# Kernel tuning notes

Measured on AMD Instinct MI355X. Metric: run time of the kernel, lower is better.

## Reference

```python
"""Two-layer hybrid backbone block for a diffusion / flow-matching generator over latent tokens.

Inputs:
  x     (BATCH, SEQ, D_MODEL)      noisy latent tokens (flattened GRID_W-wide grid)
  c     (BATCH, D_MODEL)           per-sample conditioning vector
  ctx   (BATCH, CTX_LEN, D_MODEL)  context tokens (un-noised prefix of the same trunk)
  c_ctx (D_MODEL,)                 learned constant conditioning for context tokens
  + per-layer parameters (stacked over layers of the same type).
Output: latent stream (BATCH, SEQ, D_MODEL).

Layer pattern (post-norm, DeepNorm): even layers = [bidirectional mLSTM || windowed GQA with sink] as
parallel head groups, odd layers = bidirectional GLA; every layer followed by a PEER expert-retrieval FFN.
"""
import jax, jax.numpy as jnp
from jax import lax
import numpy as np

D_MODEL = 1024
BATCH = 8
SEQ = 4096
DEPTH = 2

GRID_W = 64
CTX_LEN = 256
H_M = 4
DH_M = 128
M_W = H_M * DH_M
H_A = 8
H_KV = 2
DH_A = 64
A_Q = H_A * DH_A
A_KV = H_KV * DH_A
GQA_GROUP = H_A // H_KV
WINDOW = 128
WIN_BLOCK = 128
ROPE_THETA = 10000.0
AB_WIDTHS = (M_W, M_W, M_W, M_W, 4 * H_M, A_Q, A_KV, A_KV)
MIX_W = M_W + A_Q
H_C = 4
DK_C = 128
DV_C = 256
C_K = H_C * DK_C
C_V = H_C * DV_C
GATE_RANK = 16
GATE_TAU = 16.0
C_WIDTHS = (C_K, C_K, C_V, C_V, 2 * GATE_RANK)
CHUNK = 64
N_KEYS = 128
N_EXPERTS = N_KEYS * N_KEYS
PEER_HEADS = 8
PEER_TOPK = 16
PEER_KEY_DIM = 256
PEER_HALF = PEER_KEY_DIM // 2
PEER_CHUNK = 128
N_EVEN = (DEPTH + 1) // 2
N_ODD = DEPTH // 2
DEEPNORM_ALPHA = (2 * DEPTH) ** 0.25
DEEPNORM_BETA = (8 * DEPTH) ** -0.25
LN_EPS = 1e-5


def _layernorm(x, w, b):
    xf = x.astype(jnp.float32)
    mu = xf.mean(-1, keepdims=True)
    var = jnp.mean(jnp.square(xf - mu), -1, keepdims=True)
    return ((xf - mu) * lax.rsqrt(var + LN_EPS)).astype(x.dtype) * w + b


def _split(a, widths):
    idx = np.cumsum(widths)[:-1].tolist()
    return jnp.split(a, idx, axis=-1)


def _heads(a, h):
    b, s = a.shape[:2]
    return a.reshape(b, s, h, -1).transpose(0, 2, 1, 3)


def _head_norm(h, w):
    hf = h.astype(jnp.float32)
    hf = hf * lax.rsqrt(jnp.mean(hf * hf, -1, keepdims=True) + LN_EPS)
    b, nh, s, d = h.shape
    return hf.transpose(0, 2, 1, 3).reshape(b, s, nh * d) * w


def _to_chunks(a):
    b, h, s = a.shape[:3]
    a = a.reshape((b, h, s // CHUNK, CHUNK) + a.shape[3:])
    return jnp.moveaxis(a, 2, 0)


def _from_chunks(a):
    a = jnp.moveaxis(a, 0, 2)
    return a.reshape(a.shape[:2] + (-1,) + a.shape[4:])


def _mlstm_scan(q, k, v, log_i, log_f, state):
    """Stabilised chunkwise mLSTM. q,k,v: (B,H,S,d) f32; log_i, log_f: (B,H,S) f32.
    state = (C (B,H,dk,dv), n (B,H,dk), m (B,H)) with true C = exp(m) * C."""
    causal = jnp.tril(jnp.ones((CHUNK, CHUNK), bool))

    def step(carry, inp):
        c_st, n_st, m_st = carry
        qc, kc, vc, li, lf = inp
        cum = jnp.cumsum(lf, axis=-1)
        dmat = cum[..., :, None] - cum[..., None, :] + li[..., None, :]
        dmat = jnp.where(causal, dmat, -jnp.inf)
        m_inter = cum + m_st[..., None]
        m_t = jnp.maximum(m_inter, dmat.max(-1))
        w = jnp.exp(dmat - m_t[..., None]) * jnp.einsum('bhtd,bhsd->bhts', qc, kc)
        a_inter = jnp.exp(m_inter - m_t)
        num = a_inter[..., None] * jnp.einsum('bhtd,bhde->bhte', qc, c_st) + jnp.einsum('bhts,bhse->bhte', w, vc)
        den = a_inter * jnp.einsum('bhtd,bhd->bht', qc, n_st) + w.sum(-1)
        h = num / jnp.maximum(jnp.abs(den), jnp.exp(-m_t))[..., None]
        total = cum[..., -1]
        decay_s = total[..., None] - cum + li
        m_new = jnp.maximum(total + m_st, decay_s.max(-1))
        ws = jnp.exp(decay_s - m_new[..., None])
        a_st = jnp.exp(total + m_st - m_new)
        c_st = a_st[..., None, None] * c_st + jnp.einsum('bhs,bhsd,bhse->bhde', ws, kc, vc)
        n_st = a_st[..., None] * n_st + jnp.einsum('bhs,bhsd->bhd', ws, kc)
        return (c_st, n_st, m_new), h

    state, hs = lax.scan(step, state, tuple(_to_chunks(a) for a in (q, k, v, log_i, log_f)))
    return _from_chunks(hs), state


def _gla_scan(q, k, v, log_a, state):
    """Chunkwise gated linear attention. q,k,log_a: (B,H,S,dk); v: (B,H,S,dv); state (B,H,dk,dv)."""
    causal = jnp.tril(jnp.ones((CHUNK, CHUNK), bool))

    def step(st, inp):
        qc, kc, vc, la = inp
        cum = jnp.cumsum(la, axis=2)
        rel = cum[:, :, :, None, :] - cum[:, :, None, :, :]
        rel = jnp.where(causal[:, :, None], rel, -jnp.inf)
        scores = jnp.einsum('bhtk,bhsk,bhtsk->bhts', qc, kc, jnp.exp(rel))
        out = jnp.einsum('bhtk,bhkv->bhtv', qc * jnp.exp(cum), st) + jnp.einsum('bhts,bhsv->bhtv', scores, vc)
        total = cum[:, :, -1:, :]
        st = jnp.exp(total[:, :, 0, :, None]) * st + jnp.einsum('bhsk,bhsv->bhkv', kc * jnp.exp(total - cum), vc)
        return st, out

    state, outs = lax.scan(step, state, tuple(_to_chunks(a) for a in (q, k, v, log_a)))
    return _from_chunks(outs), state


def _directional(scan_fn, ctx_seq, lat_seq, init, reverse):
    """One direction: context scan from init, then latent scan from the final context state."""
    if reverse:
        ctx_seq = tuple(jnp.flip(a, 2) for a in ctx_seq)
        lat_seq = tuple(jnp.flip(a, 2) for a in lat_seq)
    h_ctx, state = scan_fn(*ctx_seq, init)
    h_lat, _ = scan_fn(*lat_seq, state)
    if reverse:
        h_ctx, h_lat = jnp.flip(h_ctx, 2), jnp.flip(h_lat, 2)
    return h_ctx, h_lat


def _axial_rope(s):
    rows = s // GRID_W
    row = jnp.repeat(jnp.arange(rows), GRID_W).astype(jnp.float32)
    col = jnp.tile(jnp.arange(GRID_W), rows).astype(jnp.float32)
    n_freq = DH_A // 4
    inv = ROPE_THETA ** (-jnp.arange(n_freq, dtype=jnp.float32) / n_freq)
    ang = jnp.concatenate([row[:, None] * inv, col[:, None] * inv], -1)
    return jnp.cos(ang), jnp.sin(ang)


def _rope(x, cos, sin):
    xf = x.astype(jnp.float32)
    x1, x2 = xf[..., 0::2], xf[..., 1::2]
    c = cos[None, :, None, :]
    sn = sin[None, :, None, :]
    return jnp.stack([x1 * c - x2 * sn, x1 * sn + x2 * c], -1).reshape(x.shape).astype(x.dtype)


def _window_attention(q, k, v, k_ctx, v_ctx, sink):
    """Latent queries: one softmax over [sink, all context keys, latent keys with |i-j| <= WINDOW].
    q (B,S,H_A,DH_A); k,v (B,S,H_KV,DH_A); k_ctx,v_ctx (B,Lc,H_KV,DH_A)."""
    b, s = q.shape[:2]
    nb = s // WIN_BLOCK
    lc = k_ctx.shape[1]
    qb = jnp.moveaxis(q.reshape(b, nb, WIN_BLOCK, H_KV, GQA_GROUP, DH_A), 1, 0)

    def bands(a):
        ap = jnp.pad(a, ((0, 0), (WIN_BLOCK, WIN_BLOCK), (0, 0), (0, 0))).reshape(b, nb + 2, WIN_BLOCK, H_KV, DH_A)
        return jnp.moveaxis(jnp.concatenate([ap[:, :-2], ap[:, 1:-1], ap[:, 2:]], 2), 1, 0)

    kw, vw = bands(k), bands(v)
    qi = jnp.arange(WIN_BLOCK)[:, None]
    kj = jnp.arange(3 * WIN_BLOCK)[None, :]
    key_pos = jnp.arange(nb)[:, None, None] * WIN_BLOCK + kj - WIN_BLOCK
    valid = (jnp.abs(kj - WIN_BLOCK - qi) <= WINDOW) & (key_pos >= 0) & (key_pos < s)
    scale = DH_A ** -0.5
    sink_l = sink.reshape(H_KV, GQA_GROUP).astype(jnp.float32)

    def block(args):
        qn, kn, vn, mask = args
        s_ctx = jnp.einsum('bqhgd,bchd->bhgqc', qn, k_ctx).astype(jnp.float32) * scale
        s_win = jnp.einsum('bqhgd,bkhd->bhgqk', qn, kn).astype(jnp.float32) * scale
        s_win = jnp.where(mask, s_win, -jnp.inf)
        sink_col = jnp.broadcast_to(sink_l[None, :, :, None, None], s_ctx.shape[:-1] + (1,))
        p = jax.nn.softmax(jnp.concatenate([sink_col, s_ctx, s_win], -1), -1).astype(qn.dtype)
        return (jnp.einsum('bhgqc,bchd->bqhgd', p[..., 1:1 + lc], v_ctx)
                + jnp.einsum('bhgqk,bkhd->bqhgd', p[..., 1 + lc:], vn))

    out = lax.map(block, (qb, kw, vw, valid))
    return jnp.moveaxis(out, 0, 1).reshape(b, s, H_A, DH_A)


def _context_attention(q, k, v, sink):
    """Context queries attend to all context keys plus the sink (no positions)."""
    b, lc = q.shape[:2]
    qg = q.reshape(b, lc, H_KV, GQA_GROUP, DH_A)
    sc = jnp.einsum('bqhgd,bkhd->bhgqk', qg, k).astype(jnp.float32) * DH_A ** -0.5
    sink_col = jnp.broadcast_to(sink.reshape(H_KV, GQA_GROUP).astype(jnp.float32)[None, :, :, None, None],
                                sc.shape[:-1] + (1,))
    p = jax.nn.softmax(jnp.concatenate([sink_col, sc], -1), -1)[..., 1:].astype(q.dtype)
    return jnp.einsum('bhgqk,bkhd->bqhgd', p, v).reshape(b, lc, H_A, DH_A)


def _ab_streams(h, w_in, gate_b):
    q_m, k_m, v_m, o_m, g_m, q_a, k_a, v_a = _split(h @ w_in, AB_WIDTHS)
    b, s = h.shape[:2]
    g = g_m.reshape(b, s, 2, 2, H_M).astype(jnp.float32) + gate_b.astype(jnp.float32)
    mlstm = (_heads(q_m, H_M).astype(jnp.float32),
             _heads(k_m, H_M).astype(jnp.float32) * DH_M ** -0.5,
             _heads(v_m, H_M).astype(jnp.float32))
    gates = [(g[:, :, d, 0].transpose(0, 2, 1), jax.nn.log_sigmoid(g[:, :, d, 1]).transpose(0, 2, 1))
             for d in range(2)]
    attn = (q_a.reshape(b, s, H_A, DH_A), k_a.reshape(b, s, H_KV, DH_A), v_a.reshape(b, s, H_KV, DH_A))
    return mlstm, gates, o_m, attn


def _merge_ab(m, o, a, norm_w, w_out):
    hm = _head_norm(m, norm_w).astype(o.dtype) * jax.nn.sigmoid(o)
    cat = jnp.concatenate([hm, a.reshape(a.shape[0], a.shape[1], A_Q)], -1)
    return cat @ w_out


def _mixer_ab(hl, hc, w_in, gate_b, norm_w, sink, w_out, ctx_out):
    ml, gl, ol, (ql, kl, vl) = _ab_streams(hl, w_in, gate_b)
    mc, gc, oc, (qc, kc, vc) = _ab_streams(hc, w_in, gate_b)
    b = hl.shape[0]
    init = (jnp.zeros((b, H_M, DH_M, DH_M), jnp.float32), jnp.zeros((b, H_M, DH_M), jnp.float32),
            jnp.zeros((b, H_M), jnp.float32))
    outs = [_directional(_mlstm_scan, mc + gc[d], ml + gl[d], init, d == 1) for d in range(2)]
    cos, sin = _axial_rope(hl.shape[1])
    a_lat = _window_attention(_rope(ql, cos, sin), _rope(kl, cos, sin), vl, kc, vc, sink)
    y_lat = _merge_ab(outs[0][1] + outs[1][1], ol, a_lat, norm_w, w_out)
    if not ctx_out:
        return y_lat, None
    y_ctx = _merge_ab(outs[0][0] + outs[1][0], oc, _context_attention(qc, kc, vc, sink), norm_w, w_out)
    return y_lat, y_ctx


def _c_streams(h, w_in, gate_up, gate_b):
    q, k, v, g, low = _split(h @ w_in, C_WIDTHS)
    b, s = h.shape[:2]
    qkv = (_heads(q, H_C).astype(jnp.float32) * DK_C ** -0.5,
           _heads(k, H_C).astype(jnp.float32),
           _heads(v, H_C).astype(jnp.float32))
    low = low.reshape(b, s, 2, GATE_RANK)
    log_a = [_heads(jax.nn.log_sigmoid((low[:, :, d] @ gate_up[d] + gate_b[d]).astype(jnp.float32)) / GATE_TAU, H_C)
             for d in range(2)]
    return qkv, log_a, g


def _merge_c(h, g, norm_w, w_out):
    return (_head_norm(h, norm_w).astype(g.dtype) * jax.nn.silu(g)) @ w_out


def _mixer_c(hl, hc, w_in, gate_up, gate_b, norm_w, w_out, ctx_out):
    sl, al, gl = _c_streams(hl, w_in, gate_up, gate_b)
    sc, ac, gc = _c_streams(hc, w_in, gate_up, gate_b)
    init = jnp.zeros((hl.shape[0], H_C, DK_C, DV_C), jnp.float32)
    outs = [_directional(_gla_scan, sc + (ac[d],), sl + (al[d],), init, d == 1) for d in range(2)]
    y_lat = _merge_c(outs[0][1] + outs[1][1], gl, norm_w, w_out)
    if not ctx_out:
        return y_lat, None
    return y_lat, _merge_c(outs[0][0] + outs[1][0], gc, norm_w, w_out)


def _peer(h, wq, keys, u, v):
    """PEER: 8 product-key retrieval heads over N_KEYS^2 single-neuron experts. h (B,S,D)."""
    shape = h.shape
    tokens = h.reshape(-1, PEER_CHUNK, shape[-1])

    def block(hb):
        tc = hb.shape[0]
        q = (hb @ wq).reshape(tc, PEER_HEADS, 2, PEER_HALF)
        s = jnp.einsum('thpk,hpnk->thpn', q, keys)
        s_top, i_top = lax.top_k(s, PEER_TOPK)
        cand = s_top[:, :, 0, :, None] + s_top[:, :, 1, None, :]
        cid = i_top[:, :, 0, :, None] * N_KEYS + i_top[:, :, 1, None, :]
        best, pos = lax.top_k(cand.reshape(tc, PEER_HEADS, -1), PEER_TOPK)
        eid = jnp.take_along_axis(cid.reshape(tc, PEER_HEADS, -1), pos, -1)
        g = jax.nn.softmax(best.astype(jnp.float32), -1).astype(hb.dtype)
        act = jax.nn.gelu(jnp.einsum('td,thed->the', hb, u[eid]), approximate=False)
        return jnp.einsum('the,thed->td', g * act, v[eid])

    return lax.map(block, tokens).reshape(shape)


def setup_inputs(seed: int = 0) -> dict:
    key = jax.random.key(seed)
    ks = jax.random.split(key, 26)
    f32 = jnp.float32

    def nrm(k, shape, s):
        return jax.random.normal(k, shape, f32) * s

    d = D_MODEL
    f_bias = 3.0 + 3.0 * jnp.arange(H_M, dtype=f32) / (H_M - 1)
    gate_offset = jnp.stack([jnp.zeros((H_M,), f32), f_bias])[None, None]
    return {
        "x": nrm(ks[0], (BATCH, SEQ, d), 1.0),
        "c": nrm(ks[1], (BATCH, d), 1.0),
        "ctx": nrm(ks[2], (BATCH, CTX_LEN, d), 1.0),
        "c_ctx": nrm(ks[3], (d,), 1.0),
        "w_mod": nrm(ks[4], (DEPTH, d, 6 * d), 0.5 * d ** -0.5),
        "b_mod": nrm(ks[5], (DEPTH, 6 * d), 0.02),
        "ln_w": 1.0 + nrm(ks[6], (DEPTH, 2, d), 0.02),
        "ln_b": nrm(ks[7], (DEPTH, 2, d), 0.02),
        "ab_w_in": nrm(ks[8], (N_EVEN, d, sum(AB_WIDTHS)), d ** -0.5),
        "ab_gate_b": nrm(ks[9], (N_EVEN, 2, 2, H_M), 0.1) + gate_offset,
        "ab_norm_w": 1.0 + nrm(ks[10], (N_EVEN, M_W), 0.02),
        "ab_sink": nrm(ks[11], (N_EVEN, H_A), 0.5),
        "ab_w_out": nrm(ks[12], (N_EVEN, MIX_W, d), DEEPNORM_BETA * MIX_W ** -0.5),
        "gla_w_in": nrm(ks[13], (N_ODD, d, sum(C_WIDTHS)), d ** -0.5),
        "gla_gate_up": nrm(ks[14], (N_ODD, 2, GATE_RANK, C_K), GATE_RANK ** -0.5),
        "gla_gate_b": 1.0 + nrm(ks[15], (N_ODD, 2, C_K), 0.5),
        "gla_norm_w": 1.0 + nrm(ks[16], (N_ODD, C_V), 0.02),
        "gla_w_out": nrm(ks[17], (N_ODD, C_V, d), DEEPNORM_BETA * C_V ** -0.5),
        "peer_wq": nrm(ks[18], (DEPTH, d, PEER_HEADS * PEER_KEY_DIM), d ** -0.5),
        "peer_keys": nrm(ks[19], (DEPTH, PEER_HEADS, 2, N_KEYS, PEER_HALF), PEER_HALF ** -0.5),
        "peer_u": nrm(ks[20], (DEPTH, N_EXPERTS, d), d ** -0.5),
        "peer_v": nrm(ks[21], (DEPTH, N_EXPERTS, d), DEEPNORM_BETA * (PEER_HEADS * PEER_TOPK) ** -0.5),
    }


def reference(x, c, ctx, c_ctx, w_mod, b_mod, ln_w, ln_b, ab_w_in, ab_gate_b, ab_norm_w, ab_sink, ab_w_out,
              gla_w_in, gla_gate_up, gla_gate_b, gla_norm_w, gla_w_out, peer_wq, peer_keys, peer_u, peer_v):
    for layer in range(DEPTH):
        last = layer == DEPTH - 1
        j = layer // 2
        mod_l = jax.nn.silu(c) @ w_mod[layer] + b_mod[layer]
        mod_c = jax.nn.silu(c_ctx) @ w_mod[layer] + b_mod[layer]
        sh1, sc1, g1, sh2, sc2, g2 = jnp.split(mod_l[:, None, :], 6, axis=-1)
        csh1, csc1, cg1, csh2, csc2, cg2 = jnp.split(mod_c, 6)
        hl = x * (1.0 + sc1) + sh1
        hc = ctx * (1.0 + csc1) + csh1
        if layer % 2 == 0:
            y_lat, y_ctx = _mixer_ab(hl, hc, ab_w_in[j], ab_gate_b[j], ab_norm_w[j], ab_sink[j], ab_w_out[j], not last)
        else:
            y_lat, y_ctx = _mixer_c(hl, hc, gla_w_in[j], gla_gate_up[j], gla_gate_b[j], gla_norm_w[j], gla_w_out[j],
                                    not last)
        x = _layernorm(DEEPNORM_ALPHA * x + g1 * y_lat, ln_w[layer, 0], ln_b[layer, 0])
        f_lat = _peer(x * (1.0 + sc2) + sh2, peer_wq[layer], peer_keys[layer], peer_u[layer], peer_v[layer])
        x = _layernorm(DEEPNORM_ALPHA * x + g2 * f_lat, ln_w[layer, 1], ln_b[layer, 1])
        if not last:
            ctx = _layernorm(DEEPNORM_ALPHA * ctx + cg1 * y_ctx, ln_w[layer, 0], ln_b[layer, 0])
            f_ctx = _peer(ctx * (1.0 + csc2) + csh2, peer_wq[layer], peer_keys[layer], peer_u[layer], peer_v[layer])
            ctx = _layernorm(DEEPNORM_ALPHA * ctx + cg2 * f_ctx, ln_w[layer, 1], ln_b[layer, 1])
    return x
```

## Files before the change

kernel.hip:

```cpp
#include <hip/hip_runtime.h>
#include <cstdio>
#include <cstdint>

#define GAS __attribute__((address_space(1)))
#define LAS __attribute__((address_space(3)))
typedef unsigned short bf16;
typedef unsigned v4u __attribute__((ext_vector_type(4)));
typedef unsigned v2u __attribute__((ext_vector_type(2)));
typedef float f32x4 __attribute__((ext_vector_type(4)));
typedef float f32x2 __attribute__((ext_vector_type(2)));
typedef short bf16x8 __attribute__((ext_vector_type(8)));
typedef short s16x4 __attribute__((ext_vector_type(4)));
typedef GAS unsigned gu32;
#define RLX_AGENT __ATOMIC_RELAXED, __HIP_MEMORY_SCOPE_AGENT

constexpr int NB = 8, SEQ = 4096, LC = 256, D = 1024;
constexpr int PB = LC + SEQ;
constexpr int TT = NB * PB;
constexpr int NCH = PB / 64;
constexpr int N_AB = 2816;
constexpr int N_C = 3072;
constexpr float LN_EPS = 1e-5f;
constexpr float DN_ALPHA = 1.41421356237f;
constexpr int NEXP = 16384;
__device__ __forceinline__ int map_row(int i, bool lat_only) { return lat_only ? (i >> 12) * 4352 + 256 + (i & 4095) : i; }

constexpr size_t MiB = 1u << 20;
constexpr size_t WS_CTL = 0, CTL_ZERO_BYTES = 64 * 1024;
constexpr size_t WS_MOD = 1 * MiB;
constexpr size_t WS_ROPE = 2 * MiB;
constexpr size_t WS_WG = 2 * MiB + 64 * 1024;
constexpr size_t WS_WLOW = 2 * MiB + 128 * 1024;
constexpr size_t WS_SCL = 3 * MiB;
constexpr size_t WS_BQ = 4 * MiB, WS_CQ = WS_BQ + 1200 * 1024, WS_EM = WS_CQ + 1200 * 1024, WS_AI = WS_EM + 1200 * 1024;
constexpr size_t WS_AST = WS_AI + 1200 * 1024, WS_CL = WS_AST + 32 * 1024;
constexpr size_t WS_ET = 10 * MiB;
constexpr size_t WS_GL = 13 * MiB;
constexpr size_t WS_WAB = 20 * MiB, WS_WABO = 26 * MiB, WS_WC = 28 * MiB, WS_WCO = 34 * MiB, WS_WQ0 = 36 * MiB, WS_WQ1 = 40 * MiB, WS_KEYS = 44 * MiB;
constexpr size_t WS_NST = 45 * MiB;
constexpr size_t WS_XC = 48 * MiB;
constexpr size_t WS_U = 56 * MiB, WS_V = 88 * MiB;
constexpr size_t WS_HB = 120 * MiB;
constexpr size_t WS_P = 188 * MiB;
constexpr size_t WS_ST = 392 * MiB;
constexpr size_t WS_END = 460 * MiB;

constexpr int LDS_BYTES = 163840;
constexpr int MISC_OFF = LDS_BYTES - 64;

__device__ __forceinline__ unsigned f2bf(float f) { unsigned u = __builtin_bit_cast(unsigned, f); return (u + 0x7fffu + ((u >> 16) & 1u)) >> 16; }
__device__ __forceinline__ unsigned pk2(float lo, float hi) { return f2bf(lo) | (f2bf(hi) << 16); }
__device__ __forceinline__ float bflo(unsigned w) { return __builtin_bit_cast(float, w << 16); }
__device__ __forceinline__ float bfhi(unsigned w) { return __builtin_bit_cast(float, w & 0xffff0000u); }
__device__ __forceinline__ float bf2f(bf16 b) { return __builtin_bit_cast(float, (unsigned)b << 16); }
template <int CTRL> __device__ __forceinline__ float dppmov_f(float x) { return __builtin_bit_cast(float, __builtin_amdgcn_mov_dpp(__builtin_bit_cast(int, x), CTRL, 0xf, 0xf, true)); }
__device__ __forceinline__ float wave_sum(float v) {
    v += dppmov_f<0xB1>(v); v += dppmov_f<0x4E>(v); v += dppmov_f<0x141>(v); v += dppmov_f<0x128>(v);
    v += __shfl_xor(v, 16); v += __shfl_xor(v, 32);
    return v;
}
__device__ __forceinline__ float sigmoidf_(float x) { return 1.f / (1.f + __expf(-x)); }
__device__ __forceinline__ float logsigmoidf_(float x) { return fminf(x, 0.f) - log1pf(__expf(-fabsf(x))); }
__device__ __forceinline__ float siluf_(float x) { return x / (1.f + __expf(-x)); }

namespace pg8 {
#define PG8_LAS __attribute__((address_space(3)))
typedef unsigned short bf16_t;
typedef short bf16x8 __attribute__((ext_vector_type(8)));
typedef float f32x4 __attribute__((ext_vector_type(4)));
typedef unsigned u32x4 __attribute__((ext_vector_type(4)));
constexpr int BM = 256, BK = 64, HALF = 128, HTB = HALF * BK * 2  , STAGE_BYTES = 8 * HTB, NXCD = 8, WGM = 8;

__host__ __device__ __forceinline__ int lds_byte(int r, int c) { const int st = (r >> 4) * 2 + (c >> 5), rr = r & 15, cc = c & 31, ob = rr * 64 + cc * 2; return st * 1024 + (ob ^ (((ob >> 9) & 1) << 5)); }
__host__ __device__ __forceinline__ void stage_rc(int b, int& R, int& C) { const int st = b / 1024, sb = b % 1024, swz = sb ^ (((sb >> 9) & 1) << 5); R = (st >> 1) * 16 + swz / 64; C = (st & 1) * 32 + (swz % 64) / 2; }
__host__ __device__ __forceinline__ int perm32(int rho) { const int n = rho >> 4, i = rho & 15; return 8 * (i >> 2) + 4 * n + (i & 3); }

struct Unit { int pm, pn; };
struct Gemm { const bf16_t* A; const bf16_t* Bt; int M, N, K, lda, ldb; };

struct StaticOrder {
    int nM, nN, nwg, G, c;
    __host__ __device__ void init(int M, int N, int G_, int c_) { nM = M / BM; nN = N / BM; nwg = nM * nN; G = G_; c = c_; }
    __host__ __device__ bool next(int i, Unit& u) const {
        const long L = (long)i * G + c; if (L >= nwg) return false;
        int wgid = (int)L; { const int q = nwg / NXCD, r = nwg % NXCD, xcd = wgid % NXCD, off = wgid / NXCD; wgid = (xcd < r ? xcd * (q + 1) : r * (q + 1) + (xcd - r) * q) + off; }
        const int nig = WGM * nN, gid = wgid / nig, fm = gid * WGM, gsz = (nM - fm) < WGM ? (nM - fm) : WGM;
        u.pm = fm + ((wgid % nig) % gsz); u.pn = (wgid % nig) / gsz; return true;
    }
    __device__ __forceinline__ void a_ready(const Unit&) const {}
    __device__ __forceinline__ void done(const Unit&) const {}
};

struct LatOrder : StaticOrder {
    __host__ __device__ bool next(int i, Unit& u) const { if (!StaticOrder::next(i, u)) return false; u.pm = (u.pm >> 4) * 17 + 1 + (u.pm & 15); return true; }
};
__device__ __forceinline__ unsigned cvt_pk_bf16(float lo, float hi) { unsigned r; asm volatile("v_cvt_pk_bf16_f32 %0, %1, %2" : "=v"(r) : "v"(lo), "v"(hi)); return r; }
struct EpiBf16 {
    static constexpr bool PERM = true, AFTER_DRAIN = false;
    bf16_t* O; int ldc;
    __device__ __forceinline__ void operator()(const f32x4 (&acc)[2][2][4][2], const Unit& u, int wr, int wc, int fr, int fq) const {
        const int row0 = u.pm * BM + wr * 64 + fr; const int col0 = u.pn * BM + wc * 32 + 8 * fq;
#pragma unroll
        for (int ai = 0; ai < 2; ++ai)
#pragma unroll
            for (int m = 0; m < 4; ++m) { bf16_t* rowp = O + (size_t)(row0 + ai * HALF + m * 16) * ldc + col0;
#pragma unroll
                for (int bj = 0; bj < 2; ++bj) { const f32x4 v0 = acc[ai][bj][m][0], v1 = acc[ai][bj][m][1];
                    u32x4 w; w.x = cvt_pk_bf16(v0[0], v0[1]); w.y = cvt_pk_bf16(v0[2], v0[3]); w.z = cvt_pk_bf16(v1[0], v1[1]); w.w = cvt_pk_bf16(v1[2], v1[3]);
                    *(u32x4*)(rowp + bj * HALF) = w; } }
    }
};
struct EpiResid {
    static constexpr bool PERM = false, AFTER_DRAIN = false;
    const float* src_lat; const float* src_ctx; float* dst_lat; float* dst_ctx; const float* gate; float gscale; int dry;
    __device__ __forceinline__ void operator()(const f32x4 (&acc)[2][2][4][2], const Unit& u, int wr, int wc, int fr, int fq) const {
        const int b = u.pm / 17, tb = u.pm - b * 17;
        const float* sbase; float* dbase; const float* gr;
        if (tb == 0) { sbase = src_ctx + (size_t)b * 256 * 1024; dbase = dst_ctx + (size_t)b * 256 * 1024; gr = gate + 8 * 6144; }
        else { sbase = src_lat + ((size_t)b * 4096 + (size_t)(tb - 1) * 256) * 1024; dbase = dst_lat + ((size_t)b * 4096 + (size_t)(tb - 1) * 256) * 1024; gr = gate + b * 6144; }
        const int row0 = wr * 64 + fr, col0 = u.pn * BM + wc * 32 + 4 * fq;
        f32x4 gv[2][2];
#pragma unroll
        for (int bj = 0; bj < 2; ++bj)
#pragma unroll
            for (int n = 0; n < 2; ++n) gv[bj][n] = *(const f32x4*)(gr + col0 + bj * HALF + n * 16) * gscale;
#pragma unroll
        for (int ai = 0; ai < 2; ++ai)
#pragma unroll
            for (int mp = 0; mp < 2; ++mp) {
                f32x4 sv[2][2][2];
#pragma unroll
                for (int mm = 0; mm < 2; ++mm) { const size_t off = (size_t)(row0 + ai * HALF + (2 * mp + mm) * 16) * 1024 + col0;
#pragma unroll
                    for (int bj = 0; bj < 2; ++bj)
#pragma unroll
                        for (int n = 0; n < 2; ++n) sv[mm][bj][n] = __builtin_nontemporal_load((const f32x4*)(sbase + off + bj * HALF + n * 16)); }
                asm volatile("" ::: "memory");
#pragma unroll
                for (int mm = 0; mm < 2; ++mm) { const int m = 2 * mp + mm; const size_t off = (size_t)(row0 + ai * HALF + m * 16) * 1024 + col0;
#pragma unroll
                    for (int bj = 0; bj < 2; ++bj)
#pragma unroll
                        for (int n = 0; n < 2; ++n) { const f32x4 ov = sv[mm][bj][n] * 1.41421356237f + gv[bj][n] * acc[ai][bj][m][n]; if (!dry) *(f32x4*)(dbase + off + bj * HALF + n * 16) = ov; } }
                asm volatile("" ::: "memory");
            }
    }
};

template <class Epi, class Sched>
__device__ __forceinline__ void gemm_phase(PG8_LAS unsigned char* lds, const Gemm g, const Sched& S, const Epi& E, const int tid_in) {
    const int tid = tid_in, wid = __builtin_amdgcn_readfirstlane(tid >> 6), lane = tid & 63, wr = wid >> 2, wc = wid & 3, fr = lane & 15, fq = lane >> 4;
    const int K = g.K, nt = K / BK;
    unsigned voffA[2], voffB[2];
#pragma unroll
    for (int i = 0; i < 2; ++i) { int R, C; stage_rc(tid * 16 + i * 8192, R, C); const int Rb = Epi::PERM ? ((R & ~31) + perm32(R & 31)) : R;
        voffA[i] = (unsigned)(R * g.lda + C) * 2u; voffB[i] = (unsigned)(Rb * g.ldb + C) * 2u; }
    const size_t kstep = (size_t)(BK * 2);
    const size_t hstepA = (size_t)HALF * g.lda * 2, hstepB = (size_t)HALF * g.ldb * 2;
    const size_t tstepA = 2 * hstepA, tstepB = 2 * hstepB;
    const unsigned ldsw = (unsigned)wid * 1024u;
    const int aoff = lds_byte(wr * 64 + fr, fq * 8), boff = lds_byte(wc * 32 + fr, fq * 8);
#define PG8_SA(b, h) (((b) * 2 + (h)) * HTB)
#define PG8_SB(b, h) ((4 + (b) * 2 + (h)) * HTB)
#define PG8_STAGE(bufoff, gbase, voff) do { _Pragma("unroll") for (int _i = 0; _i < 2; ++_i) \
        __builtin_amdgcn_global_load_lds((const unsigned*)((const char*)(gbase) + (voff)[_i]), (PG8_LAS unsigned*)(lds + (bufoff) + ldsw + _i * 8192), 16, 0, 0); } while (0)
#define PG8_LDA(dst, b, h) do { _Pragma("unroll") for (int m = 0; m < 4; ++m) _Pragma("unroll") for (int k = 0; k < 2; ++k) dst[m][k] = *(const PG8_LAS bf16x8*)(lds + PG8_SA(b, h) + aoff + m * 2048 + k * 1024); } while (0)
#define PG8_LDB(dst, b, h) do { _Pragma("unroll") for (int n = 0; n < 2; ++n) _Pragma("unroll") for (int k = 0; k < 2; ++k) dst[n][k] = *(const PG8_LAS bf16x8*)(lds + PG8_SB(b, h) + boff + n * 2048 + k * 1024); } while (0)
#define PG8_MMA(ai, bj, At, Bt) do { __builtin_amdgcn_s_setprio(1); _Pragma("unroll") for (int m = 0; m < 4; ++m) _Pragma("unroll") for (int n = 0; n < 2; ++n) _Pragma("unroll") for (int k = 0; k < 2; ++k) \
        acc[ai][bj][m][n] = __builtin_amdgcn_mfma_f32_16x16x32_bf16(Bt[n][k], At[m][k], acc[ai][bj][m][n], 0, 0, 0); __builtin_amdgcn_s_setprio(0); } while (0)
#define PG8_WAIT_V(n) asm volatile("s_waitcnt vmcnt(" #n ")" ::: "memory")
#define PG8_WAIT_L(n) asm volatile("s_waitcnt lgkmcnt(" #n ")" ::: "memory")
#define PG8_BAR __builtin_amdgcn_s_barrier()
#define PG8_SCHED __builtin_amdgcn_sched_barrier(0)
    Unit cur, nxt; int ui = 0;
    if (!S.next(0, cur)) return;
    f32x4 acc[2][2][4][2];
#pragma unroll
    for (int a = 0; a < 2; ++a)
#pragma unroll
        for (int b = 0; b < 2; ++b)
#pragma unroll
            for (int m = 0; m < 4; ++m)
#pragma unroll
                for (int n = 0; n < 2; ++n) acc[a][b][m][n] = (f32x4){0.f, 0.f, 0.f, 0.f};
    bf16x8 At[4][2], B0[2][2], B1[2][2];
    const char* cA = (const char*)g.A + (size_t)cur.pm * tstepA; const char* cB = (const char*)g.Bt + (size_t)cur.pn * tstepB;
    S.a_ready(cur);
    PG8_STAGE(PG8_SB(0, 0), cB, voffB); PG8_STAGE(PG8_SA(0, 0), cA, voffA); PG8_STAGE(PG8_SB(0, 1), cB + hstepB, voffB); PG8_STAGE(PG8_SA(0, 1), cA + hstepA, voffA);
    if (wr == 1) PG8_BAR;
    PG8_WAIT_V(4); PG8_BAR;
    PG8_STAGE(PG8_SB(1, 0), cB + kstep, voffB); PG8_STAGE(PG8_SA(1, 0), cA + kstep, voffA); PG8_STAGE(PG8_SB(1, 1), cB + hstepB + kstep, voffB);
    PG8_WAIT_V(6); PG8_BAR;
    for (;;) {
        const bool has_next = S.next(ui + 1, nxt);
        const char* nA = has_next ? (const char*)g.A + (size_t)nxt.pm * tstepA : cA; const char* nB = has_next ? (const char*)g.Bt + (size_t)nxt.pn * tstepB : cB;
        for (int t = 0; t < nt; t += 2) {
            const bool last = (t == nt - 2);
            const char* a1 = cA + (size_t)(t + 1) * kstep;
            const char* a2 = last ? nA : cA + (size_t)(t + 2) * kstep; const char* b2 = last ? nB : cB + (size_t)(t + 2) * kstep;
            const char* a3 = a2 + kstep; const char* b3 = b2 + kstep;
            if (last && has_next) S.a_ready(nxt);
            PG8_LDB(B0, 0, 0); PG8_SCHED; PG8_LDA(At, 0, 0); PG8_STAGE(PG8_SA(1, 1), a1 + hstepA, voffA);
            PG8_WAIT_L(8); PG8_BAR; PG8_WAIT_L(0); PG8_MMA(0, 0, At, B0); PG8_BAR; PG8_SCHED;
            PG8_LDB(B1, 0, 1); PG8_STAGE(PG8_SB(0, 0), b2, voffB);
            PG8_BAR; PG8_WAIT_L(0); PG8_MMA(0, 1, At, B1); PG8_BAR;
            PG8_LDA(At, 0, 1); PG8_STAGE(PG8_SA(0, 0), a2, voffA);
            PG8_BAR; PG8_WAIT_L(0); PG8_MMA(1, 0, At, B0); PG8_BAR; PG8_SCHED;
            PG8_STAGE(PG8_SB(0, 1), b2 + hstepB, voffB);
            PG8_WAIT_V(6); PG8_BAR; PG8_MMA(1, 1, At, B1); PG8_BAR;
            PG8_LDB(B0, 1, 0); PG8_SCHED; PG8_LDA(At, 1, 0); PG8_STAGE(PG8_SA(0, 1), a2 + hstepA, voffA);
            PG8_WAIT_L(8); PG8_BAR; PG8_WAIT_L(0); PG8_MMA(0, 0, At, B0); PG8_BAR; PG8_SCHED;
            PG8_LDB(B1, 1, 1); PG8_STAGE(PG8_SB(1, 0), b3, voffB);
            PG8_BAR; PG8_WAIT_L(0); PG8_MMA(0, 1, At, B1); PG8_BAR;
            PG8_LDA(At, 1, 1); PG8_STAGE(PG8_SA(1, 0), a3, voffA);
            PG8_BAR; PG8_WAIT_L(0); PG8_MMA(1, 0, At, B0); PG8_BAR; PG8_SCHED;
            PG8_STAGE(PG8_SB(1, 1), b3 + hstepB, voffB);
            PG8_WAIT_V(6); PG8_BAR; PG8_MMA(1, 1, At, B1); PG8_BAR;
        }
        if constexpr (!Epi::AFTER_DRAIN) { E(acc, cur, wr, wc, fr, fq); S.done(cur); }
        if (!has_next) break;
#pragma unroll
        for (int a = 0; a < 2; ++a)
#pragma unroll
            for (int b = 0; b < 2; ++b)
#pragma unroll
                for (int m = 0; m < 4; ++m)
#pragma unroll
                    for (int n = 0; n < 2; ++n) acc[a][b][m][n] = (f32x4){0.f, 0.f, 0.f, 0.f};
        cur = nxt; cA = nA; cB = nB; ++ui;
    }
    PG8_WAIT_V(0);
    if (wr == 0) PG8_BAR;
    PG8_BAR;
    if constexpr (Epi::AFTER_DRAIN) { E.fused(acc, cur, wr, wc, fr, fq, lds, wid, lane); S.done(cur); }
#undef PG8_SA
#undef PG8_SB
#undef PG8_STAGE
#undef PG8_LDA
#undef PG8_LDB
#undef PG8_MMA
#undef PG8_WAIT_V
#undef PG8_WAIT_L
#undef PG8_BAR
#undef PG8_SCHED
}
}

#define XB_TMO      128
#define XB_XCNT(j)  (256  + 64 * (j))
#define XB_XSUB(j)  (1280 + 64 * (j))
#define XB_XGEN(j)  (2304 + 64 * (j))
#define XB_TOP      3328
#define XB_TOPGEN   3392
#define XCD_BAR_WORDS 3456
#define XB_SPIN_CAP (1u << 18)

__device__ __forceinline__ unsigned xb_ld(unsigned* p)              { return __hip_atomic_load(p, __ATOMIC_RELAXED, __HIP_MEMORY_SCOPE_AGENT); }
__device__ __forceinline__ unsigned xb_add(unsigned* p, unsigned v) { return __hip_atomic_fetch_add(p, v, __ATOMIC_RELAXED, __HIP_MEMORY_SCOPE_AGENT); }
__device__ __forceinline__ unsigned xb_xcc_id() { return (unsigned)__builtin_amdgcn_s_getreg((3 << 11) | 20) & 0xFu; }
#define XB_SPIN(cond, bar) do { unsigned _sp = 0; while (cond) { __builtin_amdgcn_s_sleep(1); \
    if ((++_sp & 255u) == 0u) { if (xb_ld(&(bar)[XB_TMO])) break; if (_sp > XB_SPIN_CAP) { atomicAdd(&(bar)[XB_TMO], 1u); break; } } } } while (0)

struct XcdBarrier {
    unsigned* bar; unsigned x;
    volatile LAS unsigned* st;
};

__device__ __forceinline__ XcdBarrier xcd_barrier_post(unsigned* bar, volatile LAS unsigned* st) {
    XcdBarrier b; b.bar = bar; b.x = xb_xcc_id(); b.st = st;
    if (threadIdx.x == 0) (void)xb_add(&bar[XB_XCNT(b.x)], 1u);
    return b;
}
__device__ __forceinline__ void xcd_barrier_complete(unsigned* bar, unsigned x, unsigned& nloc, unsigned& nx) {
    const unsigned G = gridDim.x * gridDim.y * gridDim.z;
    unsigned sum, cnt, mine, sp = 0u;
    for (;;) {
        sum = 0u; cnt = 0u; mine = 0u;
#pragma unroll
        for (unsigned j = 0; j < 16; ++j) { const unsigned c = xb_ld(&bar[XB_XCNT(j)]); sum += c; cnt += (c > 0u) ? 1u : 0u; mine = (j == x) ? c : mine; }
        if (sum == G) break;
        __builtin_amdgcn_s_sleep(1);
        if ((++sp & 255u) == 0u) { if (xb_ld(&bar[XB_TMO])) break; if (sp > XB_SPIN_CAP) { atomicAdd(&bar[XB_TMO], 1u); break; } }
    }
    nloc = mine > 0u ? mine : 1u; nx = cnt > 0u ? cnt : 1u;
}

__device__ __forceinline__ void xcd_barrier(const XcdBarrier& b) {
    asm volatile("s_waitcnt vmcnt(0)" ::: "memory");
    __syncthreads();
    if (threadIdx.x == 0) {
        unsigned* bar = b.bar;
        __builtin_amdgcn_s_waitcnt(0);
        unsigned nloc = b.st[0], nx = b.st[1];
        if (nloc == 0u) { xcd_barrier_complete(bar, b.x, nloc, nx); b.st[0] = nloc; b.st[1] = nx; }
        const unsigned old = xb_add(&bar[XB_XSUB(b.x)], 1u);
        const unsigned gen = old / nloc;
        if (old + 1u == (gen + 1u) * nloc) {
            __builtin_amdgcn_fence(__ATOMIC_RELEASE, "agent");
            asm volatile("s_waitcnt vmcnt(0)" ::: "memory");
            const unsigned og = xb_add(&bar[XB_TOP], 1u);
            const unsigned tg = og / nx;
            if (og + 1u == (tg + 1u) * nx) xb_add(&bar[XB_TOPGEN], 1u);
            else XB_SPIN(xb_ld(&bar[XB_TOPGEN]) == tg, bar);
            __builtin_amdgcn_fence(__ATOMIC_ACQUIRE, "agent");
            xb_add(&bar[XB_XGEN(b.x)], 1u);
            asm volatile("s_waitcnt vmcnt(0)" ::: "memory");
        } else {
            XB_SPIN(xb_ld(&bar[XB_XGEN(b.x)]) == gen, bar);
            __builtin_amdgcn_fence(__ATOMIC_ACQUIRE, "agent");
            asm volatile("s_waitcnt vmcnt(0)" ::: "memory");
        }
    }
    __syncthreads();
}


__device__ __forceinline__ f32x4 mma(bf16x8 a, bf16x8 b, f32x4 c) { return __builtin_amdgcn_mfma_f32_16x16x32_bf16(a, b, c, 0, 0, 0); }
__device__ __forceinline__ bf16x8 frag_row(const LAS bf16* t, int ld, int r0, int c0, int lane) {
    return *(const LAS bf16x8*)(t + (r0 + (lane & 15)) * ld + c0 + 8 * (lane >> 4));
}
__device__ __forceinline__ bf16x8 frag_tr(const LAS bf16* t, int ld, int r0, int c0, int lane) {
    const int g = lane >> 4, q = (lane & 15) >> 2, p = lane & 3;
    const LAS bf16* a = t + (r0 + 8 * g + q) * ld + c0 + 4 * p;
    const s16x4 lo = __builtin_amdgcn_ds_read_tr16_b64_v4i16((LAS s16x4*)a);
    const s16x4 hi = __builtin_amdgcn_ds_read_tr16_b64_v4i16((LAS s16x4*)(a + 4 * ld));
    return (bf16x8){lo[0], lo[1], lo[2], lo[3], hi[0], hi[1], hi[2], hi[3]};
}
#define LDS_FENCE() do { asm volatile("s_waitcnt lgkmcnt(0)" ::: "memory"); __builtin_amdgcn_wave_barrier(); } while (0)

struct Args {
    const float* in[22]; float* out; unsigned char* ws;
};
enum { I_X = 0, I_C, I_CTX, I_CCTX, I_WMOD, I_BMOD, I_LNW, I_LNB, I_ABWIN, I_ABGB, I_ABNW, I_ABSINK, I_ABWOUT, I_GWIN, I_GGUP, I_GGB, I_GNW, I_GWOUT, I_PWQ, I_PKEYS, I_PU, I_PV };

__device__ __forceinline__ const float* srow_c(const float* lat, const float* ctx, int r) { const int b = r / PB, p = r - b * PB; return p < LC ? ctx + (size_t)(b * LC + p) * D : lat + (size_t)(b * SEQ + p - LC) * D; }
__device__ __forceinline__ float* srow(float* lat, float* ctx, int r) { const int b = r / PB, p = r - b * PB; return p < LC ? ctx + (size_t)(b * LC + p) * D : lat + (size_t)(b * SEQ + p - LC) * D; }

__device__ __forceinline__ void p0_transpose_item(const float* W, int K, int ldw, int c0, int ncols, bf16* WT, int row_off, LAS float* scr, int item, int lane,
                                                  int s0lo, int s0hi, float s0, int s1lo, int s1hi, float s1) {
    const int nblk = ncols / 32, kb = item / nblk, nb = item % nblk, k0 = 64 * kb, n0 = 32 * nb;
#pragma unroll 8
    for (int i = 0; i < 32; ++i) { const int kk = 2 * i + (lane >> 5); scr[kk * 33 + (lane & 31)] = W[(size_t)(k0 + kk) * ldw + c0 + n0 + (lane & 31)]; }
    asm volatile("s_waitcnt lgkmcnt(0)" ::: "memory");
    const int c = lane & 7;
#pragma unroll
    for (int j = 0; j < 4; ++j) { const int n = (lane >> 3) + 8 * j; const LAS float* s = scr + (8 * c) * 33 + n;
        const int dr = row_off + n0 + n; float sc = 1.f; if (dr >= s0lo && dr < s0hi) sc = s0; if (dr >= s1lo && dr < s1hi) sc = s1;
        v4u o; o.x = pk2(s[0 * 33] * sc, s[1 * 33] * sc); o.y = pk2(s[2 * 33] * sc, s[3 * 33] * sc); o.z = pk2(s[4 * 33] * sc, s[5 * 33] * sc); o.w = pk2(s[6 * 33] * sc, s[7 * 33] * sc);
        *(v4u*)(WT + (size_t)dr * K + k0 + 8 * c) = o; }
    asm volatile("s_waitcnt lgkmcnt(0)" ::: "memory");
}
__device__ __forceinline__ void cvt_f32_bf16(const float* src, bf16* dst, size_t n, int gtid, int gthreads) {
    const size_t nch = n / 8;
    for (size_t i = gtid; i < nch; i += gthreads) { const f32x4 a = *(const f32x4*)(src + i * 8), b = *(const f32x4*)(src + i * 8 + 4);
        v4u o; o.x = pk2(a[0], a[1]); o.y = pk2(a[2], a[3]); o.z = pk2(b[0], b[1]); o.w = pk2(b[2], b[3]); *(v4u*)(dst + i * 8) = o; }
}
__device__ __forceinline__ void cvt_rows_fp4(const float* src, unsigned char* dst, float* inv, int nrows, int gw, int NGW, int lane) {
    const int hl = lane & 31, hh = lane >> 5;
    for (int r2 = gw; r2 < nrows / 2; r2 += NGW) {
        const int r = 2 * r2 + hh; const float* sp = src + (size_t)r * 1024 + 32 * hl;
        f32x4 x[8]; float m = 0.f;
#pragma unroll
        for (int q = 0; q < 8; ++q) { x[q] = *(const f32x4*)(sp + 4 * q); m = fmaxf(m, fmaxf(fmaxf(fabsf(x[q][0]), fabsf(x[q][1])), fmaxf(fabsf(x[q][2]), fabsf(x[q][3])))); }
        m = fmaxf(m, dppmov_f<0xB1>(m)); m = fmaxf(m, dppmov_f<0x4E>(m)); m = fmaxf(m, dppmov_f<0x141>(m)); m = fmaxf(m, dppmov_f<0x128>(m)); m = fmaxf(m, __shfl_xor(m, 16));
        const float sc = m > 0.f ? 6.0f / m : 1.f;
        unsigned w[4];
#pragma unroll
        for (int d = 0; d < 4; ++d) { unsigned t = 0u;
            t = __builtin_amdgcn_cvt_scalef32_pk_fp4_f32(t, x[2 * d][0] * sc, x[2 * d][1] * sc, 1.0f, 0); t = __builtin_amdgcn_cvt_scalef32_pk_fp4_f32(t, x[2 * d][2] * sc, x[2 * d][3] * sc, 1.0f, 1);
            t = __builtin_amdgcn_cvt_scalef32_pk_fp4_f32(t, x[2 * d + 1][0] * sc, x[2 * d + 1][1] * sc, 1.0f, 2); t = __builtin_amdgcn_cvt_scalef32_pk_fp4_f32(t, x[2 * d + 1][2] * sc, x[2 * d + 1][3] * sc, 1.0f, 3);
            w[d] = t; }
        *(v4u*)(dst + (size_t)r * 512 + 16 * hl) = (v4u){w[0], w[1], w[2], w[3]};
        if (hl == 0) inv[r] = m > 0.f ? m / 6.0f : 1.f;
    }
}
__device__ __forceinline__ void p0_prologue(const Args& A, LAS unsigned char* lds, int vcu, int G, int wave, int lane, int tid) {
    unsigned char* ws = A.ws;
    const int gw = vcu * 8 + wave, NGW = G * 8, gtid = vcu * 512 + tid, gthreads = G * 512;
    LAS float* sil = (LAS float*)lds;
    for (int i = tid; i < 9 * 1024; i += 512) { const float v = i < 8192 ? A.in[I_C][i] : A.in[I_CCTX][i - 8192]; sil[i] = siluf_(v); }
    __syncthreads();
    float* MOD = (float*)(ws + WS_MOD);
    LAS float* part = (LAS float*)(lds + 40960);
    for (int it = vcu; it < 2 * 96; it += G) {
        const int l = it / 96, n = (it % 96) * 64 + lane; const float* wm = A.in[I_WMOD] + (size_t)l * 1024 * 6144 + (size_t)(128 * wave) * 6144 + n;
        float acc[9];
#pragma unroll
        for (int r = 0; r < 9; ++r) acc[r] = 0.f;
#pragma unroll 8
        for (int k = 0; k < 128; ++k) { const float w = wm[(size_t)k * 6144];
#pragma unroll
            for (int r = 0; r < 9; ++r) acc[r] += sil[r * 1024 + 128 * wave + k] * w; }
        __syncthreads();
#pragma unroll
        for (int r = 0; r < 9; ++r) part[(wave * 9 + r) * 64 + lane] = acc[r];
        __syncthreads();
        for (int i = tid; i < 9 * 64; i += 512) { float sum = 0.f;
#pragma unroll
            for (int w8 = 0; w8 < 8; ++w8) sum += part[w8 * 576 + i];
            const int r = i >> 6, c = (it % 96) * 64 + (i & 63); MOD[(size_t)(l * 9 + r) * 6144 + c] = sum + A.in[I_BMOD][l * 6144 + c]; }
    }
    __syncthreads();
    LAS float* scr = (LAS float*)(lds + 40960 + wave * 8704);
    constexpr int I_AB1 = 16 * 64, I_AB2 = 16 * 24, I_ABO = 16 * 32, I_C1 = 16 * 96, I_CO = 16 * 32, I_Q = 16 * 64;
    constexpr int NITEMS = I_AB1 + I_AB2 + I_ABO + I_C1 + I_CO + 2 * I_Q;
    const float rs128 = 0.08838834764831845f;
    for (int it = gw; it < NITEMS; it += NGW) {
        int r = it;
        if (r < I_AB1) { p0_transpose_item(A.in[I_ABWIN], 1024, 2832, 0, 2048, (bf16*)(ws + WS_WAB), 0, scr, r, lane, 512, 1024, rs128, 0, 0, 1.f); continue; } r -= I_AB1;
        if (r < I_AB2) { p0_transpose_item(A.in[I_ABWIN], 1024, 2832, 2064, 768, (bf16*)(ws + WS_WAB), 2048, scr, r, lane, 2048, 2560, 0.125f, 0, 0, 1.f); continue; } r -= I_AB2;
        if (r < I_ABO) { p0_transpose_item(A.in[I_ABWOUT], 1024, 1024, 0, 1024, (bf16*)(ws + WS_WABO), 0, scr, r, lane, 0, 0, 1.f, 0, 0, 1.f); continue; } r -= I_ABO;
        if (r < I_C1) { p0_transpose_item(A.in[I_GWIN], 1024, 3104, 0, 3072, (bf16*)(ws + WS_WC), 0, scr, r, lane, 0, 512, rs128, 0, 0, 1.f); continue; } r -= I_C1;
        if (r < I_CO) { p0_transpose_item(A.in[I_GWOUT], 1024, 1024, 0, 1024, (bf16*)(ws + WS_WCO), 0, scr, r, lane, 0, 0, 1.f, 0, 0, 1.f); continue; } r -= I_CO;
        if (r < I_Q) { p0_transpose_item(A.in[I_PWQ], 1024, 2048, 0, 2048, (bf16*)(ws + WS_WQ0), 0, scr, r, lane, 0, 0, 1.f, 0, 0, 1.f); continue; } r -= I_Q;
        p0_transpose_item(A.in[I_PWQ] + (size_t)1024 * 2048, 1024, 2048, 0, 2048, (bf16*)(ws + WS_WQ1), 0, scr, r, lane, 0, 0, 1.f, 0, 0, 1.f);
    }
    for (int i = gtid; i < 16 * 1024; i += gthreads) { const int g = i >> 10, k = i & 1023; ((float*)(ws + WS_WG))[i] = A.in[I_ABWIN][(size_t)k * 2832 + 2048 + g]; }
    for (int i = gtid; i < 32 * 1024; i += gthreads) { const int g = i >> 10, k = i & 1023; ((float*)(ws + WS_WLOW))[i] = A.in[I_GWIN][(size_t)k * 3104 + 3072 + g]; }
    for (int i = gtid; i < 64 * 16; i += gthreads) { const int pos = i >> 4, f = i & 15; const float inv = powf(10000.f, -(float)f / 16.f); const float ang = (float)pos * inv;
        ((float*)(ws + WS_ROPE))[2 * i] = cosf(ang); ((float*)(ws + WS_ROPE))[2 * i + 1] = sinf(ang); }
    for (int i = gtid; i < 2 * 8 * 2 * 128 * 16; i += gthreads) { const int mat = i >> 11, n = (i >> 4) & 127, kc = i & 15;
        const f32x4 a = *(const f32x4*)(A.in[I_PKEYS] + (size_t)i * 8), b = *(const f32x4*)(A.in[I_PKEYS] + (size_t)i * 8 + 4);
        v4u o; o.x = pk2(a[0], a[1]); o.y = pk2(a[2], a[3]); o.z = pk2(b[0], b[1]); o.w = pk2(b[2], b[3]);
        *(v4u*)((bf16*)(ws + WS_KEYS) + ((size_t)mat * 2048 + (size_t)(((n >> 4) * 4 + (kc >> 2)) * 64 + 16 * (kc & 3) + (n & 15))) * 8) = o; }
    cvt_rows_fp4(A.in[I_PU], ws + WS_U, (float*)(ws + WS_SCL), 2 * NEXP, gw, NGW, lane);
    cvt_rows_fp4(A.in[I_PV], ws + WS_V, (float*)(ws + WS_SCL) + 2 * NEXP, 2 * NEXP, gw, NGW, lane);
}

__device__ __forceinline__ void split8(const float* v, bf16x8& hi, bf16x8& lo) {
#pragma unroll
    for (int j = 0; j < 8; ++j) { const unsigned h = f2bf(v[j]); const float hf = __builtin_bit_cast(float, h << 16); hi[j] = (short)h; lo[j] = (short)f2bf(v[j] - hf); }
}
template <int NG>
__device__ __forceinline__ void h_phase(const float* lat, const float* ctx, const float* mod  , bf16* HB, const float* WGT, float* GL, LAS unsigned char* lds, int vcu, int G, int wave, int lane, int tid) {
    constexpr int NT = NG / 16;
    LAS float* part = (LAS float*)lds;
    const int g = lane >> 4, c16 = lane & 15;
    bf16x8 bhi[NT][4], blo[NT][4];
#pragma unroll
    for (int nt = 0; nt < NT; ++nt)
#pragma unroll
        for (int ks = 0; ks < 4; ++ks) { const float* wp = WGT + (size_t)(16 * nt + c16) * 1024 + 128 * wave + 32 * ks + 8 * g;
            const f32x4 w0 = *(const f32x4*)wp, w1 = *(const f32x4*)(wp + 4); const float wv[8] = {w0[0], w0[1], w0[2], w0[3], w1[0], w1[1], w1[2], w1[3]}; split8(wv, bhi[nt][ks], blo[nt][ks]); }
    for (int tile = vcu; tile < TT / 16; tile += G) {
        const int r0 = tile * 16, b = r0 / PB, p0 = r0 - b * PB; const float* mr = mod + (size_t)(p0 < LC ? 8 : b) * 6144 + 128 * wave + 8 * g;
        const int row = r0 + c16; const float* xr = srow_c(lat, ctx, row) + 128 * wave + 8 * g;
        f32x4 xa[4][2], sha[4][2], sca[4][2];
#pragma unroll
        for (int ks = 0; ks < 4; ++ks)
#pragma unroll
            for (int q = 0; q < 2; ++q) { xa[ks][q] = *(const f32x4*)(xr + 32 * ks + 4 * q); sha[ks][q] = *(const f32x4*)(mr + 32 * ks + 4 * q); sca[ks][q] = *(const f32x4*)(mr + 1024 + 32 * ks + 4 * q); }
        f32x4 acc[NT];
#pragma unroll
        for (int nt = 0; nt < NT; ++nt) acc[nt] = (f32x4){0.f, 0.f, 0.f, 0.f};
#pragma unroll
        for (int ks = 0; ks < 4; ++ks) {
            float hv[8];
#pragma unroll
            for (int q = 0; q < 2; ++q)
#pragma unroll
                for (int i = 0; i < 4; ++i) hv[4 * q + i] = xa[ks][q][i] * (sca[ks][q][i] + 1.0f) + sha[ks][q][i];
            bf16x8 ahi, alo; split8(hv, ahi, alo);
            *(bf16x8*)(HB + (size_t)row * D + 128 * wave + 32 * ks + 8 * g) = ahi;
#pragma unroll
            for (int nt = 0; nt < NT; ++nt) { acc[nt] = mma(ahi, bhi[nt][ks], acc[nt]); acc[nt] = mma(ahi, blo[nt][ks], acc[nt]); acc[nt] = mma(alo, bhi[nt][ks], acc[nt]); }
        }
        __syncthreads();
#pragma unroll
        for (int nt = 0; nt < NT; ++nt)
#pragma unroll
            for (int r = 0; r < 4; ++r) part[(wave * 16 + 4 * g + r) * NG + 16 * nt + c16] = acc[nt][r];
        __syncthreads();
        for (int i = tid; i < 16 * NG; i += 512) { float sum = 0.f;
#pragma unroll
            for (int w8 = 0; w8 < 8; ++w8) sum += part[w8 * 16 * NG + i];
            GL[(size_t)r0 * NG + i] = sum; }
    }
}

__device__ __forceinline__ void ln_row(const float* sr, float* xr, const bf16* yrow, const float* mr, const float* lnw, const float* lnb, bf16* hrow, int lane, int dry, bool active) {
    f32x4 v[4]; float s = 0.f;
#pragma unroll
    for (int j = 0; j < 4; ++j) { const int c = 4 * lane + 256 * j; const f32x4 x = *(const f32x4*)(sr + c), g1 = *(const f32x4*)(mr + 2048 + c); const v2u yw = *(const v2u*)(yrow + c);
        v[j][0] = DN_ALPHA * x[0] + g1[0] * bflo(yw.x); v[j][1] = DN_ALPHA * x[1] + g1[1] * bfhi(yw.x); v[j][2] = DN_ALPHA * x[2] + g1[2] * bflo(yw.y); v[j][3] = DN_ALPHA * x[3] + g1[3] * bfhi(yw.y);
        s += (v[j][0] + v[j][1]) + (v[j][2] + v[j][3]); }
    const float mean = wave_sum(s) * (1.f / D); float s2 = 0.f;
#pragma unroll
    for (int j = 0; j < 4; ++j) { v[j] = v[j] - mean; s2 += (v[j][0] * v[j][0] + v[j][1] * v[j][1]) + (v[j][2] * v[j][2] + v[j][3] * v[j][3]); }
    const float rstd = 1.f / sqrtf(wave_sum(s2) * (1.f / D) + LN_EPS);
    if (active) {
#pragma unroll
    for (int j = 0; j < 4; ++j) { const int c = 4 * lane + 256 * j; const f32x4 w = *(const f32x4*)(lnw + c), bb = *(const f32x4*)(lnb + c);
        const f32x4 x1 = v[j] * rstd * w + bb; if (!dry) *(f32x4*)(xr + c) = x1;
        const f32x4 sh = *(const f32x4*)(mr + 3072 + c), sc = *(const f32x4*)(mr + 4096 + c); const f32x4 hp = x1 * (sc + 1.0f) + sh;
        v2u o; o.x = pk2(hp[0], hp[1]); o.y = pk2(hp[2], hp[3]); if (!dry) *(v2u*)(hrow + c) = o; }
    }
}
__device__ __forceinline__ void ln_phase(const float* slat, const float* sctx, float* lat, float* ctx, const bf16* Y, const float* mod, const float* lnw, const float* lnb, bf16* HB, int gw, int NGW, int lane, int dry, bool lat_only) {
    const int nrows = lat_only ? NB * SEQ : TT;
    for (int i0 = gw; i0 < nrows; i0 += 2 * NGW) {
        const int i1 = i0 + NGW; const bool has1 = i1 < nrows; const int r0 = map_row(i0, lat_only), r1c = map_row(has1 ? i1 : i0, lat_only);
        const int b0 = r0 / PB, p0 = r0 - b0 * PB, b1 = r1c / PB, p1 = r1c - b1 * PB;
        ln_row(srow_c(slat, sctx, r0), srow(lat, ctx, r0), Y + (size_t)r0 * D, mod + (size_t)(p0 < LC ? 8 : b0) * 6144, lnw, lnb, HB + (size_t)r0 * D, lane, dry, true);
        ln_row(srow_c(slat, sctx, r1c), srow(lat, ctx, r1c), Y + (size_t)r1c * D, mod + (size_t)(p1 < LC ? 8 : b1) * 6144, lnw, lnb, HB + (size_t)r1c * D, lane, dry, has1);
    }
}

constexpr int AT_LD = 72;
__device__ __forceinline__ bf16x8 frag_tr_perm(const LAS bf16* t, int ld, int r0, int c0, int lane) {
    const int g = lane >> 4, q = (lane & 15) >> 2, p = lane & 3;
    const LAS bf16* a = t + (r0 + 4 * g + q) * ld + c0 + 4 * p;
    const s16x4 lo = __builtin_amdgcn_ds_read_tr16_b64_v4i16((LAS s16x4*)a);
    const s16x4 hi = __builtin_amdgcn_ds_read_tr16_b64_v4i16((LAS s16x4*)(a + 16 * ld));
    return (bf16x8){lo[0], lo[1], lo[2], lo[3], hi[0], hi[1], hi[2], hi[3]};
}
__device__ __forceinline__ void attn_phase(const bf16* P, bf16* CAT, const float* sink, const float* ropetab, LAS unsigned char* lds, unsigned* qctr, int vcu, int G, int wave, int lane, int tid) {
    LAS bf16* Kt = (LAS bf16*)lds;
    LAS bf16* Vt = (LAS bf16*)(lds + 9216);
    LAS bf16* Qw = (LAS bf16*)(lds + 18432 + wave * 4608);
    const int g = lane >> 4, c16 = lane & 15;
    volatile LAS int* qslot = (volatile LAS int*)(lds + MISC_OFF) + 12;
    for (;;) {
        if (tid == 0) *qslot = (int)__hip_atomic_fetch_add(qctr, 1u, __ATOMIC_RELAXED, __HIP_MEMORY_SCOPE_AGENT);
        __syncthreads();
        const int item = *qslot;
        if (item >= 1024 + 64) break;
        const bool is_ctx = item >= 1024;
        int b, hk, nb;
        if (!is_ctx) { b = item >> 7; hk = (item >> 6) & 1; nb = item & 63; } else { const int it = item - 1024; b = it >> 3; hk = (it >> 2) & 1; nb = it & 3; }
        const int head = hk * 4 + (wave >> 1);
        const int qrow0 = b * PB + (is_ctx ? 0 : LC) + nb * 64 + (wave & 1) * 32;
        const int qlat0 = nb * 64 + (wave & 1) * 32;
        __syncthreads();
#pragma unroll
        for (int i = 0; i < 4; ++i) { const int cidx = lane + 64 * i, rr = cidx >> 3, ch = cidx & 7;
            const v4u raw = *(const v4u*)(P + (size_t)(qrow0 + rr) * N_AB + 2048 + head * 64 + ch * 8); v4u o = raw;
            if (!is_ctx) { const int tl = qlat0 + rr; const int pos = (ch < 4) ? (tl >> 6) : (tl & 63); const float* tb = ropetab + (size_t)(pos * 16 + (ch & 3) * 4) * 2;
                const unsigned wv[4] = {raw.x, raw.y, raw.z, raw.w}; unsigned ov[4];
#pragma unroll
                for (int k = 0; k < 4; ++k) { const float x1 = bflo(wv[k]), x2 = bfhi(wv[k]), c = tb[2 * k], s = tb[2 * k + 1]; ov[k] = pk2(x1 * c - x2 * s, x1 * s + x2 * c); }
                o.x = ov[0]; o.y = ov[1]; o.z = ov[2]; o.w = ov[3]; }
            *(LAS v4u*)(Qw + rr * AT_LD + ch * 8) = o; }
        LDS_FENCE();
        bf16x8 qf[2][2];
#pragma unroll
        for (int mt = 0; mt < 2; ++mt)
#pragma unroll
            for (int ks = 0; ks < 2; ++ks) qf[mt][ks] = frag_row(Qw, AT_LD, 16 * mt, 32 * ks, lane);
        LDS_FENCE();
        f32x4 o[2][4]; float mrun[2], lrun[2];
        const float sk = sink[head];
#pragma unroll
        for (int qt = 0; qt < 2; ++qt) { mrun[qt] = sk; lrun[qt] = 1.f; }
#pragma unroll
        for (int qt = 0; qt < 2; ++qt)
#pragma unroll
            for (int nt = 0; nt < 4; ++nt) o[qt][nt] = (f32x4){0.f, 0.f, 0.f, 0.f};
        const int nkt = is_ctx ? 4 : 9;
        const int srr = tid >> 3, sch = tid & 7;
        int kt = 0; f32x2 trope[4];
#pragma unroll
        for (int i = 0; i < 4; ++i) trope[i] = (f32x2){1.f, 0.f};
        v4u kraw = *(const v4u*)(P + (size_t)(b * PB + srr) * N_AB + 2560 + hk * 64 + sch * 8), vraw = *(const v4u*)(P + (size_t)(b * PB + srr) * N_AB + 2688 + hk * 64 + sch * 8);
        while (kt < nkt) {
            const int kp0 = nb * 64 - 128 + 64 * (kt - 4);
            int kn = kt + 1;
            while (kn < nkt && kn >= 4 && ((nb * 64 - 128 + 64 * (kn - 4)) < 0 || (nb * 64 - 128 + 64 * (kn - 4)) >= SEQ)) ++kn;
            __syncthreads();
            { v4u o = kraw;
              if (kt >= 4) { const unsigned wv[4] = {kraw.x, kraw.y, kraw.z, kraw.w}; unsigned ov[4];
#pragma unroll
                  for (int i = 0; i < 4; ++i) { const float x1 = bflo(wv[i]), x2 = bfhi(wv[i]), c = trope[i][0], sn = trope[i][1]; ov[i] = pk2(x1 * c - x2 * sn, x1 * sn + x2 * c); }
                  o.x = ov[0]; o.y = ov[1]; o.z = ov[2]; o.w = ov[3]; }
              *(LAS v4u*)(Kt + srr * AT_LD + sch * 8) = o; *(LAS v4u*)(Vt + srr * AT_LD + sch * 8) = vraw; }
            if (kn < nkt) { const int kpn = nb * 64 - 128 + 64 * (kn - 4); const int krn = b * PB + (kn < 4 ? 64 * kn : LC + kpn);
                kraw = *(const v4u*)(P + (size_t)(krn + srr) * N_AB + 2560 + hk * 64 + sch * 8); vraw = *(const v4u*)(P + (size_t)(krn + srr) * N_AB + 2688 + hk * 64 + sch * 8);
                if (kn >= 4) { const int tl = kpn + srr; const int pos = (sch < 4) ? (tl >> 6) : (tl & 63); const f32x2* tb = (const f32x2*)(ropetab + (size_t)(pos * 16 + (sch & 3) * 4) * 2);
#pragma unroll
                    for (int i = 0; i < 4; ++i) trope[i] = tb[i]; } }
            __syncthreads();
            const bool need_mask = (kt == 4) || (kt == 8);
            bf16x8 kf[4][2];
#pragma unroll
            for (int km = 0; km < 4; ++km)
#pragma unroll
                for (int ks = 0; ks < 2; ++ks) kf[km][ks] = frag_row(Kt, AT_LD, 16 * km, 32 * ks, lane);
            bf16x8 pa[2][2];
#pragma unroll
            for (int qt = 0; qt < 2; ++qt) {
                f32x4 st[4];
#pragma unroll
                for (int km = 0; km < 4; ++km) { st[km] = (f32x4){0.f, 0.f, 0.f, 0.f};
#pragma unroll
                    for (int ks = 0; ks < 2; ++ks) st[km] = mma(kf[km][ks], qf[qt][ks], st[km]); }
                if (need_mask) {
#pragma unroll
                    for (int km = 0; km < 4; ++km)
#pragma unroll
                        for (int r = 0; r < 4; ++r) { const int dq = (kp0 + 16 * km + 4 * g + r) - (qlat0 + 16 * qt + c16); if (dq > 128 || dq < -128) st[km][r] = -3.0e38f; } }
                float mx = fmaxf(fmaxf(fmaxf(st[0][0], st[0][1]), fmaxf(st[0][2], st[0][3])), fmaxf(fmaxf(st[1][0], st[1][1]), fmaxf(st[1][2], st[1][3])));
                mx = fmaxf(mx, fmaxf(fmaxf(fmaxf(st[2][0], st[2][1]), fmaxf(st[2][2], st[2][3])), fmaxf(fmaxf(st[3][0], st[3][1]), fmaxf(st[3][2], st[3][3]))));
                mx = fmaxf(mx, __shfl_xor(mx, 16)); mx = fmaxf(mx, __shfl_xor(mx, 32));
                const float mnew = fmaxf(mrun[qt], mx), alpha = __expf(mrun[qt] - mnew);
                float ps = 0.f;
#pragma unroll
                for (int km = 0; km < 4; ++km)
#pragma unroll
                    for (int r = 0; r < 4; ++r) { const float pv = __expf(st[km][r] - mnew); st[km][r] = pv; ps += pv; }
                ps += __shfl_xor(ps, 16); ps += __shfl_xor(ps, 32);
                lrun[qt] = lrun[qt] * alpha + ps; mrun[qt] = mnew;
#pragma unroll
                for (int ks2 = 0; ks2 < 2; ++ks2) { const unsigned w0 = pk2(st[2 * ks2][0], st[2 * ks2][1]), w1 = pk2(st[2 * ks2][2], st[2 * ks2][3]), w2 = pk2(st[2 * ks2 + 1][0], st[2 * ks2 + 1][1]), w3 = pk2(st[2 * ks2 + 1][2], st[2 * ks2 + 1][3]);
                    const v4u wv = (v4u){w0, w1, w2, w3}; pa[qt][ks2] = __builtin_bit_cast(bf16x8, wv); }
#pragma unroll
                for (int r = 0; r < 4; ++r) { const float ar = __shfl(alpha, (lane & 48) + 4 * g + r);
#pragma unroll
                    for (int nt = 0; nt < 4; ++nt) o[qt][nt][r] *= ar; }
            }
#pragma unroll
            for (int ks2 = 0; ks2 < 2; ++ks2) {
                bf16x8 vf[4];
#pragma unroll
                for (int nt = 0; nt < 4; ++nt) vf[nt] = frag_tr_perm(Vt, AT_LD, 32 * ks2, 16 * nt, lane);
#pragma unroll
                for (int qt = 0; qt < 2; ++qt)
#pragma unroll
                    for (int nt = 0; nt < 4; ++nt) o[qt][nt] = mma(pa[qt][ks2], vf[nt], o[qt][nt]); }
            LDS_FENCE();
            kt = kn;
        }
#pragma unroll
        for (int qt = 0; qt < 2; ++qt)
#pragma unroll
            for (int r = 0; r < 4; ++r) { const float inv = 1.f / __shfl(lrun[qt], (lane & 48) + 4 * g + r); bf16* orow = CAT + (size_t)(qrow0 + 16 * qt + 4 * g + r) * D + 512 + head * 64;
#pragma unroll
                for (int nt = 0; nt < 4; ++nt) orow[16 * nt + c16] = (bf16)f2bf(o[qt][nt][r] * inv); }
    }
}

__device__ __forceinline__ float wave_prefix_sum(float v) {
    v += __builtin_bit_cast(float, __builtin_amdgcn_update_dpp(0, __builtin_bit_cast(int, v), 0x111, 0xf, 0xf, true)); v += __builtin_bit_cast(float, __builtin_amdgcn_update_dpp(0, __builtin_bit_cast(int, v), 0x112, 0xf, 0xf, true));
    v += __builtin_bit_cast(float, __builtin_amdgcn_update_dpp(0, __builtin_bit_cast(int, v), 0x114, 0xf, 0xf, true)); v += __builtin_bit_cast(float, __builtin_amdgcn_update_dpp(0, __builtin_bit_cast(int, v), 0x118, 0xf, 0xf, true));
    v += __builtin_bit_cast(float, __builtin_amdgcn_update_dpp(0, __builtin_bit_cast(int, v), 0x142, 0xa, 0xf, false)); v += __builtin_bit_cast(float, __builtin_amdgcn_update_dpp(0, __builtin_bit_cast(int, v), 0x143, 0xc, 0xf, false));
    return v;
}
__device__ __forceinline__ float wave_prefix_max(float v) {
    const int ninf = (int)0xff800000u;
    v = fmaxf(v, __builtin_bit_cast(float, __builtin_amdgcn_update_dpp(ninf, __builtin_bit_cast(int, v), 0x111, 0xf, 0xf, false))); v = fmaxf(v, __builtin_bit_cast(float, __builtin_amdgcn_update_dpp(ninf, __builtin_bit_cast(int, v), 0x112, 0xf, 0xf, false)));
    v = fmaxf(v, __builtin_bit_cast(float, __builtin_amdgcn_update_dpp(ninf, __builtin_bit_cast(int, v), 0x114, 0xf, 0xf, false))); v = fmaxf(v, __builtin_bit_cast(float, __builtin_amdgcn_update_dpp(ninf, __builtin_bit_cast(int, v), 0x118, 0xf, 0xf, false)));
    v = fmaxf(v, __builtin_bit_cast(float, __builtin_amdgcn_update_dpp(ninf, __builtin_bit_cast(int, v), 0x142, 0xa, 0xf, false))); v = fmaxf(v, __builtin_bit_cast(float, __builtin_amdgcn_update_dpp(ninf, __builtin_bit_cast(int, v), 0x143, 0xc, 0xf, false)));
    return v;
}
__device__ __forceinline__ void mlstm_gate_scan(const float* GL  , const float* gate_b  , unsigned char* ws, int gw, int NGW, int lane) {
    float* BQ = (float*)(ws + WS_BQ); float* CQ = (float*)(ws + WS_CQ); float* EM = (float*)(ws + WS_EM); float* AI = (float*)(ws + WS_AI);
    float* AST = (float*)(ws + WS_AST); float* CL = (float*)(ws + WS_CL);
    for (int chain = gw; chain < 64; chain += NGW) {
        const int dir = chain >> 5, b = (chain >> 2) & 7, h = chain & 3;
        const float bi = gate_b[dir * 8 + h], bfg = gate_b[dir * 8 + 4 + h];
        float m_st = 0.f;
        float gi_n, gf_n;
        { const int j0 = dir == 0 ? 0 : 3; const int p0 = j0 * 64 + (dir == 0 ? lane : 63 - lane); const float* gr = GL + (size_t)(b * PB + p0) * 16 + dir * 8; gi_n = gr[h]; gf_n = gr[4 + h]; }
        for (int sc = 0; sc < NCH; ++sc) {
            const int j = dir == 0 ? sc : (sc < 4 ? 3 - sc : 71 - sc);
            const int p = j * 64 + (dir == 0 ? lane : 63 - lane);
            const float li = gi_n + bi, lf = logsigmoidf_(gf_n + bfg);
            if (sc + 1 < NCH) { const int sn = sc + 1; const int jn = dir == 0 ? sn : (sn < 4 ? 3 - sn : 71 - sn); const int pn = jn * 64 + (dir == 0 ? lane : 63 - lane);
                const float* gr = GL + (size_t)(b * PB + pn) * 16 + dir * 8; gi_n = gr[h]; gf_n = gr[4 + h]; }
            const float cum = wave_prefix_sum(lf);
            const float bb = li - cum; const float pm = wave_prefix_max(bb);
            const float c = fmaxf(m_st, pm);
            const size_t ti = (size_t)chain * PB + p;
            BQ[ti] = bb; CQ[ti] = c; EM[ti] = __expf(-(cum + c)); AI[ti] = __expf(m_st - c);
            const float cl = __builtin_bit_cast(float, __builtin_amdgcn_readlane(__builtin_bit_cast(int, c), 63)), tot = __builtin_bit_cast(float, __builtin_amdgcn_readlane(__builtin_bit_cast(int, cum), 63));
            if (lane == 0) { CL[chain * NCH + j] = cl; AST[chain * NCH + j] = __expf(m_st - cl); }
            m_st = tot + cl;
        }
    }
}


__device__ __forceinline__ float logsig_fast(float x) { return fminf(x, 0.f) - __logf(1.f + __expf(-fabsf(x))); }
__device__ __forceinline__ void gla_prep(bf16* P, bf16* QKR, const float* LOW  , const float* gate_up  , const float* gate_b  , unsigned char* ws,
                                         LAS unsigned char* lds, int vcu, int G, int tid, int dry) {
    float* ET = (float*)(ws + WS_ET);
    LAS float* lowt = (LAS float*)lds;
    LAS bf16* qs = (LAS bf16*)(lds + 8192);
    LAS bf16* ks = (LAS bf16*)(lds + 24576);
    LAS float* LA = (LAS float*)(lds + 40960);
    LAS float* HT = (LAS float*)(lds + 106496);
    const int dc = tid & 255, dir = dc >> 7, ch = dc & 127, half = tid >> 8;
    for (int item = vcu; item < NB * NCH * 4; item += G) {
        const int b = item / (NCH * 4), j = (item >> 2) % NCH, h = item & 3;
        const int row0 = b * PB + j * 64, c = h * 128 + ch;
        __syncthreads();
        for (int i = tid; i < 64 * 32; i += 512) lowt[i] = LOW[(size_t)row0 * 32 + i];
#pragma unroll
        for (int i = 0; i < 2; ++i) { const int cidx = tid + 512 * i, rr = cidx >> 4, c8 = cidx & 15; const bf16* src = P + (size_t)(row0 + rr) * N_C + h * 128 + c8 * 8;
            *(LAS v4u*)(qs + rr * 128 + c8 * 8) = *(const v4u*)src; *(LAS v4u*)(ks + rr * 128 + c8 * 8) = *(const v4u*)(src + 512); }
        float gu[16];
#pragma unroll
        for (int k = 0; k < 16; ++k) gu[k] = gate_up[(size_t)(dir * 16 + k) * 512 + c];
        const float gb = gate_b[dir * 512 + c];
        __syncthreads();
        float hsum = 0.f;
#pragma unroll 4
        for (int i = 0; i < 32; ++i) { const int t = half * 32 + i; float x = gb;
#pragma unroll
            for (int k = 0; k < 16; ++k) x += lowt[t * 32 + dir * 16 + k] * gu[k];
            const float la = logsig_fast(x) * (1.f / 16.f); LA[t * 256 + dc] = la; hsum += la; }
        HT[half * 256 + dc] = hsum;
        __syncthreads();
        float cum = (dir == 0) ? (half == 1 ? HT[dc] : 0.f) : (half == 0 ? HT[256 + dc] : 0.f);
#pragma unroll 4
        for (int i = 0; i < 32; ++i) { const int t = half * 32 + (dir == 0 ? i : 31 - i);
            cum += LA[t * 256 + dc];
            const float e = __expf(cum), ei = __expf(-cum);
            const size_t ro = (size_t)(row0 + t) * N_C;
            const float qv = bf2f(qs[t * 128 + ch]), kv = bf2f(ks[t * 128 + ch]);
            if (dir == 0) { if (!dry) { P[ro + c] = (bf16)f2bf(qv * e); P[ro + 512 + c] = (bf16)f2bf(kv * ei); } }
            else { QKR[(size_t)(row0 + t) * 1024 + c] = (bf16)f2bf(qv * e); QKR[(size_t)(row0 + t) * 1024 + 512 + c] = (bf16)f2bf(kv * ei); } }
        if (half == 0) ET[((size_t)((dir * 8 + b) * 4 + h) * NCH + j) * 128 + ch] = __expf(HT[dc] + HT[256 + dc]);
    }
}


__device__ __forceinline__ unsigned f2sort(float f) { const unsigned u = __builtin_bit_cast(unsigned, f); return (u & 0x80000000u) ? ~u : (u | 0x80000000u); }
__device__ __forceinline__ float sort2f(unsigned s) { const unsigned u = (s & 0x80000000u) ? (s & 0x7fffffffu) : ~s; return __builtin_bit_cast(float, u); }
template <int CTRL> __device__ __forceinline__ unsigned dppmov_u(unsigned x) { return (unsigned)__builtin_amdgcn_mov_dpp((int)x, CTRL, 0xf, 0xf, true); }
__device__ __forceinline__ unsigned gmax16(unsigned x) { unsigned y;
    y = dppmov_u<0xB1>(x); x = x > y ? x : y; y = dppmov_u<0x4E>(x); x = x > y ? x : y; y = dppmov_u<0x141>(x); x = x > y ? x : y; y = dppmov_u<0x128>(x); x = x > y ? x : y; return x; }
__device__ __forceinline__ float gsum16(float x) {
    x += __builtin_bit_cast(float, dppmov_u<0xB1>(__builtin_bit_cast(unsigned, x))); x += __builtin_bit_cast(float, dppmov_u<0x4E>(__builtin_bit_cast(unsigned, x)));
    x += __builtin_bit_cast(float, dppmov_u<0x141>(__builtin_bit_cast(unsigned, x))); x += __builtin_bit_cast(float, dppmov_u<0x128>(__builtin_bit_cast(unsigned, x))); return x; }
#define CSWAP(a, b) do { const unsigned hi_ = (a) > (b) ? (a) : (b), lo_ = (a) > (b) ? (b) : (a); (a) = hi_; (b) = lo_; } while (0)
__device__ __forceinline__ void peer_route(const bf16* Q, const bf16* KEYS, int* EID, float* GWT, int gw, int NGW, int lane, bool lat_only) {
    const int g = lane >> 4, c16 = lane & 15, gbase = lane & 48;
    const int nwi = (lat_only ? NB * SEQ / 16 : TT / 16) * 8;
    const unsigned tw = (c16 == 0 ? 0x03020100u : (c16 == 1 ? 0x07060504u : (c16 == 2 ? 0x0b0a0908u : (c16 == 3 ? 0x0f0e0d0cu : (c16 == 4 ? 0x13121110u : (c16 == 5 ? 0x17161514u : (c16 == 6 ? 0x23222120u : (c16 == 7 ? 0x32313024u : (c16 == 8 ? 0x42414033u : (c16 == 9 ? 0x61605150u : (c16 == 10 ? 0x90807170u : (c16 == 11 ? 0xd0c0b0a0u : (c16 == 12 ? 0xfffff0e0u : 0xffffffffu)))))))))))));
    for (int wi = gw; wi < nwi; wi += NGW) {
        const int t0 = map_row((wi >> 3) * 16, lat_only), head = wi & 7;
        unsigned tops[2][4];
#pragma unroll
        for (int p = 0; p < 2; ++p) {
            const bf16* qrow = Q + (size_t)(t0 + c16) * 2048 + head * 256 + p * 128 + 8 * g;
            bf16x8 qf[4];
#pragma unroll
            for (int ks = 0; ks < 4; ++ks) qf[ks] = *(const bf16x8*)(qrow + 32 * ks);
            const bf16* kb = KEYS + (size_t)(head * 2 + p) * 128 * 128 + 8 * lane;
            unsigned key[8][4];
#pragma unroll
            for (int nt = 0; nt < 8; ++nt) { f32x4 s = (f32x4){0.f, 0.f, 0.f, 0.f};
#pragma unroll
                for (int ks = 0; ks < 4; ++ks) s = mma(qf[ks], *(const bf16x8*)(kb + (nt * 4 + ks) * 512), s);
#pragma unroll
                for (int r = 0; r < 4; ++r) key[nt][r] = (f2sort(s[r]) & ~127u) | (unsigned)(127 - (16 * nt + c16)); }
            unsigned kk[4][8];
#pragma unroll
            for (int r = 0; r < 4; ++r) {
#pragma unroll
                for (int nt = 0; nt < 8; ++nt) kk[r][nt] = key[nt][r];
                CSWAP(kk[r][0], kk[r][1]); CSWAP(kk[r][2], kk[r][3]); CSWAP(kk[r][4], kk[r][5]); CSWAP(kk[r][6], kk[r][7]); CSWAP(kk[r][0], kk[r][2]); CSWAP(kk[r][1], kk[r][3]); CSWAP(kk[r][4], kk[r][6]); CSWAP(kk[r][5], kk[r][7]);
                CSWAP(kk[r][1], kk[r][2]); CSWAP(kk[r][5], kk[r][6]); CSWAP(kk[r][0], kk[r][4]); CSWAP(kk[r][1], kk[r][5]); CSWAP(kk[r][2], kk[r][6]); CSWAP(kk[r][3], kk[r][7]); CSWAP(kk[r][2], kk[r][4]); CSWAP(kk[r][3], kk[r][5]);
                CSWAP(kk[r][1], kk[r][2]); CSWAP(kk[r][3], kk[r][4]); CSWAP(kk[r][5], kk[r][6]); }
            unsigned tt[4] = {0u, 0u, 0u, 0u};
#pragma unroll 2
            for (int rd = 0; rd < 16; ++rd) {
#pragma unroll
                for (int r = 0; r < 4; ++r) { const unsigned m = gmax16(kk[r][0]); const bool w = (kk[r][0] == m);
#pragma unroll
                    for (int q = 0; q < 7; ++q) kk[r][q] = w ? kk[r][q + 1] : kk[r][q];
                    kk[r][7] = w ? 0u : kk[r][7];
                    tt[r] = (c16 == rd) ? m : tt[r]; } }
#pragma unroll
            for (int r = 0; r < 4; ++r) tops[p][r] = tt[r];
        }
        unsigned res[4]; unsigned kq[4][4];
#pragma unroll
        for (int r = 0; r < 4; ++r) { res[r] = 0u;
#pragma unroll
            for (int sl = 0; sl < 4; ++sl) { const unsigned byte = (tw >> (8 * sl)) & 255u; const int ii = (int)(byte >> 4), jj = (int)(byte & 15u);
                const float a = sort2f((unsigned)__shfl((int)tops[0][r], gbase + ii) & ~127u), bq = sort2f((unsigned)__shfl((int)tops[1][r], gbase + jj) & ~127u);
                kq[r][sl] = byte == 255u ? 0u : ((f2sort(a + bq) & ~255u) | (unsigned)((15 - ii) << 4) | (unsigned)(15 - jj)); }
            CSWAP(kq[r][0], kq[r][1]); CSWAP(kq[r][2], kq[r][3]); CSWAP(kq[r][0], kq[r][2]); CSWAP(kq[r][1], kq[r][3]); CSWAP(kq[r][1], kq[r][2]); }
#pragma unroll 2
        for (int rd = 0; rd < 16; ++rd) {
#pragma unroll
            for (int r = 0; r < 4; ++r) { const unsigned m = gmax16(kq[r][0]); const bool w = (kq[r][0] == m);
                kq[r][0] = w ? kq[r][1] : kq[r][0]; kq[r][1] = w ? kq[r][2] : kq[r][1]; kq[r][2] = w ? kq[r][3] : kq[r][2]; kq[r][3] = w ? 0u : kq[r][3];
                res[r] = (c16 == rd) ? m : res[r]; } }
#pragma unroll
        for (int r = 0; r < 4; ++r) {
            const float val = sort2f(res[r] & ~255u); const int ii = 15 - (int)((res[r] >> 4) & 15u), jj = 15 - (int)(res[r] & 15u);
            const float mx = __shfl(val, gbase);
            const float ex = __expf(val - mx), sum = gsum16(ex);
            const unsigned i0 = 127u - ((unsigned)__shfl((int)tops[0][r], gbase + ii) & 127u), i1 = 127u - ((unsigned)__shfl((int)tops[1][r], gbase + jj) & 127u);
            const size_t o = (size_t)(t0 + 4 * g + r) * 128 + head * 16 + c16;
            EID[o] = (int)(i0 * 128u + i1); GWT[o] = ex / sum;
        }
    }
}

__device__ __forceinline__ void unpack8(const v4u w, float* o) { o[0] = bflo(w.x); o[1] = bfhi(w.x); o[2] = bflo(w.y); o[3] = bfhi(w.y); o[4] = bflo(w.z); o[5] = bfhi(w.z); o[6] = bflo(w.w); o[7] = bfhi(w.w); }
typedef int v8i __attribute__((ext_vector_type(8)));
constexpr int P1_PAIR = 1040, P1_BUF = 8 * P1_PAIR, P1_HQ = 2 * P1_BUF, P1_DOTS = P1_HQ, P1_WAVE_LDS = 19968;
__device__ __forceinline__ int p1_pair(int m) { return m < 4 ? m : (m < 12 ? m - 4 : m - 8); }
__device__ __forceinline__ int p1_exp(int m) { return m < 4 ? 2 * m : (m < 12 ? 2 * (m - 4) + 1 : 2 * (m - 8)); }
__device__ __forceinline__ void peer_pass1(const bf16* HB, const int* EID, const float* GWT, const unsigned char* U4, const float* SUi, const float* SVi, float* COEF,
                                           LAS unsigned char* lds, int wave, int gw, int NGW, int lane, bool lat_only) {
    LAS unsigned char* wl = lds + wave * P1_WAVE_LDS;
    LAS float* dots = (LAS float*)(wl + P1_DOTS);
    const int n = lane & 15, g = lane >> 4;
    const int nrows = lat_only ? NB * SEQ : TT;
    const unsigned aoff = (unsigned)(p1_pair(n) * P1_PAIR + ((n >= 4 && n < 12) ? 512 : 0) + 128 * g);
    const unsigned boff = (unsigned)(P1_HQ + (n < 6 ? 512 * n : 0) + 128 * g);
    const float wn = n == 0 ? 1.f : (n == 1 ? 0.25f : (n == 2 ? 0.0625f : (n == 3 ? 0.015625f : (n == 4 ? 0.00390625f : (n == 5 ? 0.0009765625f : 0.f)))));
    int ri = gw;
    if (ri >= nrows) return;
    int r = map_row(ri, lat_only);
    v4u hn0 = *(const v4u*)(HB + (size_t)r * D + 16 * lane), hn1 = *(const v4u*)(HB + (size_t)r * D + 16 * lane + 8);
    int eidAn = EID[(size_t)r * 128 + lane], eidBn = EID[(size_t)r * 128 + 64 + lane];
#define P1_DMA(src_e, base_, bufo_) do { _Pragma("unroll") for (int p_ = 0; p_ < 8; ++p_) { \
        const int ia_ = __builtin_amdgcn_readlane((src_e), (base_) + 2 * p_), ib_ = __builtin_amdgcn_readlane((src_e), (base_) + 2 * p_ + 1); const int id_ = lane < 32 ? ia_ : ib_; \
        __builtin_amdgcn_global_load_lds((const unsigned*)(U4 + (size_t)id_ * 512 + 16 * (lane & 31)), (LAS unsigned*)(wl + (bufo_) + p_ * P1_PAIR), 16, 0, 0); } } while (0)
    P1_DMA(eidAn, 0, 0); P1_DMA(eidAn, 16, P1_BUF);
    for (; ri < nrows; ri += NGW) {
        r = map_row(ri, lat_only);
        const int eidA = eidAn, eidB = eidBn;
        { float h[16]; unpack8(hn0, h); unpack8(hn1, h + 8);
#pragma unroll
          for (int part = 0; part < 6; ++part) {
              unsigned w[2];
#pragma unroll
              for (int d = 0; d < 2; ++d) { unsigned t = 0u;
                  t = __builtin_amdgcn_cvt_scalef32_pk_fp4_f32(t, h[8 * d], h[8 * d + 1], 1.0f, 0); t = __builtin_amdgcn_cvt_scalef32_pk_fp4_f32(t, h[8 * d + 2], h[8 * d + 3], 1.0f, 1);
                  t = __builtin_amdgcn_cvt_scalef32_pk_fp4_f32(t, h[8 * d + 4], h[8 * d + 5], 1.0f, 2); t = __builtin_amdgcn_cvt_scalef32_pk_fp4_f32(t, h[8 * d + 6], h[8 * d + 7], 1.0f, 3);
                  w[d] = t; }
              *(LAS v2u*)(wl + P1_HQ + 512 * part + 8 * lane) = (v2u){w[0], w[1]};
              if (part < 5) {
#pragma unroll
                  for (int d = 0; d < 2; ++d) {
                      const f32x2 q0 = __builtin_amdgcn_cvt_scalef32_pk_f32_fp4(w[d], 1.0f, 0), q1 = __builtin_amdgcn_cvt_scalef32_pk_f32_fp4(w[d], 1.0f, 1);
                      const f32x2 q2 = __builtin_amdgcn_cvt_scalef32_pk_f32_fp4(w[d], 1.0f, 2), q3 = __builtin_amdgcn_cvt_scalef32_pk_f32_fp4(w[d], 1.0f, 3);
                      h[8 * d] = (h[8 * d] - q0[0]) * 4.f; h[8 * d + 1] = (h[8 * d + 1] - q0[1]) * 4.f; h[8 * d + 2] = (h[8 * d + 2] - q1[0]) * 4.f; h[8 * d + 3] = (h[8 * d + 3] - q1[1]) * 4.f;
                      h[8 * d + 4] = (h[8 * d + 4] - q2[0]) * 4.f; h[8 * d + 5] = (h[8 * d + 5] - q2[1]) * 4.f; h[8 * d + 6] = (h[8 * d + 6] - q3[0]) * 4.f; h[8 * d + 7] = (h[8 * d + 7] - q3[1]) * 4.f; } } } }
        const float gwtA = GWT[(size_t)r * 128 + lane], gwtB = GWT[(size_t)r * 128 + 64 + lane];
        const float suA = SUi[eidA], suB = SUi[eidB], svA = SVi[eidA], svB = SVi[eidB];
        const int rin = ri + NGW; const bool more = rin < nrows; const int rn = map_row(more ? rin : ri, lat_only);
        hn0 = *(const v4u*)(HB + (size_t)rn * D + 16 * lane); hn1 = *(const v4u*)(HB + (size_t)rn * D + 16 * lane + 8);
        eidAn = EID[(size_t)rn * 128 + lane]; eidBn = EID[(size_t)rn * 128 + 64 + lane];
        LDS_FENCE();
        v4u bw[8];
#pragma unroll
        for (int c = 0; c < 8; ++c) bw[c] = *(LAS const v4u*)(wl + boff + 16 * c);
#pragma unroll 1
        for (int G = 0; G < 8; ++G) {
            if (G < 7 || more) asm volatile("s_waitcnt vmcnt(8)" ::: "memory"); else asm volatile("s_waitcnt vmcnt(0)" ::: "memory");
            const unsigned bufo = (G & 1) ? (unsigned)P1_BUF : 0u;
            v4u aw[8];
#pragma unroll
            for (int c = 0; c < 8; ++c) aw[c] = *(LAS const v4u*)(wl + bufo + aoff + 16 * c);
            asm volatile("s_waitcnt lgkmcnt(0)" ::: "memory");
            { const int srcsel = G < 2 ? eidA : (G < 6 ? eidB : eidAn); const int base = 16 * ((G + 2) & 3);
              if (G < 6 || more) { if (G & 1) P1_DMA(srcsel, base, P1_BUF); else P1_DMA(srcsel, base, 0); } }
            f32x4 acc = (f32x4){0.f, 0.f, 0.f, 0.f};
#pragma unroll
            for (int c = 0; c < 8; ++c) {
                const v8i A = (v8i){(int)aw[c].x, (int)aw[c].y, (int)aw[c].z, (int)aw[c].w, 0, 0, 0, 0};
                const v8i Bv = (v8i){(int)bw[c].x, (int)bw[c].y, (int)bw[c].z, (int)bw[c].w, 0, 0, 0, 0};
                acc = __builtin_amdgcn_mfma_scale_f32_16x16x128_f8f6f4(A, Bv, acc, 4, 4, 0, 0, 0, 0); }
            f32x4 dv;
#pragma unroll
            for (int k = 0; k < 4; ++k) dv[k] = gsum16(acc[k] * wn);
            if (n == 0) { LAS float* dp = dots + 16 * G + p1_exp(4 * g); dp[0] = dv[0]; dp[2] = dv[1]; dp[4] = dv[2]; dp[6] = dv[3]; }
        }
        LDS_FENCE();
        { const float dot = dots[lane] * suA; COEF[(size_t)r * 128 + lane] = gwtA * 0.5f * dot * (1.f + erff(dot * 0.70710678118f)) * svA; }
        { const float dot = dots[64 + lane] * suB; COEF[(size_t)r * 128 + 64 + lane] = gwtB * 0.5f * dot * (1.f + erff(dot * 0.70710678118f)) * svB; }
    }
#undef P1_DMA
}
constexpr int P2_CPART = 16384, P2_CSTAGE = P2_CPART + 256, P2_FSTAGE = P2_CSTAGE + 512;
typedef int v2i __attribute__((ext_vector_type(2)));
template <bool USE_PEER>
__device__ __forceinline__ void peer_expert(const float* COEF, const int* EID, const unsigned char* V4,
                                            float* lat, float* ctx, const float* mod, const float* lnw, const float* lnb, LAS unsigned char* lds, int wave, int gw, int NGW, int lane, int dry, bool lat_only) {
    LAS unsigned char* wl = lds + wave * P1_WAVE_LDS;
    LAS float* cstage = (LAS float*)(wl + P2_CSTAGE); LAS float* fstage = (LAS float*)(wl + P2_FSTAGE);
    const int c = lane & 15, kb = lane >> 4, drow = lane >> 3, dpos = lane & 7, fk = (c >> 1) & 7;
    const unsigned trbase = (unsigned)((32 * kb + c) * 128);
    const int nrows = lat_only ? NB * SEQ : TT;
    int ri = gw;
    if (ri >= nrows) return;
    unsigned roff[16];
#define P2_ROFF(row_) do { _Pragma("unroll") for (int i_ = 0; i_ < 16; ++i_) roff[i_] = (unsigned)EID[(size_t)(row_) * 128 + 8 * i_ + drow] * 512u + 16u * (unsigned)(dpos ^ ((4 * i_ + (drow >> 1)) & 7)); } while (0)
    P2_ROFF(map_row(ri, lat_only));
#define P2_DMA(cqo_) do { _Pragma("unroll") for (int i_ = 0; i_ < 16; ++i_) \
        __builtin_amdgcn_global_load_lds((const unsigned*)(V4 + (size_t)(roff[i_] + (cqo_))), (LAS unsigned*)(wl + 1024 * i_), 16, 0, 0); } while (0)
    if (USE_PEER) P2_DMA(0u);
    for (; ri < nrows; ri += NGW) {
        const int r = map_row(ri, lat_only);
        const int b = r / PB, p = r - b * PB; float* xr = srow(lat, ctx, r); const float* mr = mod + (size_t)(p < LC ? 8 : b) * 6144;
        float f[16];
#pragma unroll
        for (int i = 0; i < 16; ++i) f[i] = 0.f;
        if (USE_PEER) {
        const int rin = ri + NGW; const bool more = rin < nrows; const int rn = map_row(more ? rin : ri, lat_only);
        const float cA = COEF[(size_t)r * 128 + lane], cB = COEF[(size_t)r * 128 + 64 + lane];
        float cm = fmaxf(fabsf(cA), fabsf(cB));
        cm = fmaxf(cm, dppmov_f<0xB1>(cm)); cm = fmaxf(cm, dppmov_f<0x4E>(cm)); cm = fmaxf(cm, dppmov_f<0x141>(cm)); cm = fmaxf(cm, dppmov_f<0x128>(cm)); cm = fmaxf(cm, __shfl_xor(cm, 16)); cm = fmaxf(cm, __shfl_xor(cm, 32));
        const float sc = cm > 0.f ? 6.0f / cm : 1.f, isc = cm > 0.f ? cm * (1.f / 6.0f) : 1.f;
        cstage[lane] = cA * sc; cstage[64 + lane] = cB * sc;
        LDS_FENCE();
        if (lane < 16) {
            float h[8]; { const f32x4 x0 = *(LAS const f32x4*)(cstage + 8 * lane), x1 = *(LAS const f32x4*)(cstage + 8 * lane + 4); h[0] = x0[0]; h[1] = x0[1]; h[2] = x0[2]; h[3] = x0[3]; h[4] = x1[0]; h[5] = x1[1]; h[6] = x1[2]; h[7] = x1[3]; }
#pragma unroll
            for (int part = 0; part < 4; ++part) {
                unsigned t = 0u;
                t = __builtin_amdgcn_cvt_scalef32_pk_fp4_f32(t, h[0], h[1], 1.0f, 0); t = __builtin_amdgcn_cvt_scalef32_pk_fp4_f32(t, h[2], h[3], 1.0f, 1);
                t = __builtin_amdgcn_cvt_scalef32_pk_fp4_f32(t, h[4], h[5], 1.0f, 2); t = __builtin_amdgcn_cvt_scalef32_pk_fp4_f32(t, h[6], h[7], 1.0f, 3);
                *(LAS unsigned*)(wl + P2_CPART + 64 * part + 4 * lane) = t;
                if (part < 3) { const f32x2 q0 = __builtin_amdgcn_cvt_scalef32_pk_f32_fp4(t, 1.0f, 0), q1 = __builtin_amdgcn_cvt_scalef32_pk_f32_fp4(t, 1.0f, 1), q2 = __builtin_amdgcn_cvt_scalef32_pk_f32_fp4(t, 1.0f, 2), q3 = __builtin_amdgcn_cvt_scalef32_pk_f32_fp4(t, 1.0f, 3);
                    h[0] = (h[0] - q0[0]) * 4.f; h[1] = (h[1] - q0[1]) * 4.f; h[2] = (h[2] - q1[0]) * 4.f; h[3] = (h[3] - q1[1]) * 4.f; h[4] = (h[4] - q2[0]) * 4.f; h[5] = (h[5] - q2[1]) * 4.f; h[6] = (h[6] - q3[0]) * 4.f; h[7] = (h[7] - q3[1]) * 4.f; } } }
        LDS_FENCE();
        v4u aw = (v4u){0u, 0u, 0u, 0u};
        if (c < 4) aw = *(LAS const v4u*)(wl + P2_CPART + 64 * c + 16 * kb);
        const v8i A = (v8i){(int)aw.x, (int)aw.y, (int)aw.z, (int)aw.w, 0, 0, 0, 0};
#pragma unroll 1
        for (int cq = 0; cq < 4; ++cq) {
            asm volatile("s_waitcnt vmcnt(0)" ::: "memory");
#define P2_TILES(t0_) do { v2i r1[8], r2[8]; \
            _Pragma("unroll") for (int t = 0; t < 8; ++t) { const unsigned a = trbase + 16u * (unsigned)((((t0_) + t) >> 1) ^ fk) + 8u * (unsigned)(t & 1); \
                r1[t] = __builtin_amdgcn_ds_read_tr4_b64_v2i32((LAS v2i*)(wl + a)); r2[t] = __builtin_amdgcn_ds_read_tr4_b64_v2i32((LAS v2i*)(wl + a + 2048)); } \
            if ((t0_) == 8) { asm volatile("s_waitcnt lgkmcnt(0)" ::: "memory");     \
                if (cq < 3) { P2_DMA(128u * (unsigned)(cq + 1)); if (cq == 2 && more) P2_ROFF(rn); } else if (more) P2_DMA(0u); } \
            _Pragma("unroll") for (int t = 0; t < 8; ++t) { \
                const v8i Bv = (v8i){r1[t].x, r1[t].y, r2[t].x, r2[t].y, 0, 0, 0, 0}; \
                const f32x4 d = __builtin_amdgcn_mfma_scale_f32_16x16x128_f8f6f4(A, Bv, (f32x4){0.f, 0.f, 0.f, 0.f}, 4, 4, 0, 0, 0, 0); \
                const float fv = (d[0] + 0.25f * d[1] + 0.0625f * d[2] + 0.015625f * d[3]) * isc; \
                if (kb == 0) fstage[16 * ((t0_) + t) + c] = fv; } } while (0)
            P2_TILES(0); P2_TILES(8);
#undef P2_TILES
            LDS_FENCE();
            const f32x4 fq = *(LAS const f32x4*)(fstage + 4 * lane);
            if (cq == 0) { f[0] = fq[0]; f[1] = fq[1]; f[2] = fq[2]; f[3] = fq[3]; } else if (cq == 1) { f[4] = fq[0]; f[5] = fq[1]; f[6] = fq[2]; f[7] = fq[3]; }
            else if (cq == 2) { f[8] = fq[0]; f[9] = fq[1]; f[10] = fq[2]; f[11] = fq[3]; } else { f[12] = fq[0]; f[13] = fq[1]; f[14] = fq[2]; f[15] = fq[3]; }
        }
        }
        float v[16]; float s = 0.f;
#pragma unroll
        for (int q = 0; q < 4; ++q) { const int cc = 256 * q + 4 * lane; const f32x4 x1 = *(const f32x4*)(xr + cc), g2 = *(const f32x4*)(mr + 5120 + cc);
#pragma unroll
            for (int i = 0; i < 4; ++i) { v[4 * q + i] = DN_ALPHA * x1[i] + g2[i] * f[4 * q + i]; s += v[4 * q + i]; } }
        const float mean = wave_sum(s) * (1.f / D); float s2 = 0.f;
#pragma unroll
        for (int i = 0; i < 16; ++i) { v[i] -= mean; s2 += v[i] * v[i]; }
        const float rstd = 1.f / sqrtf(wave_sum(s2) * (1.f / D) + LN_EPS);
#pragma unroll
        for (int q = 0; q < 4; ++q) { const int cc = 256 * q + 4 * lane; const f32x4 w = *(const f32x4*)(lnw + cc), bb2 = *(const f32x4*)(lnb + cc); f32x4 o;
#pragma unroll
            for (int i = 0; i < 4; ++i) o[i] = v[4 * q + i] * rstd * w[i] + bb2[i];
            if (!dry) *(f32x4*)(xr + cc) = o; }
    }
#undef P2_DMA
#undef P2_ROFF
}

__device__ __forceinline__ bf16* od_row_base(unsigned char* ws, int dir, int b) {
    if (dir == 0) return (bf16*)(ws + WS_ST) + (size_t)b * SEQ * 1024;
    return b < 7 ? (bf16*)(ws + WS_ST + 64 * MiB) + (size_t)b * SEQ * 1024 : (bf16*)(ws + WS_XC);
}
__device__ __forceinline__ void gla_fused_scan(const bf16* P, const bf16* QKR, unsigned char* ws, LAS unsigned char* lds, int vcu, int G, int wave, int lane, int tid, int dry) {
    const float* ET = (const float*)(ws + WS_ET);
    LAS bf16* Qt = (LAS bf16*)lds;
    LAS bf16* Kt = (LAS bf16*)(lds + 34816);
    LAS bf16* Vt = (LAS bf16*)(lds + 69632);
    LAS bf16* SL = (LAS bf16*)(lds + 88064);
    LAS bf16* Pw = (LAS bf16*)(lds + 122880 + wave * 2304);
    const int g = lane >> 4, c16 = lane & 15, mt = wave & 3, cw = wave >> 2;
    for (int item = vcu; item < 256; item += G) {
        const int dir = item >> 7, b = (item >> 4) & 7, h = (item >> 2) & 3, eb = item & 3;
        const bf16* qsrc = dir == 0 ? P + h * 128 : QKR + h * 128; const int qld = dir == 0 ? N_C : 1024;
        const bf16* vsrc = P + 1024 + h * 256 + 64 * eb;
        const float* etp = ET + ((size_t)((dir * 8 + b) * 4 + h) * NCH) * 128 + 16 * wave + c16;
        bf16* odb = od_row_base(ws, dir, b) + h * 256 + 64 * eb;
        f32x4 acc[4];
#pragma unroll
        for (int et = 0; et < 4; ++et) acc[et] = (f32x4){0.f, 0.f, 0.f, 0.f};
        v4u qreg[2][2], kreg[2][2], vreg[2]; float etn[2];
#define GLA_JOF(sc_) (dir == 0 ? (sc_) : ((sc_) < 4 ? 3 - (sc_) : 71 - (sc_)))
#define GLA_PREFETCH(sc0_) do { _Pragma("unroll") for (int u = 0; u < 2; ++u) { const int jj = GLA_JOF((sc0_) + u); const int row0 = b * PB + jj * 64; \
            _Pragma("unroll") for (int i = 0; i < 2; ++i) { const int cidx = tid + 512 * i, rr = cidx >> 4, ch = cidx & 15; const bf16* sp = qsrc + (size_t)(row0 + rr) * qld + ch * 8; qreg[u][i] = *(const v4u*)sp; kreg[u][i] = *(const v4u*)(sp + 512); } \
            vreg[u] = *(const v4u*)(vsrc + (size_t)(row0 + (tid >> 3)) * N_C + (tid & 7) * 8); etn[u] = etp[(size_t)jj * 128]; } } while (0)
        GLA_PREFETCH(0);
        unsigned opk[8]; int ojc = -1;
#pragma unroll
        for (int i = 0; i < 8; ++i) opk[i] = 0u;
        for (int sc = 0; sc < NCH; sc += 2) {
            const int ja = GLA_JOF(sc), jb = GLA_JOF(sc + 1);
            __syncthreads();
            if (ojc >= 4 && !dry) {
#pragma unroll
                for (int nt = 0; nt < 4; ++nt) { bf16* orow = odb + (size_t)((ojc - 4) * 64 + 16 * mt + 4 * g) * 1024 + 16 * nt + c16;
#pragma unroll
                    for (int r = 0; r < 4; ++r) orow[(size_t)r * 1024] = (bf16)((opk[2 * nt + (r >> 1)] >> (16 * (r & 1))) & 0xffffu); } }
#pragma unroll
            for (int u = 0; u < 2; ++u) {
#pragma unroll
                for (int i = 0; i < 2; ++i) { const int cidx = tid + 512 * i, rr = cidx >> 4, ch = cidx & 15; *(LAS v4u*)(Qt + u * 8704 + rr * 136 + ch * 8) = qreg[u][i]; *(LAS v4u*)(Kt + u * 8704 + rr * 136 + ch * 8) = kreg[u][i]; }
                *(LAS v4u*)(Vt + u * 4608 + (tid >> 3) * 72 + (tid & 7) * 8) = vreg[u]; }
#pragma unroll
            for (int et = 0; et < 4; ++et)
#pragma unroll
                for (int r = 0; r < 4; ++r) SL[(16 * et + 4 * g + r) * 136 + 16 * wave + c16] = (bf16)f2bf(acc[et][r]);
            const float et_a = etn[0], et_b = etn[1];
            if (sc + 2 < NCH) GLA_PREFETCH(sc + 2);
            __syncthreads();
#pragma unroll
            for (int ks = 0; ks < 2; ++ks) { const bf16x8 kb = frag_tr(Kt, 136, 32 * ks, 16 * wave, lane);
#pragma unroll
                for (int et = 0; et < 4; ++et) acc[et] = mma(frag_tr(Vt, 72, 32 * ks, 16 * et, lane), kb, acc[et]); }
#pragma unroll
            for (int et = 0; et < 4; ++et) { acc[et] = acc[et] * et_a;
#pragma unroll
                for (int r = 0; r < 4; ++r) SL[8704 + (16 * et + 4 * g + r) * 136 + 16 * wave + c16] = (bf16)f2bf(acc[et][r]); }
            __syncthreads();
            const int jc = cw == 0 ? ja : jb;
            ojc = jc;
            if (jc >= 4) {
                const LAS bf16* Qc = Qt + cw * 8704; const LAS bf16* Kc = Kt + cw * 8704; const LAS bf16* Vc = Vt + cw * 4608; const LAS bf16* Sc = SL + cw * 8704;
                bf16x8 qf[4];
#pragma unroll
                for (int ks = 0; ks < 4; ++ks) qf[ks] = frag_row(Qc, 136, 16 * mt, 32 * ks, lane);
                bf16x8 pa[2];
                { f32x4 st[4];
#pragma unroll
                  for (int ns = 0; ns < 4; ++ns) { st[ns] = (f32x4){0.f, 0.f, 0.f, 0.f};
#pragma unroll
                      for (int ks = 0; ks < 4; ++ks) st[ns] = mma(frag_row(Kc, 136, 16 * ns, 32 * ks, lane), qf[ks], st[ns]);
#pragma unroll
                      for (int r = 0; r < 4; ++r) { const int sidx = 16 * ns + 4 * g + r, t = 16 * mt + c16; const bool ok = dir == 0 ? (sidx <= t) : (sidx >= t); st[ns][r] = ok ? st[ns][r] : 0.f; } }
#pragma unroll
                  for (int ks2 = 0; ks2 < 2; ++ks2) { const v4u wv = (v4u){pk2(st[2 * ks2][0], st[2 * ks2][1]), pk2(st[2 * ks2][2], st[2 * ks2][3]), pk2(st[2 * ks2 + 1][0], st[2 * ks2 + 1][1]), pk2(st[2 * ks2 + 1][2], st[2 * ks2 + 1][3])};
                      pa[ks2] = __builtin_bit_cast(bf16x8, wv); } }
#pragma unroll
                for (int nt = 0; nt < 4; ++nt) { f32x4 a = (f32x4){0.f, 0.f, 0.f, 0.f};
#pragma unroll
                    for (int ks = 0; ks < 4; ++ks) a = mma(qf[ks], frag_row(Sc, 136, 16 * nt, 32 * ks, lane), a);
                    a = mma(pa[0], frag_tr_perm(Vc, 72, 0, 16 * nt, lane), a); a = mma(pa[1], frag_tr_perm(Vc, 72, 32, 16 * nt, lane), a);
                    opk[2 * nt] = pk2(a[0], a[1]); opk[2 * nt + 1] = pk2(a[2], a[3]); }
                LDS_FENCE();
            }
#pragma unroll
            for (int ks = 0; ks < 2; ++ks) { const bf16x8 kb = frag_tr(Kt + 8704, 136, 32 * ks, 16 * wave, lane);
#pragma unroll
                for (int et = 0; et < 4; ++et) acc[et] = mma(frag_tr(Vt + 4608, 72, 32 * ks, 16 * et, lane), kb, acc[et]); }
#pragma unroll
            for (int et = 0; et < 4; ++et) acc[et] = acc[et] * et_b;
        }
        if (ojc >= 4 && !dry) {
#pragma unroll
            for (int nt = 0; nt < 4; ++nt) { bf16* orow = odb + (size_t)((ojc - 4) * 64 + 16 * mt + 4 * g) * 1024 + 16 * nt + c16;
#pragma unroll
                for (int r = 0; r < 4; ++r) orow[(size_t)r * 1024] = (bf16)((opk[2 * nt + (r >> 1)] >> (16 * (r & 1))) & 0xffffu); } }
#undef GLA_PREFETCH
#undef GLA_JOF
    }
}
__device__ __forceinline__ void gla_merge(bf16* P, const float* norm_w, unsigned char* ws, int gw, int NGW, int lane, int dry) {
    for (int i = gw; i < NB * SEQ; i += NGW) {
        const int b = i >> 12, lp = i & 4095; const size_t r = (size_t)b * PB + LC + lp;
        const bf16* of = od_row_base(ws, 0, b) + (size_t)lp * 1024 + 16 * lane; const bf16* orv = od_row_base(ws, 1, b) + (size_t)lp * 1024 + 16 * lane;
        bf16* grow = P + r * N_C + 2048 + 16 * lane;
        float x[16], y[16], gg[16];
        unpack8(*(const v4u*)of, x); unpack8(*(const v4u*)(of + 8), x + 8); unpack8(*(const v4u*)orv, y); unpack8(*(const v4u*)(orv + 8), y + 8);
        unpack8(*(const v4u*)grow, gg); unpack8(*(const v4u*)(grow + 8), gg + 8);
        float ss = 0.f;
#pragma unroll
        for (int k = 0; k < 16; ++k) { x[k] += y[k]; ss += x[k] * x[k]; }
        ss = gsum16(ss);
        const float rn = 1.f / sqrtf(ss * (1.f / 256.f) + LN_EPS);
        unsigned ow[8];
#pragma unroll
        for (int k = 0; k < 8; ++k) { const float4 dummy = make_float4(0.f, 0.f, 0.f, 0.f); (void)dummy;
            const float a = x[2 * k] * rn * norm_w[16 * lane + 2 * k] * siluf_(gg[2 * k]), c = x[2 * k + 1] * rn * norm_w[16 * lane + 2 * k + 1] * siluf_(gg[2 * k + 1]); ow[k] = pk2(a, c); }
        if (!dry) { v4u o0, o1; o0.x = ow[0]; o0.y = ow[1]; o0.z = ow[2]; o0.w = ow[3]; o1.x = ow[4]; o1.y = ow[5]; o1.z = ow[6]; o1.w = ow[7]; *(v4u*)grow = o0; *(v4u*)(grow + 8) = o1; }
    }
}

__device__ __forceinline__ void mlstm_fused_scan(const bf16* P, unsigned char* ws, LAS unsigned char* lds, int vcu, int G, int wave, int lane, int tid) {
    const float* BQ = (const float*)(ws + WS_BQ); const float* CQ = (const float*)(ws + WS_CQ); const float* EM = (const float*)(ws + WS_EM); const float* AI = (const float*)(ws + WS_AI);
    const float* AST = (const float*)(ws + WS_AST); const float* CL = (const float*)(ws + WS_CL);
    LAS bf16* Qt = (LAS bf16*)lds;
    LAS bf16* Kt = (LAS bf16*)(lds + 17408);
    LAS bf16* Vt = (LAS bf16*)(lds + 34816);
    LAS bf16* Vw = (LAS bf16*)(lds + 41984);
    LAS bf16* CT = (LAS bf16*)(lds + 49152);
    LAS bf16* Pw = (LAS bf16*)(lds + 62208 + wave * 2304);
    const int g = lane >> 4, c16 = lane & 15, mt = wave & 3, hf = wave >> 2;
    const int vrow = tid < 256 ? (tid >> 2) : ((tid - 256) & 63), vch = tid & 3;
    for (int item = vcu; item < 256; item += G) {
        const int dir = item >> 7, b = (item >> 4) & 7, h = (item >> 2) & 3, eb = item & 3;
        const int chain = dir * 32 + b * 4 + h;
        const bf16* qsrc = P + h * 128; const bf16* vsrc = P + 1024 + h * 128 + 32 * eb;
        bf16* odb = (bf16*)(ws + WS_ST) + (size_t)dir * TT * 512 + h * 128 + 32 * eb;
        f32x4 acc[3];
#pragma unroll
        for (int et = 0; et < 3; ++et) acc[et] = (f32x4){0.f, 0.f, 0.f, 0.f};
        v4u qreg[2], kreg[2], vreg; float bqr, cln, astn, cqn; f32x4 bqn[4], ain, emn;
        { const int j0 = dir == 0 ? 0 : 3; const int row0 = b * PB + j0 * 64; const size_t tb = (size_t)chain * PB + j0 * 64;
#pragma unroll
          for (int i = 0; i < 2; ++i) { const int cidx = tid + 512 * i, rr = cidx >> 4, ch = cidx & 15; const bf16* s = qsrc + (size_t)(row0 + rr) * N_AB + ch * 8; qreg[i] = *(const v4u*)s; kreg[i] = *(const v4u*)(s + 512); }
          vreg = *(const v4u*)(vsrc + (size_t)(row0 + vrow) * N_AB + vch * 8); bqr = BQ[tb + vrow]; cln = CL[chain * NCH + j0]; astn = AST[chain * NCH + j0];
#pragma unroll
          for (int k = 0; k < 4; ++k) bqn[k] = *(const f32x4*)(BQ + tb + 16 * k + 4 * g);
          cqn = CQ[tb + 16 * mt + c16]; ain = *(const f32x4*)(AI + tb + 16 * mt + 4 * g); emn = *(const f32x4*)(EM + tb + 16 * mt + 4 * g); }
        for (int sc = 0; sc < NCH; ++sc) {
            const int j = dir == 0 ? sc : (sc < 4 ? 3 - sc : 71 - sc);
            __syncthreads();
#pragma unroll
            for (int i = 0; i < 2; ++i) { const int cidx = tid + 512 * i, rr = cidx >> 4, ch = cidx & 15; *(LAS v4u*)(Qt + rr * 136 + ch * 8) = qreg[i]; *(LAS v4u*)(Kt + rr * 136 + ch * 8) = kreg[i]; }
            { const float wsv = __expf(bqr - cln);
              if (tid < 256) { const v4u raw = vreg; v4u o;
                  o.x = pk2(bflo(raw.x) * wsv, bfhi(raw.x) * wsv); o.y = pk2(bflo(raw.y) * wsv, bfhi(raw.y) * wsv); o.z = pk2(bflo(raw.z) * wsv, bfhi(raw.z) * wsv); o.w = pk2(bflo(raw.w) * wsv, bfhi(raw.w) * wsv);
                  *(LAS v4u*)(Vt + vrow * 56 + vch * 8) = raw; *(LAS v4u*)(Vw + vrow * 56 + vch * 8) = o;
              } else if (tid < 320) { v4u o; o.x = 0x3f80u; o.y = 0u; o.z = 0u; o.w = 0u; *(LAS v4u*)(Vt + vrow * 56 + 32) = o; o.x = f2bf(wsv); *(LAS v4u*)(Vw + vrow * 56 + 32) = o;
                  o.x = 0u; *(LAS v4u*)(Vt + vrow * 56 + 40) = o; *(LAS v4u*)(Vw + vrow * 56 + 40) = o; } }
#pragma unroll
            for (int et = 0; et < 3; ++et)
#pragma unroll
                for (int r = 0; r < 4; ++r) CT[(16 * et + 4 * g + r) * 136 + 16 * wave + c16] = (bf16)f2bf(acc[et][r]);
            const float ast = astn, cqt = cqn; f32x4 bq[4]; const f32x4 ai = ain, em = emn;
#pragma unroll
            for (int k = 0; k < 4; ++k) bq[k] = bqn[k];
            if (sc + 1 < NCH) { const int sn = sc + 1; const int jn = dir == 0 ? sn : (sn < 4 ? 3 - sn : 71 - sn); const int row0 = b * PB + jn * 64; const size_t tb = (size_t)chain * PB + jn * 64;
#pragma unroll
                for (int i = 0; i < 2; ++i) { const int cidx = tid + 512 * i, rr = cidx >> 4, ch = cidx & 15; const bf16* s = qsrc + (size_t)(row0 + rr) * N_AB + ch * 8; qreg[i] = *(const v4u*)s; kreg[i] = *(const v4u*)(s + 512); }
                vreg = *(const v4u*)(vsrc + (size_t)(row0 + vrow) * N_AB + vch * 8); bqr = BQ[tb + vrow]; cln = CL[chain * NCH + jn]; astn = AST[chain * NCH + jn];
#pragma unroll
                for (int k = 0; k < 4; ++k) bqn[k] = *(const f32x4*)(BQ + tb + 16 * k + 4 * g);
                cqn = CQ[tb + 16 * mt + c16]; ain = *(const f32x4*)(AI + tb + 16 * mt + 4 * g); emn = *(const f32x4*)(EM + tb + 16 * mt + 4 * g); }
            __syncthreads();
            bf16x8 qf[4];
#pragma unroll
            for (int ks = 0; ks < 4; ++ks) qf[ks] = frag_row(Qt, 136, 16 * mt, 32 * ks, lane);
            bf16x8 pa[2];
            { f32x4 st[4];
#pragma unroll
              for (int ns = 0; ns < 4; ++ns) { st[ns] = (f32x4){0.f, 0.f, 0.f, 0.f};
#pragma unroll
                  for (int ks = 0; ks < 4; ++ks) st[ns] = mma(frag_row(Kt, 136, 16 * ns, 32 * ks, lane), qf[ks], st[ns]);
#pragma unroll
                  for (int r = 0; r < 4; ++r) { const int sidx = 16 * ns + 4 * g + r, t = 16 * mt + c16; const bool ok = dir == 0 ? (sidx <= t) : (sidx >= t);
                      st[ns][r] = ok ? st[ns][r] * __expf(bq[ns][r] - cqt) : 0.f; } }
#pragma unroll
              for (int ks2 = 0; ks2 < 2; ++ks2) { const v4u wv = (v4u){pk2(st[2 * ks2][0], st[2 * ks2][1]), pk2(st[2 * ks2][2], st[2 * ks2][3]), pk2(st[2 * ks2 + 1][0], st[2 * ks2 + 1][1]), pk2(st[2 * ks2 + 1][2], st[2 * ks2 + 1][3])};
                  pa[ks2] = __builtin_bit_cast(bf16x8, wv); } }
            f32x4 av, ad;
            { f32x4 a = (f32x4){0.f, 0.f, 0.f, 0.f}, d = (f32x4){0.f, 0.f, 0.f, 0.f};
#pragma unroll
              for (int ks = 0; ks < 4; ++ks) { a = mma(qf[ks], frag_row(CT, 136, 16 * hf, 32 * ks, lane), a); d = mma(qf[ks], frag_row(CT, 136, 32, 32 * ks, lane), d); }
#pragma unroll
              for (int r = 0; r < 4; ++r) { a[r] *= ai[r]; d[r] *= ai[r]; }
#pragma unroll
              for (int ks = 0; ks < 2; ++ks) { a = mma(pa[ks], frag_tr_perm(Vt, 56, 32 * ks, 16 * hf, lane), a); d = mma(pa[ks], frag_tr_perm(Vt, 56, 32 * ks, 32, lane), d); }
              av = a; ad = d; }
            { bf16* orow = odb + (size_t)(b * PB + j * 64 + 16 * mt + 4 * g) * 512 + 16 * hf + c16;
#pragma unroll
              for (int r = 0; r < 4; ++r) { const float den = __shfl(ad[r], lane & 48); orow[(size_t)r * 512] = (bf16)f2bf(av[r] / fmaxf(fabsf(den), em[r])); } }
#pragma unroll
            for (int et = 0; et < 3; ++et) acc[et] = acc[et] * ast;
#pragma unroll
            for (int ks = 0; ks < 2; ++ks) { const bf16x8 kb = frag_tr(Kt, 136, 32 * ks, 16 * wave, lane);
#pragma unroll
                for (int et = 0; et < 3; ++et) acc[et] = mma(frag_tr(Vw, 56, 32 * ks, 16 * et, lane), kb, acc[et]); }
        }
    }
}
__device__ __forceinline__ void mlstm_merge(const bf16* P, bf16* CAT, const float* norm_w, unsigned char* ws, int gw, int NGW, int lane) {
    const bf16* OD = (const bf16*)(ws + WS_ST);
    for (int r = gw; r < TT; r += NGW) {
        float x[8], y[8], og[8];
        unpack8(*(const v4u*)(OD + (size_t)r * 512 + 8 * lane), x); unpack8(*(const v4u*)(OD + (size_t)TT * 512 + (size_t)r * 512 + 8 * lane), y);
        unpack8(*(const v4u*)(P + (size_t)r * N_AB + 1536 + 8 * lane), og);
        float ss = 0.f;
#pragma unroll
        for (int k = 0; k < 8; ++k) { x[k] += y[k]; ss += x[k] * x[k]; }
        ss = gsum16(ss);
        const float rn = 1.f / sqrtf(ss * (1.f / 128.f) + LN_EPS);
        unsigned ow[4];
#pragma unroll
        for (int k = 0; k < 4; ++k) ow[k] = pk2(x[2 * k] * rn * norm_w[8 * lane + 2 * k] * sigmoidf_(og[2 * k]), x[2 * k + 1] * rn * norm_w[8 * lane + 2 * k + 1] * sigmoidf_(og[2 * k + 1]));
        v4u o; o.x = ow[0]; o.y = ow[1]; o.z = ow[2]; o.w = ow[3]; *(v4u*)(CAT + (size_t)r * D + 8 * lane) = o;
    }
}

#ifndef PHMASK
#define PHMASK 0xffffffffu
#endif
#define PH(k) ((PHMASK >> (k)) & 1u)
#ifndef REPMASK
#define REPMASK 0u
#endif
#define REPS(k) (1 + (int)((REPMASK >> (k)) & 1u))
#if REPMASK
#define DRYV(k) ({ int d_ = (rep_ + 1 < REPS(k)) ? 1 : 0; asm volatile("" : "+s"(d_)); d_; })
#else
#define DRYV(k) 0
#endif
#ifndef DBG_LEVEL
#define DBG_LEVEL 3
#endif
typedef const __attribute__((address_space(4))) Args* KArgsP;
__device__ __forceinline__ KArgsP kargs() { KArgsP p = (KArgsP)__builtin_amdgcn_kernarg_segment_ptr(); asm volatile("" : "+s"(p)); return p; }
#define WSP(off) (ws + (off))
__global__ void __launch_bounds__(512, 2) fwd_megakernel(Args A_unused) {
    extern __shared__ __attribute__((aligned(16))) unsigned char lds_raw[];
    LAS unsigned char* lds = (LAS unsigned char*)lds_raw;
    const int tid0 = threadIdx.x;
    const int G = gridDim.x; const int bx = blockIdx.x; const int vcu = (G % 8 == 0) ? (bx % 8) * (G / 8) + bx / 8 : bx;
    const int NGW = G * 8;
    volatile LAS unsigned* MISC = (volatile LAS unsigned*)(lds + MISC_OFF);
    if (tid0 < 16) MISC[tid0] = 0u;
    __syncthreads();
    XcdBarrier bar;
    { KArgsP ap = kargs(); bar = xcd_barrier_post((unsigned*)(ap->ws + WS_CTL) + 1024, MISC + 8); }
#define GRID_BAR() xcd_barrier(bar)
#define PROLOG KArgsP ap = kargs(); unsigned char* ws = ap->ws; (void)ws; int tid = tid0; asm volatile("" : "+v"(tid)); const int lane = tid & 63, wave = __builtin_amdgcn_readfirstlane(tid >> 6), gw = vcu * 8 + wave; (void)lane; (void)wave; (void)gw;

    if (PH(0)) for (int rep_ = 0; rep_ < REPS(0); ++rep_) { int tid = tid0; asm volatile("" : "+v"(tid)); const int lane = tid & 63, wave = __builtin_amdgcn_readfirstlane(tid >> 6); Args A; { KArgsP ap = kargs();
#pragma unroll
        for (int i = 0; i < 22; ++i) A.in[i] = ap->in[i];
        A.out = ap->out; A.ws = ap->ws; }
        p0_prologue(A, lds, vcu, G, wave, lane, tid); }
    GRID_BAR();

    if (PH(1)) for (int rep_ = 0; rep_ < REPS(1); ++rep_) { PROLOG h_phase<16>(ap->in[I_X], ap->in[I_CTX], (const float*)WSP(WS_MOD), (bf16*)WSP(WS_HB), (const float*)WSP(WS_WG), (float*)WSP(WS_GL), lds, vcu, G, wave, lane, tid); }
    GRID_BAR();
    if (PH(2)) for (int rep_ = 0; rep_ < REPS(2); ++rep_) { PROLOG pg8::Gemm g{(const bf16*)WSP(WS_HB), (const bf16*)WSP(WS_WAB), TT, N_AB, 1024, 1024, 1024}; pg8::StaticOrder S; S.init(TT, N_AB, G, bx);
      pg8::EpiBf16 E{(bf16*)WSP(WS_P), N_AB}; pg8::gemm_phase<pg8::EpiBf16, pg8::StaticOrder>(lds, g, S, E, tid); }
    GRID_BAR();
#if DBG_LEVEL >= 2
    if (PH(3)) for (int rep_ = 0; rep_ < REPS(3); ++rep_) { PROLOG mlstm_gate_scan((const float*)WSP(WS_GL), ap->in[I_ABGB], ws, gw, NGW, lane); }
    if (PH(4)) for (int rep_ = 0; rep_ < REPS(4); ++rep_) { PROLOG attn_phase((const bf16*)WSP(WS_P), (bf16*)WSP(WS_HB), ap->in[I_ABSINK], (const float*)WSP(WS_ROPE), lds, (unsigned*)WSP(WS_CTL) + 6144 + 64 * rep_, vcu, G, wave, lane, tid); }
    GRID_BAR();
    if (PH(5)) for (int rep_ = 0; rep_ < REPS(5); ++rep_) { PROLOG mlstm_fused_scan((const bf16*)WSP(WS_P), ws, lds, vcu, G, wave, lane, tid); }
    GRID_BAR();
    if (PH(6)) for (int rep_ = 0; rep_ < REPS(6); ++rep_) { PROLOG mlstm_merge((const bf16*)WSP(WS_P), (bf16*)WSP(WS_HB), ap->in[I_ABNW], ws, gw, NGW, lane); }
    GRID_BAR();
#endif
    if (PH(7)) for (int rep_ = 0; rep_ < REPS(7); ++rep_) { PROLOG pg8::Gemm g{(const bf16*)WSP(WS_HB), (const bf16*)WSP(WS_WABO), TT, 1024, 1024, 1024, 1024}; pg8::StaticOrder S; S.init(TT, 1024, G, bx);
      pg8::EpiBf16 E{(bf16*)WSP(WS_P), 1024}; pg8::gemm_phase<pg8::EpiBf16, pg8::StaticOrder>(lds, g, S, E, tid); }
    GRID_BAR();
    if (PH(8)) for (int rep_ = 0; rep_ < REPS(8); ++rep_) { PROLOG ln_phase(ap->in[I_X], ap->in[I_CTX], ap->out, (float*)WSP(WS_XC), (const bf16*)WSP(WS_P), (const float*)WSP(WS_MOD), ap->in[I_LNW], ap->in[I_LNB], (bf16*)WSP(WS_HB), gw, NGW, lane, DRYV(8), false); }
    GRID_BAR();
#if DBG_LEVEL >= 3
    if (PH(9)) for (int rep_ = 0; rep_ < REPS(9); ++rep_) { PROLOG pg8::Gemm g{(const bf16*)WSP(WS_HB), (const bf16*)WSP(WS_WQ0), TT, 2048, 1024, 1024, 1024}; pg8::StaticOrder S; S.init(TT, 2048, G, bx);
      pg8::EpiBf16 E{(bf16*)WSP(WS_P), 2048}; pg8::gemm_phase<pg8::EpiBf16, pg8::StaticOrder>(lds, g, S, E, tid); }
    GRID_BAR();
    if (PH(10)) for (int rep_ = 0; rep_ < REPS(10); ++rep_) { PROLOG peer_route((const bf16*)WSP(WS_P), (const bf16*)WSP(WS_KEYS), (int*)WSP(WS_ST), (float*)WSP(WS_ST + 17 * MiB), gw, NGW, lane, false); }
    GRID_BAR();
#endif
    if (PH(11)) for (int rep_ = 0; rep_ < REPS(22); ++rep_) { PROLOG peer_pass1((const bf16*)WSP(WS_HB), (const int*)WSP(WS_ST), (const float*)WSP(WS_ST + 17 * MiB), WSP(WS_U), (const float*)WSP(WS_SCL), (const float*)WSP(WS_SCL) + 2 * NEXP, (float*)WSP(WS_ST + 34 * MiB), lds, wave, gw, NGW, lane, false); }
    if (PH(11)) for (int rep_ = 0; rep_ < REPS(11); ++rep_) { PROLOG peer_expert<(DBG_LEVEL >= 3)>((const float*)WSP(WS_ST + 34 * MiB), (const int*)WSP(WS_ST), WSP(WS_V),
        ap->out, (float*)WSP(WS_XC), (const float*)WSP(WS_MOD), ap->in[I_LNW] + 1024, ap->in[I_LNB] + 1024, lds, wave, gw, NGW, lane, DRYV(11), false); }
    GRID_BAR();

    if (PH(12)) for (int rep_ = 0; rep_ < REPS(12); ++rep_) { PROLOG h_phase<32>(ap->out, (const float*)WSP(WS_XC), (const float*)WSP(WS_MOD) + 9 * 6144, (bf16*)WSP(WS_HB), (const float*)WSP(WS_WLOW), (float*)WSP(WS_GL), lds, vcu, G, wave, lane, tid);
 }
    GRID_BAR();
    if (PH(13)) for (int rep_ = 0; rep_ < REPS(13); ++rep_) { PROLOG pg8::Gemm g{(const bf16*)WSP(WS_HB), (const bf16*)WSP(WS_WC), TT, N_C, 1024, 1024, 1024}; pg8::StaticOrder S; S.init(TT, N_C, G, bx);
      pg8::EpiBf16 E{(bf16*)WSP(WS_P), N_C}; pg8::gemm_phase<pg8::EpiBf16, pg8::StaticOrder>(lds, g, S, E, tid); }
    GRID_BAR();
#if DBG_LEVEL >= 2
    if (PH(14)) for (int rep_ = 0; rep_ < REPS(14); ++rep_) { PROLOG gla_prep((bf16*)WSP(WS_P), (bf16*)WSP(WS_HB), (const float*)WSP(WS_GL), ap->in[I_GGUP], ap->in[I_GGB], ws, lds, vcu, G, tid, DRYV(14)); }
    GRID_BAR();
    if (PH(15)) for (int rep_ = 0; rep_ < REPS(15); ++rep_) { PROLOG gla_fused_scan((const bf16*)WSP(WS_P), (const bf16*)WSP(WS_HB), ws, lds, vcu, G, wave, lane, tid, DRYV(15)); }
    GRID_BAR();
    if (PH(16)) for (int rep_ = 0; rep_ < REPS(16); ++rep_) { PROLOG gla_merge((bf16*)WSP(WS_P), ap->in[I_GNW], ws, gw, NGW, lane, DRYV(16)); }
    GRID_BAR();
#endif
    if (PH(17)) for (int rep_ = 0; rep_ < REPS(17); ++rep_) { PROLOG pg8::Gemm g{(const bf16*)WSP(WS_P) + 2048, (const bf16*)WSP(WS_WCO), TT, 1024, 1024, N_C, 1024}; pg8::LatOrder S; S.init(NB * SEQ, 1024, G, bx);
      pg8::EpiBf16 E{(bf16*)WSP(WS_HB), 1024}; pg8::gemm_phase<pg8::EpiBf16, pg8::LatOrder>(lds, g, S, E, tid); }
    GRID_BAR();
    if (PH(18)) for (int rep_ = 0; rep_ < REPS(18); ++rep_) { PROLOG ln_phase(ap->out, (const float*)WSP(WS_XC), ap->out, (float*)WSP(WS_XC), (const bf16*)WSP(WS_HB), (const float*)WSP(WS_MOD) + 9 * 6144, ap->in[I_LNW] + 2048, ap->in[I_LNB] + 2048, (bf16*)WSP(WS_HB), gw, NGW, lane, DRYV(18), true); }
    GRID_BAR();
#if DBG_LEVEL >= 3
    if (PH(19)) for (int rep_ = 0; rep_ < REPS(19); ++rep_) { PROLOG pg8::Gemm g{(const bf16*)WSP(WS_HB), (const bf16*)WSP(WS_WQ1), TT, 2048, 1024, 1024, 1024}; pg8::LatOrder S; S.init(NB * SEQ, 2048, G, bx);
      pg8::EpiBf16 E{(bf16*)WSP(WS_P), 2048}; pg8::gemm_phase<pg8::EpiBf16, pg8::LatOrder>(lds, g, S, E, tid); }
    GRID_BAR();
    if (PH(20)) for (int rep_ = 0; rep_ < REPS(20); ++rep_) { PROLOG peer_route((const bf16*)WSP(WS_P), (const bf16*)WSP(WS_KEYS) + (size_t)8 * 2 * 128 * 128, (int*)WSP(WS_ST), (float*)WSP(WS_ST + 17 * MiB), gw, NGW, lane, true); }
    GRID_BAR();
#endif
    if (PH(21)) for (int rep_ = 0; rep_ < REPS(22); ++rep_) { PROLOG peer_pass1((const bf16*)WSP(WS_HB), (const int*)WSP(WS_ST), (const float*)WSP(WS_ST + 17 * MiB), WSP(WS_U) + (size_t)NEXP * 512, (const float*)WSP(WS_SCL) + NEXP, (const float*)WSP(WS_SCL) + 3 * NEXP, (float*)WSP(WS_ST + 34 * MiB), lds, wave, gw, NGW, lane, true); }
    if (PH(21)) for (int rep_ = 0; rep_ < REPS(21); ++rep_) { PROLOG peer_expert<(DBG_LEVEL >= 3)>((const float*)WSP(WS_ST + 34 * MiB), (const int*)WSP(WS_ST), WSP(WS_V) + (size_t)NEXP * 512,
        ap->out, (float*)WSP(WS_XC), (const float*)WSP(WS_MOD) + 9 * 6144, ap->in[I_LNW] + 3072, ap->in[I_LNB] + 3072, lds, wave, gw, NGW, lane, DRYV(21), true); }
}

extern "C" void kernel_launch(void* const* d_in, const int* in_sizes, int n_in, void* d_out, int out_size, void* d_ws, size_t ws_size, hipStream_t stream) {
    static int grid = 0;
    if (grid == 0) {
        if (n_in != 22 || out_size != NB * SEQ * D || ws_size < 512 * MiB) { fprintf(stderr, "kernel_launch: unexpected shapes: n_in %d out %d ws %zu (need %zu)\n", n_in, out_size, ws_size, (size_t)WS_END); grid = -1; return; }
        int dev = 0, cus = 0, per_cu = 0;
        if (hipGetDevice(&dev) != hipSuccess || hipDeviceGetAttribute(&cus, hipDeviceAttributeMultiprocessorCount, dev) != hipSuccess) { grid = -1; return; }
        if (hipFuncSetAttribute((const void*)fwd_megakernel, hipFuncAttributeMaxDynamicSharedMemorySize, LDS_BYTES) != hipSuccess) { fprintf(stderr, "kernel_launch: hipFuncSetAttribute failed\n"); grid = -1; return; }
        if (hipOccupancyMaxActiveBlocksPerMultiprocessor(&per_cu, (const void*)fwd_megakernel, 512, LDS_BYTES) != hipSuccess || per_cu < 1) { fprintf(stderr, "kernel_launch: occupancy query says %d blocks per CU\n", per_cu); }
        (void)hipGetLastError();
        grid = cus;
        fprintf(stderr, "kernel_launch: grid %d, per_cu %d, ws %zu\n", grid, per_cu, ws_size);
    }
    if (grid < 0) return;
    if (hipMemsetAsync((char*)d_ws + WS_CTL, 0, CTL_ZERO_BYTES, stream) != hipSuccess) return;
    Args a{};
    for (int i = 0; i < 22; ++i) a.in[i] = (const float*)d_in[i];
    a.out = (float*)d_out; a.ws = (unsigned char*)d_ws;
    hipLaunchKernelGGL(fwd_megakernel, dim3(grid), dim3(512), LDS_BYTES, stream, a);
}
```

Measured before the change: 3.073 ms.

## Double-buffer attention K/V, use exp2 softmax, restructure LN and GEMM phases

Several unrelated changes land together. Attention K/V staging is double-buffered in LDS, dropping one barrier per tile, and softmax switches to exp2 with log2e folded into the query weight scale and the sink; output rescaling is skipped when no lane's max changed. bf16 packing now uses the hardware convert. The LayerNorm phase caches modulation and LN weights in registers and works on contiguous row ranges, and the out-projection GEMM is split into latent and context parts so latent LN can start without a full barrier between them. The mLSTM gate scan gets deeper prefetch, peer_route gains an LDS-based signature, and norm weights are hoisted, at the cost of more LDS use and more complex code.

Result: faster. 2.825 ms (-8.0%).

```diff
diff --git a/kernel.hip b/kernel.hip
--- a/kernel.hip
+++ b/kernel.hip
@@ -48,8 +48,9 @@
 constexpr int LDS_BYTES = 163840;
 constexpr int MISC_OFF = LDS_BYTES - 64;
 
-__device__ __forceinline__ unsigned f2bf(float f) { unsigned u = __builtin_bit_cast(unsigned, f); return (u + 0x7fffu + ((u >> 16) & 1u)) >> 16; }
-__device__ __forceinline__ unsigned pk2(float lo, float hi) { return f2bf(lo) | (f2bf(hi) << 16); }
+typedef __bf16 hwbf2 __attribute__((ext_vector_type(2)));
+__device__ __forceinline__ unsigned pk2(float lo, float hi) { const f32x2 v = {lo, hi}; const hwbf2 r = __builtin_convertvector(v, hwbf2); return __builtin_bit_cast(unsigned, r); }
+__device__ __forceinline__ unsigned f2bf(float f) { return pk2(f, f) & 0xffffu; }
 __device__ __forceinline__ float bflo(unsigned w) { return __builtin_bit_cast(float, w << 16); }
 __device__ __forceinline__ float bfhi(unsigned w) { return __builtin_bit_cast(float, w & 0xffff0000u); }
 __device__ __forceinline__ float bf2f(bf16 b) { return __builtin_bit_cast(float, (unsigned)b << 16); }
@@ -93,6 +94,9 @@
 
 struct LatOrder : StaticOrder {
     __host__ __device__ bool next(int i, Unit& u) const { if (!StaticOrder::next(i, u)) return false; u.pm = (u.pm >> 4) * 17 + 1 + (u.pm & 15); return true; }
+};
+struct CtxOrder : StaticOrder {
+    __host__ __device__ bool next(int i, Unit& u) const { if (i != 0 || c >= 32) return false; u.pm = (c >> 2) * 17; u.pn = c & 3; return true; }
 };
 __device__ __forceinline__ unsigned cvt_pk_bf16(float lo, float hi) { unsigned r; asm volatile("v_cvt_pk_bf16_f32 %0, %1, %2" : "=v"(r) : "v"(lo), "v"(hi)); return r; }
 struct EpiBf16 {
@@ -387,7 +391,7 @@
         float acc[9];
 #pragma unroll
         for (int r = 0; r < 9; ++r) acc[r] = 0.f;
-#pragma unroll 8
+#pragma unroll 32
         for (int k = 0; k < 128; ++k) { const float w = wm[(size_t)k * 6144];
 #pragma unroll
             for (int r = 0; r < 9; ++r) acc[r] += sil[r * 1024 + 128 * wave + k] * w; }
@@ -408,7 +412,7 @@
     for (int it = gw; it < NITEMS; it += NGW) {
         int r = it;
         if (r < I_AB1) { p0_transpose_item(A.in[I_ABWIN], 1024, 2832, 0, 2048, (bf16*)(ws + WS_WAB), 0, scr, r, lane, 512, 1024, rs128, 0, 0, 1.f); continue; } r -= I_AB1;
-        if (r < I_AB2) { p0_transpose_item(A.in[I_ABWIN], 1024, 2832, 2064, 768, (bf16*)(ws + WS_WAB), 2048, scr, r, lane, 2048, 2560, 0.125f, 0, 0, 1.f); continue; } r -= I_AB2;
+        if (r < I_AB2) { p0_transpose_item(A.in[I_ABWIN], 1024, 2832, 2064, 768, (bf16*)(ws + WS_WAB), 2048, scr, r, lane, 2048, 2560, 0.125f * 1.44269504089f, 0, 0, 1.f); continue; }     r -= I_AB2;
         if (r < I_ABO) { p0_transpose_item(A.in[I_ABWOUT], 1024, 1024, 0, 1024, (bf16*)(ws + WS_WABO), 0, scr, r, lane, 0, 0, 1.f, 0, 0, 1.f); continue; } r -= I_ABO;
         if (r < I_C1) { p0_transpose_item(A.in[I_GWIN], 1024, 3104, 0, 3072, (bf16*)(ws + WS_WC), 0, scr, r, lane, 0, 512, rs128, 0, 0, 1.f); continue; } r -= I_C1;
         if (r < I_CO) { p0_transpose_item(A.in[I_GWOUT], 1024, 1024, 0, 1024, (bf16*)(ws + WS_WCO), 0, scr, r, lane, 0, 0, 1.f, 0, 0, 1.f); continue; } r -= I_CO;
@@ -478,10 +482,10 @@
     }
 }
 
-__device__ __forceinline__ void ln_row(const float* sr, float* xr, const bf16* yrow, const float* mr, const float* lnw, const float* lnb, bf16* hrow, int lane, int dry, bool active) {
+__device__ __forceinline__ void ln_row(const float* sr, float* xr, const bf16* yrow, const f32x4* g1v, const f32x4* shv, const f32x4* scv, const f32x4* lw, const f32x4* lb, bf16* hrow, int lane, int dry, bool active) {
     f32x4 v[4]; float s = 0.f;
 #pragma unroll
-    for (int j = 0; j < 4; ++j) { const int c = 4 * lane + 256 * j; const f32x4 x = *(const f32x4*)(sr + c), g1 = *(const f32x4*)(mr + 2048 + c); const v2u yw = *(const v2u*)(yrow + c);
+    for (int j = 0; j < 4; ++j) { const int c = 4 * lane + 256 * j; const f32x4 x = *(const f32x4*)(sr + c), g1 = g1v[j]; const v2u yw = *(const v2u*)(yrow + c);
         v[j][0] = DN_ALPHA * x[0] + g1[0] * bflo(yw.x); v[j][1] = DN_ALPHA * x[1] + g1[1] * bfhi(yw.x); v[j][2] = DN_ALPHA * x[2] + g1[2] * bflo(yw.y); v[j][3] = DN_ALPHA * x[3] + g1[3] * bfhi(yw.y);
         s += (v[j][0] + v[j][1]) + (v[j][2] + v[j][3]); }
     const float mean = wave_sum(s) * (1.f / D); float s2 = 0.f;
@@ -490,19 +494,31 @@
     const float rstd = 1.f / sqrtf(wave_sum(s2) * (1.f / D) + LN_EPS);
     if (active) {
 #pragma unroll
-    for (int j = 0; j < 4; ++j) { const int c = 4 * lane + 256 * j; const f32x4 w = *(const f32x4*)(lnw + c), bb = *(const f32x4*)(lnb + c);
+    for (int j = 0; j < 4; ++j) { const int c = 4 * lane + 256 * j; const f32x4 w = lw[j], bb = lb[j];
         const f32x4 x1 = v[j] * rstd * w + bb; if (!dry) *(f32x4*)(xr + c) = x1;
-        const f32x4 sh = *(const f32x4*)(mr + 3072 + c), sc = *(const f32x4*)(mr + 4096 + c); const f32x4 hp = x1 * (sc + 1.0f) + sh;
+        const f32x4 hp = x1 * (scv[j] + 1.0f) + shv[j];
         v2u o; o.x = pk2(hp[0], hp[1]); o.y = pk2(hp[2], hp[3]); if (!dry) *(v2u*)(hrow + c) = o; }
     }
 }
-__device__ __forceinline__ void ln_phase(const float* slat, const float* sctx, float* lat, float* ctx, const bf16* Y, const float* mod, const float* lnw, const float* lnb, bf16* HB, int gw, int NGW, int lane, int dry, bool lat_only) {
-    const int nrows = lat_only ? NB * SEQ : TT;
-    for (int i0 = gw; i0 < nrows; i0 += 2 * NGW) {
-        const int i1 = i0 + NGW; const bool has1 = i1 < nrows; const int r0 = map_row(i0, lat_only), r1c = map_row(has1 ? i1 : i0, lat_only);
-        const int b0 = r0 / PB, p0 = r0 - b0 * PB, b1 = r1c / PB, p1 = r1c - b1 * PB;
-        ln_row(srow_c(slat, sctx, r0), srow(lat, ctx, r0), Y + (size_t)r0 * D, mod + (size_t)(p0 < LC ? 8 : b0) * 6144, lnw, lnb, HB + (size_t)r0 * D, lane, dry, true);
-        ln_row(srow_c(slat, sctx, r1c), srow(lat, ctx, r1c), Y + (size_t)r1c * D, mod + (size_t)(p1 < LC ? 8 : b1) * 6144, lnw, lnb, HB + (size_t)r1c * D, lane, dry, has1);
+__device__ __forceinline__ int map_row3(int i, int mode) { return mode == 1 ? (i >> 12) * 4352 + 256 + (i & 4095) : mode == 2 ? (i >> 8) * 4352 + (i & 255) : i; }
+__device__ __forceinline__ void ln_phase(const float* slat, const float* sctx, float* lat, float* ctx, const bf16* Y, const float* mod, const float* lnw, const float* lnb, bf16* HB, int gw, int NGW, int lane, int dry, int lat_only, int ibeg = -1, int iend = 0) {
+    const int nrows = lat_only == 1 ? NB * SEQ : lat_only == 2 ? NB * LC : TT;
+    if (ibeg < 0) { const int rpw = (nrows + NGW - 1) / NGW; ibeg = gw * rpw; iend = ibeg + rpw < nrows ? ibeg + rpw : nrows; }
+    f32x4 lw[4], lb[4], g1v[4], shv[4], scv[4];
+#pragma unroll
+    for (int j = 0; j < 4; ++j) { lw[j] = *(const f32x4*)(lnw + 4 * lane + 256 * j); lb[j] = *(const f32x4*)(lnb + 4 * lane + 256 * j); g1v[j] = shv[j] = scv[j] = (f32x4){0.f, 0.f, 0.f, 0.f}; }
+    int mcur = -1;
+    for (int i0 = ibeg; i0 < iend; ) {
+        const int r0 = map_row3(i0, lat_only), b0 = r0 / PB, p0 = r0 - b0 * PB, m0 = p0 < LC ? 8 : b0;
+        int r1c = r0; bool has1 = false;
+        if (i0 + 1 < iend) { const int r1 = map_row3(i0 + 1, lat_only), b1 = r1 / PB, p1 = r1 - b1 * PB; if ((p1 < LC ? 8 : b1) == m0) { has1 = true; r1c = r1; } }
+        if (m0 != mcur) { const float* mr = mod + (size_t)m0 * 6144;
+#pragma unroll
+            for (int j = 0; j < 4; ++j) { const int c = 4 * lane + 256 * j; g1v[j] = *(const f32x4*)(mr + 2048 + c); shv[j] = *(const f32x4*)(mr + 3072 + c); scv[j] = *(const f32x4*)(mr + 4096 + c); }
+            mcur = m0; }
+        ln_row(srow_c(slat, sctx, r0), srow(lat, ctx, r0), Y + (size_t)r0 * D, g1v, shv, scv, lw, lb, HB + (size_t)r0 * D, lane, dry, true);
+        ln_row(srow_c(slat, sctx, r1c), srow(lat, ctx, r1c), Y + (size_t)r1c * D, g1v, shv, scv, lw, lb, HB + (size_t)r1c * D, lane, dry, has1);
+        i0 += has1 ? 2 : 1;
     }
 }
 
@@ -515,8 +531,6 @@
     return (bf16x8){lo[0], lo[1], lo[2], lo[3], hi[0], hi[1], hi[2], hi[3]};
 }
 __device__ __forceinline__ void attn_phase(const bf16* P, bf16* CAT, const float* sink, const float* ropetab, LAS unsigned char* lds, unsigned* qctr, int vcu, int G, int wave, int lane, int tid) {
-    LAS bf16* Kt = (LAS bf16*)lds;
-    LAS bf16* Vt = (LAS bf16*)(lds + 9216);
     LAS bf16* Qw = (LAS bf16*)(lds + 18432 + wave * 4608);
     const int g = lane >> 4, c16 = lane & 15;
     volatile LAS int* qslot = (volatile LAS int*)(lds + MISC_OFF) + 12;
@@ -549,7 +563,7 @@
             for (int ks = 0; ks < 2; ++ks) qf[mt][ks] = frag_row(Qw, AT_LD, 16 * mt, 32 * ks, lane);
         LDS_FENCE();
         f32x4 o[2][4]; float mrun[2], lrun[2];
-        const float sk = sink[head];
+        const float sk = sink[head] * 1.44269504089f;
 #pragma unroll
         for (int qt = 0; qt < 2; ++qt) { mrun[qt] = sk; lrun[qt] = 1.f; }
 #pragma unroll
@@ -562,23 +576,26 @@
 #pragma unroll
         for (int i = 0; i < 4; ++i) trope[i] = (f32x2){1.f, 0.f};
         v4u kraw = *(const v4u*)(P + (size_t)(b * PB + srr) * N_AB + 2560 + hk * 64 + sch * 8), vraw = *(const v4u*)(P + (size_t)(b * PB + srr) * N_AB + 2688 + hk * 64 + sch * 8);
+#define AT_NEXT(k_) ({ int n_ = (k_) + 1; while (n_ < nkt && n_ >= 4 && ((nb * 64 - 128 + 64 * (n_ - 4)) < 0 || (nb * 64 - 128 + 64 * (n_ - 4)) >= SEQ)) ++n_; n_; })
+#define AT_STAGE(kk_, bo_) do { v4u o_ = kraw; \
+            if ((kk_) >= 4) { const unsigned wv_[4] = {kraw.x, kraw.y, kraw.z, kraw.w}; unsigned ov_[4]; \
+                _Pragma("unroll") for (int i = 0; i < 4; ++i) { const float x1 = bflo(wv_[i]), x2 = bfhi(wv_[i]), c = trope[i][0], sn = trope[i][1]; ov_[i] = pk2(x1 * c - x2 * sn, x1 * sn + x2 * c); } \
+                o_.x = ov_[0]; o_.y = ov_[1]; o_.z = ov_[2]; o_.w = ov_[3]; } \
+            *(LAS v4u*)(lds + (bo_) + (srr * AT_LD + sch * 8) * 2) = o_; *(LAS v4u*)(lds + (bo_) + 9216 + (srr * AT_LD + sch * 8) * 2) = vraw; } while (0)
+#define AT_FETCH(kk_) do { const int kpn_ = nb * 64 - 128 + 64 * ((kk_) - 4); const int krn_ = b * PB + ((kk_) < 4 ? 64 * (kk_) : LC + kpn_); \
+            kraw = *(const v4u*)(P + (size_t)(krn_ + srr) * N_AB + 2560 + hk * 64 + sch * 8); vraw = *(const v4u*)(P + (size_t)(krn_ + srr) * N_AB + 2688 + hk * 64 + sch * 8); \
+            if ((kk_) >= 4) { const int tl_ = kpn_ + srr; const int pos_ = (sch < 4) ? (tl_ >> 6) : (tl_ & 63); const f32x2* tb_ = (const f32x2*)(ropetab + (size_t)(pos_ * 16 + (sch & 3) * 4) * 2); \
+                _Pragma("unroll") for (int i = 0; i < 4; ++i) trope[i] = tb_[i]; } } while (0)
+        AT_STAGE(0, 0);
+        int kn = AT_NEXT(0);
+        if (kn < nkt) AT_FETCH(kn);
+        unsigned cur = 0u;
         while (kt < nkt) {
             const int kp0 = nb * 64 - 128 + 64 * (kt - 4);
-            int kn = kt + 1;
-            while (kn < nkt && kn >= 4 && ((nb * 64 - 128 + 64 * (kn - 4)) < 0 || (nb * 64 - 128 + 64 * (kn - 4)) >= SEQ)) ++kn;
             __syncthreads();
-            { v4u o = kraw;
-              if (kt >= 4) { const unsigned wv[4] = {kraw.x, kraw.y, kraw.z, kraw.w}; unsigned ov[4];
-#pragma unroll
-                  for (int i = 0; i < 4; ++i) { const float x1 = bflo(wv[i]), x2 = bfhi(wv[i]), c = trope[i][0], sn = trope[i][1]; ov[i] = pk2(x1 * c - x2 * sn, x1 * sn + x2 * c); }
-                  o.x = ov[0]; o.y = ov[1]; o.z = ov[2]; o.w = ov[3]; }
-              *(LAS v4u*)(Kt + srr * AT_LD + sch * 8) = o; *(LAS v4u*)(Vt + srr * AT_LD + sch * 8) = vraw; }
-            if (kn < nkt) { const int kpn = nb * 64 - 128 + 64 * (kn - 4); const int krn = b * PB + (kn < 4 ? 64 * kn : LC + kpn);
-                kraw = *(const v4u*)(P + (size_t)(krn + srr) * N_AB + 2560 + hk * 64 + sch * 8); vraw = *(const v4u*)(P + (size_t)(krn + srr) * N_AB + 2688 + hk * 64 + sch * 8);
-                if (kn >= 4) { const int tl = kpn + srr; const int pos = (sch < 4) ? (tl >> 6) : (tl & 63); const f32x2* tb = (const f32x2*)(ropetab + (size_t)(pos * 16 + (sch & 3) * 4) * 2);
-#pragma unroll
-                    for (int i = 0; i < 4; ++i) trope[i] = tb[i]; } }
-            __syncthreads();
+            const int kn2 = kn < nkt ? AT_NEXT(kn) : nkt;
+            if (kn < nkt) { AT_STAGE(kn, cur ? 0u : 55296u); if (kn2 < nkt) AT_FETCH(kn2); }
+            LAS bf16* Kt = (LAS bf16*)(lds + (cur ? 55296u : 0u)); LAS bf16* Vt = Kt + 4608;
             const bool need_mask = (kt == 4) || (kt == 8);
             bf16x8 kf[4][2];
 #pragma unroll
@@ -601,21 +618,22 @@
                 float mx = fmaxf(fmaxf(fmaxf(st[0][0], st[0][1]), fmaxf(st[0][2], st[0][3])), fmaxf(fmaxf(st[1][0], st[1][1]), fmaxf(st[1][2], st[1][3])));
                 mx = fmaxf(mx, fmaxf(fmaxf(fmaxf(st[2][0], st[2][1]), fmaxf(st[2][2], st[2][3])), fmaxf(fmaxf(st[3][0], st[3][1]), fmaxf(st[3][2], st[3][3]))));
                 mx = fmaxf(mx, __shfl_xor(mx, 16)); mx = fmaxf(mx, __shfl_xor(mx, 32));
-                const float mnew = fmaxf(mrun[qt], mx), alpha = __expf(mrun[qt] - mnew);
+                const float mnew = fmaxf(mrun[qt], mx), alpha = __builtin_amdgcn_exp2f(mrun[qt] - mnew);
                 float ps = 0.f;
 #pragma unroll
                 for (int km = 0; km < 4; ++km)
 #pragma unroll
-                    for (int r = 0; r < 4; ++r) { const float pv = __expf(st[km][r] - mnew); st[km][r] = pv; ps += pv; }
+                    for (int r = 0; r < 4; ++r) { const float pv = __builtin_amdgcn_exp2f(st[km][r] - mnew); st[km][r] = pv; ps += pv; }
                 ps += __shfl_xor(ps, 16); ps += __shfl_xor(ps, 32);
                 lrun[qt] = lrun[qt] * alpha + ps; mrun[qt] = mnew;
 #pragma unroll
                 for (int ks2 = 0; ks2 < 2; ++ks2) { const unsigned w0 = pk2(st[2 * ks2][0], st[2 * ks2][1]), w1 = pk2(st[2 * ks2][2], st[2 * ks2][3]), w2 = pk2(st[2 * ks2 + 1][0], st[2 * ks2 + 1][1]), w3 = pk2(st[2 * ks2 + 1][2], st[2 * ks2 + 1][3]);
                     const v4u wv = (v4u){w0, w1, w2, w3}; pa[qt][ks2] = __builtin_bit_cast(bf16x8, wv); }
+                if (__builtin_amdgcn_ballot_w64(alpha != 1.f) != 0ull) {
 #pragma unroll
                 for (int r = 0; r < 4; ++r) { const float ar = __shfl(alpha, (lane & 48) + 4 * g + r);
 #pragma unroll
-                    for (int nt = 0; nt < 4; ++nt) o[qt][nt][r] *= ar; }
+                    for (int nt = 0; nt < 4; ++nt) o[qt][nt][r] *= ar; } }
             }
 #pragma unroll
             for (int ks2 = 0; ks2 < 2; ++ks2) {
@@ -627,8 +645,11 @@
 #pragma unroll
                     for (int nt = 0; nt < 4; ++nt) o[qt][nt] = mma(pa[qt][ks2], vf[nt], o[qt][nt]); }
             LDS_FENCE();
-            kt = kn;
+            kt = kn; kn = kn2; cur ^= 1u;
         }
+#undef AT_NEXT
+#undef AT_STAGE
+#undef AT_FETCH
 #pragma unroll
         for (int qt = 0; qt < 2; ++qt)
 #pragma unroll
@@ -658,23 +679,30 @@
         const int dir = chain >> 5, b = (chain >> 2) & 7, h = chain & 3;
         const float bi = gate_b[dir * 8 + h], bfg = gate_b[dir * 8 + 4 + h];
         float m_st = 0.f;
-        float gi_n, gf_n;
-        { const int j0 = dir == 0 ? 0 : 3; const int p0 = j0 * 64 + (dir == 0 ? lane : 63 - lane); const float* gr = GL + (size_t)(b * PB + p0) * 16 + dir * 8; gi_n = gr[h]; gf_n = gr[4 + h]; }
-        for (int sc = 0; sc < NCH; ++sc) {
-            const int j = dir == 0 ? sc : (sc < 4 ? 3 - sc : 71 - sc);
-            const int p = j * 64 + (dir == 0 ? lane : 63 - lane);
-            const float li = gi_n + bi, lf = logsigmoidf_(gf_n + bfg);
-            if (sc + 1 < NCH) { const int sn = sc + 1; const int jn = dir == 0 ? sn : (sn < 4 ? 3 - sn : 71 - sn); const int pn = jn * 64 + (dir == 0 ? lane : 63 - lane);
-                const float* gr = GL + (size_t)(b * PB + pn) * 16 + dir * 8; gi_n = gr[h]; gf_n = gr[4 + h]; }
-            const float cum = wave_prefix_sum(lf);
-            const float bb = li - cum; const float pm = wave_prefix_max(bb);
-            const float c = fmaxf(m_st, pm);
-            const size_t ti = (size_t)chain * PB + p;
-            BQ[ti] = bb; CQ[ti] = c; EM[ti] = __expf(-(cum + c)); AI[ti] = __expf(m_st - c);
-            const float cl = __builtin_bit_cast(float, __builtin_amdgcn_readlane(__builtin_bit_cast(int, c), 63)), tot = __builtin_bit_cast(float, __builtin_amdgcn_readlane(__builtin_bit_cast(int, cum), 63));
-            if (lane == 0) { CL[chain * NCH + j] = cl; AST[chain * NCH + j] = __expf(m_st - cl); }
-            m_st = tot + cl;
+        float gi_q[4], gf_q[4];
+#define MGS_LOAD(sn_, k_) do { const int jn_ = dir == 0 ? (sn_) : ((sn_) < 4 ? 3 - (sn_) : 71 - (sn_)); const int pn_ = jn_ * 64 + (dir == 0 ? lane : 63 - lane); \
+            const float* gr_ = GL + (size_t)(b * PB + pn_) * 16 + dir * 8; gi_q[k_] = gr_[h]; gf_q[k_] = gr_[4 + h]; } while (0)
+        MGS_LOAD(0, 0); MGS_LOAD(1, 1); MGS_LOAD(2, 2); MGS_LOAD(3, 3);
+#pragma unroll 1
+        for (int sc4 = 0; sc4 < NCH; sc4 += 4) {
+#pragma unroll
+            for (int k = 0; k < 4; ++k) {
+                const int sc = sc4 + k;
+                const int j = dir == 0 ? sc : (sc < 4 ? 3 - sc : 71 - sc);
+                const int p = j * 64 + (dir == 0 ? lane : 63 - lane);
+                const float li = gi_q[k] + bi, lf = logsigmoidf_(gf_q[k] + bfg);
+                if (sc + 4 < NCH) MGS_LOAD(sc + 4, k);
+                const float cum = wave_prefix_sum(lf);
+                const float bb = li - cum; const float pm = wave_prefix_max(bb);
+                const float c = fmaxf(m_st, pm);
+                const size_t ti = (size_t)chain * PB + p;
+                BQ[ti] = bb; CQ[ti] = c; EM[ti] = __expf(-(cum + c)); AI[ti] = __expf(m_st - c);
+                const float cl = __builtin_bit_cast(float, __builtin_amdgcn_readlane(__builtin_bit_cast(int, c), 63)), tot = __builtin_bit_cast(float, __builtin_amdgcn_readlane(__builtin_bit_cast(int, cum), 63));
+                if (lane == 0) { CL[chain * NCH + j] = cl; AST[chain * NCH + j] = __expf(m_st - cl); }
+                m_st = tot + cl;
+            }
         }
+#undef MGS_LOAD
     }
 }
 
@@ -689,6 +717,9 @@
     LAS float* LA = (LAS float*)(lds + 40960);
     LAS float* HT = (LAS float*)(lds + 106496);
     const int dc = tid & 255, dir = dc >> 7, ch = dc & 127, half = tid >> 8;
+    float gu[16], gb = 0.f; int hcur = -1;
+#pragma unroll
+    for (int k = 0; k < 16; ++k) gu[k] = 0.f;
     for (int item = vcu; item < NB * NCH * 4; item += G) {
         const int b = item / (NCH * 4), j = (item >> 2) % NCH, h = item & 3;
         const int row0 = b * PB + j * 64, c = h * 128 + ch;
@@ -697,10 +728,10 @@
 #pragma unroll
         for (int i = 0; i < 2; ++i) { const int cidx = tid + 512 * i, rr = cidx >> 4, c8 = cidx & 15; const bf16* src = P + (size_t)(row0 + rr) * N_C + h * 128 + c8 * 8;
             *(LAS v4u*)(qs + rr * 128 + c8 * 8) = *(const v4u*)src; *(LAS v4u*)(ks + rr * 128 + c8 * 8) = *(const v4u*)(src + 512); }
-        float gu[16];
-#pragma unroll
-        for (int k = 0; k < 16; ++k) gu[k] = gate_up[(size_t)(dir * 16 + k) * 512 + c];
-        const float gb = gate_b[dir * 512 + c];
+        if (h != hcur) {
+#pragma unroll
+            for (int k = 0; k < 16; ++k) gu[k] = gate_up[(size_t)(dir * 16 + k) * 512 + c];
+            gb = gate_b[dir * 512 + c]; hcur = h; }
         __syncthreads();
         float hsum = 0.f;
 #pragma unroll 4
@@ -733,12 +764,19 @@
     x += __builtin_bit_cast(float, dppmov_u<0xB1>(__builtin_bit_cast(unsigned, x))); x += __builtin_bit_cast(float, dppmov_u<0x4E>(__builtin_bit_cast(unsigned, x)));
     x += __builtin_bit_cast(float, dppmov_u<0x141>(__builtin_bit_cast(unsigned, x))); x += __builtin_bit_cast(float, dppmov_u<0x128>(__builtin_bit_cast(unsigned, x))); return x; }
 #define CSWAP(a, b) do { const unsigned hi_ = (a) > (b) ? (a) : (b), lo_ = (a) > (b) ? (b) : (a); (a) = hi_; (b) = lo_; } while (0)
-__device__ __forceinline__ void peer_route(const bf16* Q, const bf16* KEYS, int* EID, float* GWT, int gw, int NGW, int lane, bool lat_only) {
+__device__ __forceinline__ void peer_route(const bf16* Q, const bf16* KEYS, int* EID, float* GWT, LAS unsigned char* lds, int vcu, int G, int wave, int tid, int lane, bool lat_only) {
     const int g = lane >> 4, c16 = lane & 15, gbase = lane & 48;
-    const int nwi = (lat_only ? NB * SEQ / 16 : TT / 16) * 8;
+    const int head = vcu & 7, ntb = lat_only ? NB * SEQ / 16 : TT / 16, cgrp = G >> 3;
+    { const v4u* ksrc = (const v4u*)(KEYS + (size_t)head * 2 * 128 * 128);
+#pragma unroll
+      for (int i = 0; i < 8; ++i) *(LAS v4u*)(lds + (size_t)(tid + 512 * i) * 16) = ksrc[tid + 512 * i];
+      __syncthreads(); }
+    LAS unsigned* wk = (LAS unsigned*)(lds + 65536 + wave * 9216) + lane;
+#pragma unroll
+    for (int r = 0; r < 4; ++r) wk[(r * 9 + 8) * 64] = 0u;
     const unsigned tw = (c16 == 0 ? 0x03020100u : (c16 == 1 ? 0x07060504u : (c16 == 2 ? 0x0b0a0908u : (c16 == 3 ? 0x0f0e0d0cu : (c16 == 4 ? 0x13121110u : (c16 == 5 ? 0x17161514u : (c16 == 6 ? 0x23222120u : (c16 == 7 ? 0x32313024u : (c16 == 8 ? 0x42414033u : (c16 == 9 ? 0x61605150u : (c16 == 10 ? 0x90807170u : (c16 == 11 ? 0xd0c0b0a0u : (c16 == 12 ? 0xfffff0e0u : 0xffffffffu)))))))))))));
-    for (int wi = gw; wi < nwi; wi += NGW) {
-        const int t0 = map_row((wi >> 3) * 16, lat_only), head = wi & 7;
+    for (int tb = (vcu >> 3) + cgrp * wave; tb < ntb; tb += cgrp * 8) {
+        const int t0 = map_row(tb * 16, lat_only);
         unsigned tops[2][4];
 #pragma unroll
         for (int p = 0; p < 2; ++p) {
@@ -746,12 +784,13 @@
             bf16x8 qf[4];
 #pragma unroll
             for (int ks = 0; ks < 4; ++ks) qf[ks] = *(const bf16x8*)(qrow + 32 * ks);
-            const bf16* kb = KEYS + (size_t)(head * 2 + p) * 128 * 128 + 8 * lane;
+            unsigned kbo = (unsigned)(p * 32768 + 16 * lane); asm volatile("" : "+v"(kbo));
+            LAS const unsigned char* kb = lds + kbo;
             unsigned key[8][4];
 #pragma unroll
             for (int nt = 0; nt < 8; ++nt) { f32x4 s = (f32x4){0.f, 0.f, 0.f, 0.f};
 #pragma unroll
-                for (int ks = 0; ks < 4; ++ks) s = mma(qf[ks], *(const bf16x8*)(kb + (nt * 4 + ks) * 512), s);
+                for (int ks = 0; ks < 4; ++ks) s = mma(qf[ks], *(LAS const bf16x8*)(kb + (nt * 4 + ks) * 1024), s);
 #pragma unroll
                 for (int r = 0; r < 4; ++r) key[nt][r] = (f2sort(s[r]) & ~127u) | (unsigned)(127 - (16 * nt + c16)); }
             unsigned kk[4][8];
@@ -762,14 +801,17 @@
                 CSWAP(kk[r][0], kk[r][1]); CSWAP(kk[r][2], kk[r][3]); CSWAP(kk[r][4], kk[r][5]); CSWAP(kk[r][6], kk[r][7]); CSWAP(kk[r][0], kk[r][2]); CSWAP(kk[r][1], kk[r][3]); CSWAP(kk[r][4], kk[r][6]); CSWAP(kk[r][5], kk[r][7]);
                 CSWAP(kk[r][1], kk[r][2]); CSWAP(kk[r][5], kk[r][6]); CSWAP(kk[r][0], kk[r][4]); CSWAP(kk[r][1], kk[r][5]); CSWAP(kk[r][2], kk[r][6]); CSWAP(kk[r][3], kk[r][7]); CSWAP(kk[r][2], kk[r][4]); CSWAP(kk[r][3], kk[r][5]);
                 CSWAP(kk[r][1], kk[r][2]); CSWAP(kk[r][3], kk[r][4]); CSWAP(kk[r][5], kk[r][6]); }
-            unsigned tt[4] = {0u, 0u, 0u, 0u};
+            unsigned tt[4] = {0u, 0u, 0u, 0u}, hd[4]; int cnt[4];
+#pragma unroll
+            for (int r = 0; r < 4; ++r) { hd[r] = kk[r][0]; cnt[r] = 0;
+#pragma unroll
+                for (int q = 0; q < 8; ++q) wk[(r * 9 + q) * 64] = kk[r][q]; }
+            LDS_FENCE();
 #pragma unroll 2
             for (int rd = 0; rd < 16; ++rd) {
 #pragma unroll
-                for (int r = 0; r < 4; ++r) { const unsigned m = gmax16(kk[r][0]); const bool w = (kk[r][0] == m);
-#pragma unroll
-                    for (int q = 0; q < 7; ++q) kk[r][q] = w ? kk[r][q + 1] : kk[r][q];
-                    kk[r][7] = w ? 0u : kk[r][7];
+                for (int r = 0; r < 4; ++r) { const unsigned m = gmax16(hd[r]); cnt[r] += (hd[r] == m) ? 1 : 0;
+                    hd[r] = wk[(r * 9 + cnt[r]) * 64];
                     tt[r] = (c16 == rd) ? m : tt[r]; } }
 #pragma unroll
             for (int r = 0; r < 4; ++r) tops[p][r] = tt[r];
@@ -782,11 +824,18 @@
                 const float a = sort2f((unsigned)__shfl((int)tops[0][r], gbase + ii) & ~127u), bq = sort2f((unsigned)__shfl((int)tops[1][r], gbase + jj) & ~127u);
                 kq[r][sl] = byte == 255u ? 0u : ((f2sort(a + bq) & ~255u) | (unsigned)((15 - ii) << 4) | (unsigned)(15 - jj)); }
             CSWAP(kq[r][0], kq[r][1]); CSWAP(kq[r][2], kq[r][3]); CSWAP(kq[r][0], kq[r][2]); CSWAP(kq[r][1], kq[r][3]); CSWAP(kq[r][1], kq[r][2]); }
+        unsigned hq[4]; int cq4[4];
+#pragma unroll
+        for (int r = 0; r < 4; ++r) { hq[r] = kq[r][0]; cq4[r] = 0;
+#pragma unroll
+            for (int sl = 0; sl < 4; ++sl) wk[(r * 9 + sl) * 64] = kq[r][sl];
+            wk[(r * 9 + 4) * 64] = 0u; }
+        LDS_FENCE();
 #pragma unroll 2
         for (int rd = 0; rd < 16; ++rd) {
 #pragma unroll
-            for (int r = 0; r < 4; ++r) { const unsigned m = gmax16(kq[r][0]); const bool w = (kq[r][0] == m);
-                kq[r][0] = w ? kq[r][1] : kq[r][0]; kq[r][1] = w ? kq[r][2] : kq[r][1]; kq[r][2] = w ? kq[r][3] : kq[r][2]; kq[r][3] = w ? 0u : kq[r][3];
+            for (int r = 0; r < 4; ++r) { const unsigned m = gmax16(hq[r]); cq4[r] += (hq[r] == m) ? 1 : 0;
+                hq[r] = wk[(r * 9 + cq4[r]) * 64];
                 res[r] = (c16 == rd) ? m : res[r]; } }
 #pragma unroll
         for (int r = 0; r < 4; ++r) {
@@ -879,23 +928,24 @@
     }
 #undef P1_DMA
 }
-constexpr int P2_CPART = 16384, P2_CSTAGE = P2_CPART + 256, P2_FSTAGE = P2_CSTAGE + 512;
+constexpr int P2_INSTR = 1040, P2_CPART = 16 * P2_INSTR, P2_CSTAGE = P2_CPART + 256, P2_FSTAGE = P2_CSTAGE + 512;
 typedef int v2i __attribute__((ext_vector_type(2)));
 template <bool USE_PEER>
-__device__ __forceinline__ void peer_expert(const float* COEF, const int* EID, const unsigned char* V4,
-                                            float* lat, float* ctx, const float* mod, const float* lnw, const float* lnb, LAS unsigned char* lds, int wave, int gw, int NGW, int lane, int dry, bool lat_only) {
+__device__ __forceinline__ void peer_expert_tail(const float* COEF, const int* EID, const unsigned char* V4,
+                                            float* lat, float* ctx, const float* mod, const float* lnw, const float* lnb, LAS unsigned char* lds, int wave, int gw, int NGW, int lane, int dry, bool lat_only, int k0) {
     LAS unsigned char* wl = lds + wave * P1_WAVE_LDS;
     LAS float* cstage = (LAS float*)(wl + P2_CSTAGE); LAS float* fstage = (LAS float*)(wl + P2_FSTAGE);
-    const int c = lane & 15, kb = lane >> 4, drow = lane >> 3, dpos = lane & 7, fk = (c >> 1) & 7;
-    const unsigned trbase = (unsigned)((32 * kb + c) * 128);
+    const int c = lane & 15, kb = lane >> 4, drow = lane >> 3, dpos = lane & 7;
+    const unsigned trbase = (unsigned)(c * P2_INSTR + 256 * kb);
+    LAS float* fdst = kb == 0 ? fstage + c : (LAS float*)(wl + P2_FSTAGE + 1024) + lane;
     const int nrows = lat_only ? NB * SEQ : TT;
-    int ri = gw;
+    int ri = gw + k0 * NGW;
     if (ri >= nrows) return;
     unsigned roff[16];
-#define P2_ROFF(row_) do { _Pragma("unroll") for (int i_ = 0; i_ < 16; ++i_) roff[i_] = (unsigned)EID[(size_t)(row_) * 128 + 8 * i_ + drow] * 512u + 16u * (unsigned)(dpos ^ ((4 * i_ + (drow >> 1)) & 7)); } while (0)
+#define P2_ROFF(row_) do { _Pragma("unroll") for (int i_ = 0; i_ < 16; ++i_) roff[i_] = (unsigned)EID[(size_t)(row_) * 128 + 16 * drow + i_] * 512u + 16u * (unsigned)dpos; } while (0)
     P2_ROFF(map_row(ri, lat_only));
 #define P2_DMA(cqo_) do { _Pragma("unroll") for (int i_ = 0; i_ < 16; ++i_) \
-        __builtin_amdgcn_global_load_lds((const unsigned*)(V4 + (size_t)(roff[i_] + (cqo_))), (LAS unsigned*)(wl + 1024 * i_), 16, 0, 0); } while (0)
+        __builtin_amdgcn_global_load_lds((const unsigned*)(V4 + (size_t)(roff[i_] + (cqo_))), (LAS unsigned*)(wl + P2_INSTR * i_), 16, 0, 0); } while (0)
     if (USE_PEER) P2_DMA(0u);
     for (; ri < nrows; ri += NGW) {
         const int r = map_row(ri, lat_only);
@@ -929,15 +979,18 @@
         for (int cq = 0; cq < 4; ++cq) {
             asm volatile("s_waitcnt vmcnt(0)" ::: "memory");
 #define P2_TILES(t0_) do { v2i r1[8], r2[8]; \
-            _Pragma("unroll") for (int t = 0; t < 8; ++t) { const unsigned a = trbase + 16u * (unsigned)((((t0_) + t) >> 1) ^ fk) + 8u * (unsigned)(t & 1); \
-                r1[t] = __builtin_amdgcn_ds_read_tr4_b64_v2i32((LAS v2i*)(wl + a)); r2[t] = __builtin_amdgcn_ds_read_tr4_b64_v2i32((LAS v2i*)(wl + a + 2048)); } \
+            _Pragma("unroll") for (int t = 0; t < 8; ++t) { const unsigned a = trbase + 8u * (unsigned)((t0_) + t); \
+                r1[t] = __builtin_amdgcn_ds_read_tr4_b64_v2i32((LAS v2i*)(wl + a)); r2[t] = __builtin_amdgcn_ds_read_tr4_b64_v2i32((LAS v2i*)(wl + a + 128)); } \
             if ((t0_) == 8) { asm volatile("s_waitcnt lgkmcnt(0)" ::: "memory");     \
                 if (cq < 3) { P2_DMA(128u * (unsigned)(cq + 1)); if (cq == 2 && more) P2_ROFF(rn); } else if (more) P2_DMA(0u); } \
+            f32x4 dq[8]; \
             _Pragma("unroll") for (int t = 0; t < 8; ++t) { \
                 const v8i Bv = (v8i){r1[t].x, r1[t].y, r2[t].x, r2[t].y, 0, 0, 0, 0}; \
-                const f32x4 d = __builtin_amdgcn_mfma_scale_f32_16x16x128_f8f6f4(A, Bv, (f32x4){0.f, 0.f, 0.f, 0.f}, 4, 4, 0, 0, 0, 0); \
-                const float fv = (d[0] + 0.25f * d[1] + 0.0625f * d[2] + 0.015625f * d[3]) * isc; \
-                if (kb == 0) fstage[16 * ((t0_) + t) + c] = fv; } } while (0)
+                dq[t] = __builtin_amdgcn_mfma_scale_f32_16x16x128_f8f6f4(A, Bv, (f32x4){0.f, 0.f, 0.f, 0.f}, 4, 4, 0, 0, 0, 0); } \
+            __builtin_amdgcn_sched_barrier(0);     \
+            _Pragma("unroll") for (int t = 0; t < 8; ++t) { \
+                const float fv = (dq[t][0] + 0.25f * dq[t][1] + 0.0625f * dq[t][2] + 0.015625f * dq[t][3]) * isc; \
+                fdst[16 * ((t0_) + t)] = fv; } } while (0)
             P2_TILES(0); P2_TILES(8);
 #undef P2_TILES
             LDS_FENCE();
@@ -965,6 +1018,100 @@
 #undef P2_ROFF
 }
 
+
+#define P2B_ROW(n_) map_row(gw + (4 * ((n_) >> 4) + ((n_) & 3)) * NGW, lat_only)
+#define P2B_ROFF(n_) do { const int row_ = P2B_ROW(n_); _Pragma("unroll") for (int i_ = 0; i_ < 16; ++i_) roff[i_] = (unsigned)EID[(size_t)row_ * 128 + 16 * drow + i_] * 512u + 16u * (unsigned)dpos; } while (0)
+#define P2B_DMA(n_) do { const unsigned cqo_ = 128u * (unsigned)(((n_) >> 2) & 3); _Pragma("unroll") for (int i_ = 0; i_ < 16; ++i_) \
+        __builtin_amdgcn_global_load_lds((const unsigned*)(V4 + (size_t)(roff[i_] + cqo_)), (LAS unsigned*)(wl + P2_INSTR * i_), 16, 0, 0); } while (0)
+#define P2B_HALF(T_, t0_) do { v2i r1[8], r2[8]; \
+        _Pragma("unroll") for (int t = 0; t < 8; ++t) { const unsigned a = trbase + 8u * (unsigned)((t0_) + t); \
+            r1[t] = __builtin_amdgcn_ds_read_tr4_b64_v2i32((LAS v2i*)(wl + a)); r2[t] = __builtin_amdgcn_ds_read_tr4_b64_v2i32((LAS v2i*)(wl + a + 128)); } \
+        if ((t0_) == 8) { asm volatile("s_waitcnt lgkmcnt(0)" ::: "memory"); \
+            if (nstep + 1 < nsteps) { P2B_DMA(nstep + 1); if (nstep + 2 < nsteps) P2B_ROFF(nstep + 2); } } \
+        f32x4 dq[8]; \
+        _Pragma("unroll") for (int t = 0; t < 8; ++t) { \
+            const v8i Bv = (v8i){r1[t].x, r1[t].y, r2[t].x, r2[t].y, 0, 0, 0, 0}; \
+            dq[t] = __builtin_amdgcn_mfma_scale_f32_16x16x128_f8f6f4(Ab[T_], Bv, (f32x4){0.f, 0.f, 0.f, 0.f}, 4, 4, 0, 0, 0, 0); } \
+        __builtin_amdgcn_sched_barrier(0); \
+        _Pragma("unroll") for (int t = 0; t < 8; ++t) { \
+            const float fv = (dq[t][0] + 0.25f * dq[t][1] + 0.0625f * dq[t][2] + 0.015625f * dq[t][3]) * iscb[T_]; \
+            fdst[16 * ((t0_) + t)] = fv; } } while (0)
+#define P2B_STEP(T_, CQ_) do { const int nstep = 16 * bi + 4 * (CQ_) + (T_); \
+        asm volatile("s_waitcnt vmcnt(0)" ::: "memory"); \
+          \
+        f32x4 x1e[4], g2e[4]; float* xre = nullptr; \
+        if ((CQ_) == 3) { const int r_ = P2B_ROW(16 * bi + (T_)); const int b_ = r_ / PB, p_ = r_ - b_ * PB; xre = srow(lat, ctx, r_); const float* mr_ = mod + (size_t)(p_ < LC ? 8 : b_) * 6144; \
+            _Pragma("unroll") for (int q = 0; q < 4; ++q) { x1e[q] = *(const f32x4*)(xre + 256 * q + 4 * lane); g2e[q] = *(const f32x4*)(mr_ + 5120 + 256 * q + 4 * lane); } } \
+        P2B_HALF(T_, 0); P2B_HALF(T_, 8); \
+        LDS_FENCE(); \
+        { const f32x4 fq = *(LAS const f32x4*)(fstage + 4 * lane); fb[T_][4 * (CQ_)] = fq[0]; fb[T_][4 * (CQ_) + 1] = fq[1]; fb[T_][4 * (CQ_) + 2] = fq[2]; fb[T_][4 * (CQ_) + 3] = fq[3]; } \
+        if ((CQ_) == 3) {     \
+            float v[16]; float s_ = 0.f; \
+            _Pragma("unroll") for (int q = 0; q < 4; ++q) { _Pragma("unroll") for (int i = 0; i < 4; ++i) { v[4 * q + i] = DN_ALPHA * x1e[q][i] + g2e[q][i] * fb[T_][4 * q + i]; s_ += v[4 * q + i]; } } \
+            const float mean = wave_sum(s_) * (1.f / D); float s2 = 0.f; \
+            _Pragma("unroll") for (int i = 0; i < 16; ++i) { v[i] -= mean; s2 += v[i] * v[i]; } \
+            const float rstd = 1.f / sqrtf(wave_sum(s2) * (1.f / D) + LN_EPS); \
+            _Pragma("unroll") for (int q = 0; q < 4; ++q) { f32x4 o; _Pragma("unroll") for (int i = 0; i < 4; ++i) o[i] = v[4 * q + i] * rstd * lw[q][i] + lb[q][i]; \
+                if (!dry) *(f32x4*)(xre + 256 * q + 4 * lane) = o; } } } while (0)
+template <bool USE_PEER>
+__device__ __forceinline__ void peer_expert(const float* COEF, const int* EID, const unsigned char* V4,
+                                            float* lat, float* ctx, const float* mod, const float* lnw, const float* lnb, LAS unsigned char* lds, int wave, int gw, int NGW, int lane, int dry, bool lat_only) {
+    const int nrows = lat_only ? NB * SEQ : TT;
+    const int ntok = gw < nrows ? (nrows - gw + NGW - 1) / NGW : 0, nbatch = USE_PEER ? ntok >> 2 : 0, nsteps = 16 * nbatch;
+    if (nbatch > 0) {
+        f32x4 lw[4], lb[4];
+#pragma unroll
+        for (int q = 0; q < 4; ++q) { lw[q] = *(const f32x4*)(lnw + 256 * q + 4 * lane); lb[q] = *(const f32x4*)(lnb + 256 * q + 4 * lane); }
+        LAS unsigned char* wl = lds + wave * P1_WAVE_LDS;
+        LAS float* cstage = (LAS float*)(wl + P2_CSTAGE); LAS float* fstage = (LAS float*)(wl + P2_FSTAGE);
+        const int c = lane & 15, kb = lane >> 4, drow = lane >> 3, dpos = lane & 7;
+        const unsigned trbase = (unsigned)(c * P2_INSTR + 256 * kb);
+        LAS float* fdst = kb == 0 ? fstage + c : (LAS float*)(wl + P2_FSTAGE + 1024) + lane;
+        unsigned roff[16];
+        P2B_ROFF(0); P2B_DMA(0); if (1 < nsteps) P2B_ROFF(1);
+#pragma unroll 1
+        for (int bi = 0; bi < nbatch; ++bi) {
+            v8i Ab[4]; float iscb[4];
+#pragma unroll
+            for (int T = 0; T < 4; ++T) {
+                const int r = P2B_ROW(16 * bi + T);
+                const float cA = COEF[(size_t)r * 128 + lane], cB = COEF[(size_t)r * 128 + 64 + lane];
+                float cm = fmaxf(fabsf(cA), fabsf(cB));
+                cm = fmaxf(cm, dppmov_f<0xB1>(cm)); cm = fmaxf(cm, dppmov_f<0x4E>(cm)); cm = fmaxf(cm, dppmov_f<0x141>(cm)); cm = fmaxf(cm, dppmov_f<0x128>(cm)); cm = fmaxf(cm, __shfl_xor(cm, 16)); cm = fmaxf(cm, __shfl_xor(cm, 32));
+                const float sc = cm > 0.f ? 6.0f / cm : 1.f; iscb[T] = cm > 0.f ? cm * (1.f / 6.0f) : 1.f;
+                cstage[lane] = cA * sc; cstage[64 + lane] = cB * sc;
+                LDS_FENCE();
+                if (lane < 16) {
+                    float h[8]; { const f32x4 x0 = *(LAS const f32x4*)(cstage + 8 * lane), x1 = *(LAS const f32x4*)(cstage + 8 * lane + 4); h[0] = x0[0]; h[1] = x0[1]; h[2] = x0[2]; h[3] = x0[3]; h[4] = x1[0]; h[5] = x1[1]; h[6] = x1[2]; h[7] = x1[3]; }
+#pragma unroll
+                    for (int part = 0; part < 4; ++part) {
+                        unsigned t = 0u;
+                        t = __builtin_amdgcn_cvt_scalef32_pk_fp4_f32(t, h[0], h[1], 1.0f, 0); t = __builtin_amdgcn_cvt_scalef32_pk_fp4_f32(t, h[2], h[3], 1.0f, 1);
+                        t = __builtin_amdgcn_cvt_scalef32_pk_fp4_f32(t, h[4], h[5], 1.0f, 2); t = __builtin_amdgcn_cvt_scalef32_pk_fp4_f32(t, h[6], h[7], 1.0f, 3);
+                        *(LAS unsigned*)(wl + P2_CPART + 64 * part + 4 * lane) = t;
+                        if (part < 3) { const f32x2 q0 = __builtin_amdgcn_cvt_scalef32_pk_f32_fp4(t, 1.0f, 0), q1 = __builtin_amdgcn_cvt_scalef32_pk_f32_fp4(t, 1.0f, 1), q2 = __builtin_amdgcn_cvt_scalef32_pk_f32_fp4(t, 1.0f, 2), q3 = __builtin_amdgcn_cvt_scalef32_pk_f32_fp4(t, 1.0f, 3);
+                            h[0] = (h[0] - q0[0]) * 4.f; h[1] = (h[1] - q0[1]) * 4.f; h[2] = (h[2] - q1[0]) * 4.f; h[3] = (h[3] - q1[1]) * 4.f; h[4] = (h[4] - q2[0]) * 4.f; h[5] = (h[5] - q2[1]) * 4.f; h[6] = (h[6] - q3[0]) * 4.f; h[7] = (h[7] - q3[1]) * 4.f; } } }
+                LDS_FENCE();
+                v4u aw = (v4u){0u, 0u, 0u, 0u};
+                if (c < 4) aw = *(LAS const v4u*)(wl + P2_CPART + 64 * c + 16 * kb);
+                Ab[T] = (v8i){(int)aw.x, (int)aw.y, (int)aw.z, (int)aw.w, 0, 0, 0, 0};
+                LDS_FENCE();
+            }
+            float fb[4][16];
+            P2B_STEP(0, 0); P2B_STEP(1, 0); P2B_STEP(2, 0); P2B_STEP(3, 0);
+            P2B_STEP(0, 1); P2B_STEP(1, 1); P2B_STEP(2, 1); P2B_STEP(3, 1);
+            P2B_STEP(0, 2); P2B_STEP(1, 2); P2B_STEP(2, 2); P2B_STEP(3, 2);
+            P2B_STEP(0, 3); P2B_STEP(1, 3); P2B_STEP(2, 3); P2B_STEP(3, 3);
+        }
+    }
+    peer_expert_tail<USE_PEER>(COEF, EID, V4, lat, ctx, mod, lnw, lnb, lds, wave, gw, NGW, lane, dry, lat_only, 4 * nbatch);
+}
+#undef P2B_STEP
+#undef P2B_HALF
+#undef P2B_DMA
+#undef P2B_ROFF
+#undef P2B_ROW
+
 __device__ __forceinline__ bf16* od_row_base(unsigned char* ws, int dir, int b) {
     if (dir == 0) return (bf16*)(ws + WS_ST) + (size_t)b * SEQ * 1024;
     return b < 7 ? (bf16*)(ws + WS_ST + 64 * MiB) + (size_t)b * SEQ * 1024 : (bf16*)(ws + WS_XC);
@@ -975,7 +1122,7 @@
     LAS bf16* Kt = (LAS bf16*)(lds + 34816);
     LAS bf16* Vt = (LAS bf16*)(lds + 69632);
     LAS bf16* SL = (LAS bf16*)(lds + 88064);
-    LAS bf16* Pw = (LAS bf16*)(lds + 122880 + wave * 2304);
+    LAS bf16* Pw = (LAS bf16*)(lds + 124928 + wave * 2304);
     const int g = lane >> 4, c16 = lane & 15, mt = wave & 3, cw = wave >> 2;
     for (int item = vcu; item < 256; item += G) {
         const int dir = item >> 7, b = (item >> 4) & 7, h = (item >> 2) & 3, eb = item & 3;
@@ -1009,9 +1156,7 @@
                 for (int i = 0; i < 2; ++i) { const int cidx = tid + 512 * i, rr = cidx >> 4, ch = cidx & 15; *(LAS v4u*)(Qt + u * 8704 + rr * 136 + ch * 8) = qreg[u][i]; *(LAS v4u*)(Kt + u * 8704 + rr * 136 + ch * 8) = kreg[u][i]; }
                 *(LAS v4u*)(Vt + u * 4608 + (tid >> 3) * 72 + (tid & 7) * 8) = vreg[u]; }
 #pragma unroll
-            for (int et = 0; et < 4; ++et)
-#pragma unroll
-                for (int r = 0; r < 4; ++r) SL[(16 * et + 4 * g + r) * 136 + 16 * wave + c16] = (bf16)f2bf(acc[et][r]);
+            for (int et = 0; et < 4; ++et) *(LAS v2u*)(SL + (16 * wave + c16) * 72 + 16 * et + 4 * g) = (v2u){pk2(acc[et][0], acc[et][1]), pk2(acc[et][2], acc[et][3])};
             const float et_a = etn[0], et_b = etn[1];
             if (sc + 2 < NCH) GLA_PREFETCH(sc + 2);
             __syncthreads();
@@ -1021,13 +1166,12 @@
                 for (int et = 0; et < 4; ++et) acc[et] = mma(frag_tr(Vt, 72, 32 * ks, 16 * et, lane), kb, acc[et]); }
 #pragma unroll
             for (int et = 0; et < 4; ++et) { acc[et] = acc[et] * et_a;
-#pragma unroll
-                for (int r = 0; r < 4; ++r) SL[8704 + (16 * et + 4 * g + r) * 136 + 16 * wave + c16] = (bf16)f2bf(acc[et][r]); }
+                *(LAS v2u*)(SL + 9216 + (16 * wave + c16) * 72 + 16 * et + 4 * g) = (v2u){pk2(acc[et][0], acc[et][1]), pk2(acc[et][2], acc[et][3])}; }
             __syncthreads();
             const int jc = cw == 0 ? ja : jb;
             ojc = jc;
             if (jc >= 4) {
-                const LAS bf16* Qc = Qt + cw * 8704; const LAS bf16* Kc = Kt + cw * 8704; const LAS bf16* Vc = Vt + cw * 4608; const LAS bf16* Sc = SL + cw * 8704;
+                const LAS bf16* Qc = Qt + cw * 8704; const LAS bf16* Kc = Kt + cw * 8704; const LAS bf16* Vc = Vt + cw * 4608; const LAS bf16* Sc = SL + cw * 9216;
                 bf16x8 qf[4];
 #pragma unroll
                 for (int ks = 0; ks < 4; ++ks) qf[ks] = frag_row(Qc, 136, 16 * mt, 32 * ks, lane);
@@ -1045,7 +1189,7 @@
 #pragma unroll
                 for (int nt = 0; nt < 4; ++nt) { f32x4 a = (f32x4){0.f, 0.f, 0.f, 0.f};
 #pragma unroll
-                    for (int ks = 0; ks < 4; ++ks) a = mma(qf[ks], frag_row(Sc, 136, 16 * nt, 32 * ks, lane), a);
+                    for (int ks = 0; ks < 4; ++ks) a = mma(qf[ks], frag_tr(Sc, 72, 32 * ks, 16 * nt, lane), a);
                     a = mma(pa[0], frag_tr_perm(Vc, 72, 0, 16 * nt, lane), a); a = mma(pa[1], frag_tr_perm(Vc, 72, 32, 16 * nt, lane), a);
                     opk[2 * nt] = pk2(a[0], a[1]); opk[2 * nt + 1] = pk2(a[2], a[3]); }
                 LDS_FENCE();
@@ -1067,6 +1211,9 @@
     }
 }
 __device__ __forceinline__ void gla_merge(bf16* P, const float* norm_w, unsigned char* ws, int gw, int NGW, int lane, int dry) {
+    float nw[16];
+#pragma unroll
+    for (int k = 0; k < 16; ++k) nw[k] = norm_w[16 * lane + k];
     for (int i = gw; i < NB * SEQ; i += NGW) {
         const int b = i >> 12, lp = i & 4095; const size_t r = (size_t)b * PB + LC + lp;
         const bf16* of = od_row_base(ws, 0, b) + (size_t)lp * 1024 + 16 * lane; const bf16* orv = od_row_base(ws, 1, b) + (size_t)lp * 1024 + 16 * lane;
@@ -1082,7 +1229,7 @@
         unsigned ow[8];
 #pragma unroll
         for (int k = 0; k < 8; ++k) { const float4 dummy = make_float4(0.f, 0.f, 0.f, 0.f); (void)dummy;
-            const float a = x[2 * k] * rn * norm_w[16 * lane + 2 * k] * siluf_(gg[2 * k]), c = x[2 * k + 1] * rn * norm_w[16 * lane + 2 * k + 1] * siluf_(gg[2 * k + 1]); ow[k] = pk2(a, c); }
+            const float a = x[2 * k] * rn * nw[2 * k] * siluf_(gg[2 * k]), c = x[2 * k + 1] * rn * nw[2 * k + 1] * siluf_(gg[2 * k + 1]); ow[k] = pk2(a, c); }
         if (!dry) { v4u o0, o1; o0.x = ow[0]; o0.y = ow[1]; o0.z = ow[2]; o0.w = ow[3]; o1.x = ow[4]; o1.y = ow[5]; o1.z = ow[6]; o1.w = ow[7]; *(v4u*)grow = o0; *(v4u*)(grow + 8) = o1; }
     }
 }
@@ -1106,39 +1253,42 @@
         f32x4 acc[3];
 #pragma unroll
         for (int et = 0; et < 3; ++et) acc[et] = (f32x4){0.f, 0.f, 0.f, 0.f};
-        v4u qreg[2], kreg[2], vreg; float bqr, cln, astn, cqn; f32x4 bqn[4], ain, emn;
-        { const int j0 = dir == 0 ? 0 : 3; const int row0 = b * PB + j0 * 64; const size_t tb = (size_t)chain * PB + j0 * 64;
+        LAS float* gs = (LAS float*)(lds + 81920);
+#define MGS_J(sn_) (dir == 0 ? (sn_) : ((sn_) < 4 ? 3 - (sn_) : 71 - (sn_)))
+#define MGS_VAL(jj_) ({ float v_ = 0.f; const size_t tb_ = (size_t)chain * PB + (size_t)(jj_) * 64; \
+            if (tid < 256) { const float* ap_ = tid < 64 ? BQ : (tid < 128 ? CQ : (tid < 192 ? AI : EM)); v_ = ap_[tb_ + (tid & 63)]; } \
+            else if (tid == 256) v_ = CL[chain * NCH + (jj_)]; else if (tid == 257) v_ = AST[chain * NCH + (jj_)]; v_; })
+        v4u qreg[2], kreg[2], vreg; float gpre;
+        __syncthreads();
+        { const int j0 = MGS_J(0); const int row0 = b * PB + j0 * 64;
 #pragma unroll
           for (int i = 0; i < 2; ++i) { const int cidx = tid + 512 * i, rr = cidx >> 4, ch = cidx & 15; const bf16* s = qsrc + (size_t)(row0 + rr) * N_AB + ch * 8; qreg[i] = *(const v4u*)s; kreg[i] = *(const v4u*)(s + 512); }
-          vreg = *(const v4u*)(vsrc + (size_t)(row0 + vrow) * N_AB + vch * 8); bqr = BQ[tb + vrow]; cln = CL[chain * NCH + j0]; astn = AST[chain * NCH + j0];
-#pragma unroll
-          for (int k = 0; k < 4; ++k) bqn[k] = *(const f32x4*)(BQ + tb + 16 * k + 4 * g);
-          cqn = CQ[tb + 16 * mt + c16]; ain = *(const f32x4*)(AI + tb + 16 * mt + 4 * g); emn = *(const f32x4*)(EM + tb + 16 * mt + 4 * g); }
+          vreg = *(const v4u*)(vsrc + (size_t)(row0 + vrow) * N_AB + vch * 8);
+          const float g0 = MGS_VAL(j0); if (tid < 258) gs[tid] = g0;
+          gpre = MGS_VAL(MGS_J(1)); }
         for (int sc = 0; sc < NCH; ++sc) {
             const int j = dir == 0 ? sc : (sc < 4 ? 3 - sc : 71 - sc);
             __syncthreads();
 #pragma unroll
             for (int i = 0; i < 2; ++i) { const int cidx = tid + 512 * i, rr = cidx >> 4, ch = cidx & 15; *(LAS v4u*)(Qt + rr * 136 + ch * 8) = qreg[i]; *(LAS v4u*)(Kt + rr * 136 + ch * 8) = kreg[i]; }
-            { const float wsv = __expf(bqr - cln);
+            const LAS float* gc = gs + (sc & 1) * 264;
+            { const float wsv = __expf(gc[vrow] - gc[256]);
               if (tid < 256) { const v4u raw = vreg; v4u o;
                   o.x = pk2(bflo(raw.x) * wsv, bfhi(raw.x) * wsv); o.y = pk2(bflo(raw.y) * wsv, bfhi(raw.y) * wsv); o.z = pk2(bflo(raw.z) * wsv, bfhi(raw.z) * wsv); o.w = pk2(bflo(raw.w) * wsv, bfhi(raw.w) * wsv);
                   *(LAS v4u*)(Vt + vrow * 56 + vch * 8) = raw; *(LAS v4u*)(Vw + vrow * 56 + vch * 8) = o;
               } else if (tid < 320) { v4u o; o.x = 0x3f80u; o.y = 0u; o.z = 0u; o.w = 0u; *(LAS v4u*)(Vt + vrow * 56 + 32) = o; o.x = f2bf(wsv); *(LAS v4u*)(Vw + vrow * 56 + 32) = o;
                   o.x = 0u; *(LAS v4u*)(Vt + vrow * 56 + 40) = o; *(LAS v4u*)(Vw + vrow * 56 + 40) = o; } }
 #pragma unroll
-            for (int et = 0; et < 3; ++et)
-#pragma unroll
-                for (int r = 0; r < 4; ++r) CT[(16 * et + 4 * g + r) * 136 + 16 * wave + c16] = (bf16)f2bf(acc[et][r]);
-            const float ast = astn, cqt = cqn; f32x4 bq[4]; const f32x4 ai = ain, em = emn;
-#pragma unroll
-            for (int k = 0; k < 4; ++k) bq[k] = bqn[k];
-            if (sc + 1 < NCH) { const int sn = sc + 1; const int jn = dir == 0 ? sn : (sn < 4 ? 3 - sn : 71 - sn); const int row0 = b * PB + jn * 64; const size_t tb = (size_t)chain * PB + jn * 64;
+            for (int et = 0; et < 3; ++et) *(LAS v2u*)(CT + (16 * wave + c16) * 56 + 16 * et + 4 * g) = (v2u){pk2(acc[et][0], acc[et][1]), pk2(acc[et][2], acc[et][3])};
+            const float ast = gc[257], cqt = gc[64 + 16 * mt + c16]; f32x4 bq[4]; const f32x4 ai = *(LAS const f32x4*)(gc + 128 + 16 * mt + 4 * g), em = *(LAS const f32x4*)(gc + 192 + 16 * mt + 4 * g);
+#pragma unroll
+            for (int k = 0; k < 4; ++k) bq[k] = *(LAS const f32x4*)(gc + 16 * k + 4 * g);
+            if (tid < 258) gs[((sc + 1) & 1) * 264 + tid] = gpre;
+            if (sc + 2 < NCH) gpre = MGS_VAL(MGS_J(sc + 2));
+            if (sc + 1 < NCH) { const int jn = MGS_J(sc + 1); const int row0 = b * PB + jn * 64;
 #pragma unroll
                 for (int i = 0; i < 2; ++i) { const int cidx = tid + 512 * i, rr = cidx >> 4, ch = cidx & 15; const bf16* s = qsrc + (size_t)(row0 + rr) * N_AB + ch * 8; qreg[i] = *(const v4u*)s; kreg[i] = *(const v4u*)(s + 512); }
-                vreg = *(const v4u*)(vsrc + (size_t)(row0 + vrow) * N_AB + vch * 8); bqr = BQ[tb + vrow]; cln = CL[chain * NCH + jn]; astn = AST[chain * NCH + jn];
-#pragma unroll
-                for (int k = 0; k < 4; ++k) bqn[k] = *(const f32x4*)(BQ + tb + 16 * k + 4 * g);
-                cqn = CQ[tb + 16 * mt + c16]; ain = *(const f32x4*)(AI + tb + 16 * mt + 4 * g); emn = *(const f32x4*)(EM + tb + 16 * mt + 4 * g); }
+                vreg = *(const v4u*)(vsrc + (size_t)(row0 + vrow) * N_AB + vch * 8); }
             __syncthreads();
             bf16x8 qf[4];
 #pragma unroll
@@ -1158,7 +1308,7 @@
             f32x4 av, ad;
             { f32x4 a = (f32x4){0.f, 0.f, 0.f, 0.f}, d = (f32x4){0.f, 0.f, 0.f, 0.f};
 #pragma unroll
-              for (int ks = 0; ks < 4; ++ks) { a = mma(qf[ks], frag_row(CT, 136, 16 * hf, 32 * ks, lane), a); d = mma(qf[ks], frag_row(CT, 136, 32, 32 * ks, lane), d); }
+              for (int ks = 0; ks < 4; ++ks) { a = mma(qf[ks], frag_tr(CT, 56, 32 * ks, 16 * hf, lane), a); d = mma(qf[ks], frag_tr(CT, 56, 32 * ks, 32, lane), d); }
 #pragma unroll
               for (int r = 0; r < 4; ++r) { a[r] *= ai[r]; d[r] *= ai[r]; }
 #pragma unroll
@@ -1178,6 +1328,9 @@
 }
 __device__ __forceinline__ void mlstm_merge(const bf16* P, bf16* CAT, const float* norm_w, unsigned char* ws, int gw, int NGW, int lane) {
     const bf16* OD = (const bf16*)(ws + WS_ST);
+    float nw[8];
+#pragma unroll
+    for (int k = 0; k < 8; ++k) nw[k] = norm_w[8 * lane + k];
     for (int r = gw; r < TT; r += NGW) {
         float x[8], y[8], og[8];
         unpack8(*(const v4u*)(OD + (size_t)r * 512 + 8 * lane), x); unpack8(*(const v4u*)(OD + (size_t)TT * 512 + (size_t)r * 512 + 8 * lane), y);
@@ -1189,7 +1342,7 @@
         const float rn = 1.f / sqrtf(ss * (1.f / 128.f) + LN_EPS);
         unsigned ow[4];
 #pragma unroll
-        for (int k = 0; k < 4; ++k) ow[k] = pk2(x[2 * k] * rn * norm_w[8 * lane + 2 * k] * sigmoidf_(og[2 * k]), x[2 * k + 1] * rn * norm_w[8 * lane + 2 * k + 1] * sigmoidf_(og[2 * k + 1]));
+        for (int k = 0; k < 4; ++k) ow[k] = pk2(x[2 * k] * rn * nw[2 * k] * sigmoidf_(og[2 * k]), x[2 * k + 1] * rn * nw[2 * k + 1] * sigmoidf_(og[2 * k + 1]));
         v4u o; o.x = ow[0]; o.y = ow[1]; o.z = ow[2]; o.w = ow[3]; *(v4u*)(CAT + (size_t)r * D + 8 * lane) = o;
     }
 }
@@ -1248,16 +1401,22 @@
     if (PH(6)) for (int rep_ = 0; rep_ < REPS(6); ++rep_) { PROLOG mlstm_merge((const bf16*)WSP(WS_P), (bf16*)WSP(WS_HB), ap->in[I_ABNW], ws, gw, NGW, lane); }
     GRID_BAR();
 #endif
-    if (PH(7)) for (int rep_ = 0; rep_ < REPS(7); ++rep_) { PROLOG pg8::Gemm g{(const bf16*)WSP(WS_HB), (const bf16*)WSP(WS_WABO), TT, 1024, 1024, 1024, 1024}; pg8::StaticOrder S; S.init(TT, 1024, G, bx);
-      pg8::EpiBf16 E{(bf16*)WSP(WS_P), 1024}; pg8::gemm_phase<pg8::EpiBf16, pg8::StaticOrder>(lds, g, S, E, tid); }
-    GRID_BAR();
-    if (PH(8)) for (int rep_ = 0; rep_ < REPS(8); ++rep_) { PROLOG ln_phase(ap->in[I_X], ap->in[I_CTX], ap->out, (float*)WSP(WS_XC), (const bf16*)WSP(WS_P), (const float*)WSP(WS_MOD), ap->in[I_LNW], ap->in[I_LNB], (bf16*)WSP(WS_HB), gw, NGW, lane, DRYV(8), false); }
+    if (PH(7)) for (int rep_ = 0; rep_ < REPS(7); ++rep_) { PROLOG pg8::Gemm g{(const bf16*)WSP(WS_HB), (const bf16*)WSP(WS_WABO), TT, 1024, 1024, 1024, 1024}; pg8::LatOrder S; S.init(NB * SEQ, 1024, G, bx);
+      pg8::EpiBf16 E{(bf16*)WSP(WS_P), 1024}; pg8::gemm_phase<pg8::EpiBf16, pg8::LatOrder>(lds, g, S, E, tid); }
+    GRID_BAR();
+    if (PH(7)) for (int rep_ = 0; rep_ < REPS(7); ++rep_) { PROLOG pg8::Gemm g{(const bf16*)WSP(WS_HB), (const bf16*)WSP(WS_WABO), TT, 1024, 1024, 1024, 1024}; pg8::CtxOrder S; S.init(TT, 1024, G, bx);
+      pg8::EpiBf16 E{(bf16*)WSP(WS_P), 1024}; pg8::gemm_phase<pg8::EpiBf16, pg8::CtxOrder>(lds, g, S, E, tid); }
+    if (PH(8)) for (int rep_ = 0; rep_ < REPS(8); ++rep_) { PROLOG
+      int ib = -1, ie = 0; if (G == 256) { if (bx < 32) { ib = (bx * 8 + wave) * 9; ie = ib + 9; } else { ib = 2304 + ((bx - 32) * 8 + wave) * 17; ie = ib + 17; } }
+      ln_phase(ap->in[I_X], ap->in[I_CTX], ap->out, (float*)WSP(WS_XC), (const bf16*)WSP(WS_P), (const float*)WSP(WS_MOD), ap->in[I_LNW], ap->in[I_LNB], (bf16*)WSP(WS_HB), gw, NGW, lane, DRYV(8), 1, ib, ie); }
+    GRID_BAR();
+    if (PH(8)) for (int rep_ = 0; rep_ < REPS(8); ++rep_) { PROLOG ln_phase(ap->in[I_X], ap->in[I_CTX], ap->out, (float*)WSP(WS_XC), (const bf16*)WSP(WS_P), (const float*)WSP(WS_MOD), ap->in[I_LNW], ap->in[I_LNB], (bf16*)WSP(WS_HB), gw, NGW, lane, DRYV(8), 2); }
     GRID_BAR();
 #if DBG_LEVEL >= 3
     if (PH(9)) for (int rep_ = 0; rep_ < REPS(9); ++rep_) { PROLOG pg8::Gemm g{(const bf16*)WSP(WS_HB), (const bf16*)WSP(WS_WQ0), TT, 2048, 1024, 1024, 1024}; pg8::StaticOrder S; S.init(TT, 2048, G, bx);
       pg8::EpiBf16 E{(bf16*)WSP(WS_P), 2048}; pg8::gemm_phase<pg8::EpiBf16, pg8::StaticOrder>(lds, g, S, E, tid); }
     GRID_BAR();
-    if (PH(10)) for (int rep_ = 0; rep_ < REPS(10); ++rep_) { PROLOG peer_route((const bf16*)WSP(WS_P), (const bf16*)WSP(WS_KEYS), (int*)WSP(WS_ST), (float*)WSP(WS_ST + 17 * MiB), gw, NGW, lane, false); }
+    if (PH(10)) for (int rep_ = 0; rep_ < REPS(10); ++rep_) { PROLOG peer_route((const bf16*)WSP(WS_P), (const bf16*)WSP(WS_KEYS), (int*)WSP(WS_ST), (float*)WSP(WS_ST + 17 * MiB), lds, vcu, G, wave, tid, lane, false); }
     GRID_BAR();
 #endif
     if (PH(11)) for (int rep_ = 0; rep_ < REPS(22); ++rep_) { PROLOG peer_pass1((const bf16*)WSP(WS_HB), (const int*)WSP(WS_ST), (const float*)WSP(WS_ST + 17 * MiB), WSP(WS_U), (const float*)WSP(WS_SCL), (const float*)WSP(WS_SCL) + 2 * NEXP, (float*)WSP(WS_ST + 34 * MiB), lds, wave, gw, NGW, lane, false); }
@@ -1282,13 +1441,13 @@
     if (PH(17)) for (int rep_ = 0; rep_ < REPS(17); ++rep_) { PROLOG pg8::Gemm g{(const bf16*)WSP(WS_P) + 2048, (const bf16*)WSP(WS_WCO), TT, 1024, 1024, N_C, 1024}; pg8::LatOrder S; S.init(NB * SEQ, 1024, G, bx);
       pg8::EpiBf16 E{(bf16*)WSP(WS_HB), 1024}; pg8::gemm_phase<pg8::EpiBf16, pg8::LatOrder>(lds, g, S, E, tid); }
     GRID_BAR();
-    if (PH(18)) for (int rep_ = 0; rep_ < REPS(18); ++rep_) { PROLOG ln_phase(ap->out, (const float*)WSP(WS_XC), ap->out, (float*)WSP(WS_XC), (const bf16*)WSP(WS_HB), (const float*)WSP(WS_MOD) + 9 * 6144, ap->in[I_LNW] + 2048, ap->in[I_LNB] + 2048, (bf16*)WSP(WS_HB), gw, NGW, lane, DRYV(18), true); }
+    if (PH(18)) for (int rep_ = 0; rep_ < REPS(18); ++rep_) { PROLOG ln_phase(ap->out, (const float*)WSP(WS_XC), ap->out, (float*)WSP(WS_XC), (const bf16*)WSP(WS_HB), (const float*)WSP(WS_MOD) + 9 * 6144, ap->in[I_LNW] + 2048, ap->in[I_LNB] + 2048, (bf16*)WSP(WS_HB), gw, NGW, lane, DRYV(18), 1); }
     GRID_BAR();
 #if DBG_LEVEL >= 3
     if (PH(19)) for (int rep_ = 0; rep_ < REPS(19); ++rep_) { PROLOG pg8::Gemm g{(const bf16*)WSP(WS_HB), (const bf16*)WSP(WS_WQ1), TT, 2048, 1024, 1024, 1024}; pg8::LatOrder S; S.init(NB * SEQ, 2048, G, bx);
       pg8::EpiBf16 E{(bf16*)WSP(WS_P), 2048}; pg8::gemm_phase<pg8::EpiBf16, pg8::LatOrder>(lds, g, S, E, tid); }
     GRID_BAR();
-    if (PH(20)) for (int rep_ = 0; rep_ < REPS(20); ++rep_) { PROLOG peer_route((const bf16*)WSP(WS_P), (const bf16*)WSP(WS_KEYS) + (size_t)8 * 2 * 128 * 128, (int*)WSP(WS_ST), (float*)WSP(WS_ST + 17 * MiB), gw, NGW, lane, true); }
+    if (PH(20)) for (int rep_ = 0; rep_ < REPS(20); ++rep_) { PROLOG peer_route((const bf16*)WSP(WS_P), (const bf16*)WSP(WS_KEYS) + (size_t)8 * 2 * 128 * 128, (int*)WSP(WS_ST), (float*)WSP(WS_ST + 17 * MiB), lds, vcu, G, wave, tid, lane, true); }
     GRID_BAR();
 #endif
     if (PH(21)) for (int rep_ = 0; rep_ < REPS(22); ++rep_) { PROLOG peer_pass1((const bf16*)WSP(WS_HB), (const int*)WSP(WS_ST), (const float*)WSP(WS_ST + 17 * MiB), WSP(WS_U) + (size_t)NEXP * 512, (const float*)WSP(WS_SCL) + NEXP, (const float*)WSP(WS_SCL) + 3 * NEXP, (float*)WSP(WS_ST + 34 * MiB), lds, wave, gw, NGW, lane, true); }
```
